# Performance work log

Hardware: AMD Instinct MI355X
Metric: run time of the kernel (lower is better)

The kernel has to match this reference:

```python
"""Hybrid parallel-head-group decoder trunk (4 layers), causal over all positions.

Per layer:
  h   = RMSNorm(x) * (1 + scale1(c)) + shift1(c)                      (adaLN)
  z   = h @ W_in      single combined projection, columns partitioned into
        [FoX q,k,v,forget | NSA q, k/v per branch (cmp, slc, win), branch gates | conv GLU a,g]
  mix = concat(FoX heads (12), NSA heads (12), Conformer-conv channel groups (8))
  x   = x + gate1(c) * (mix @ W_out)
  h   = RMSNorm(x) * (1 + scale2(c)) + shift2(c)
  x   = x + gate2(c) * (relu(h @ W1)^2 @ W2)
Output: RMSNorm(x) with a final gain.
Inputs: x (BATCH, SEQ, D_MODEL) f32, c (BATCH, D_MODEL) f32, per-layer weights stacked on a
leading DEPTH axis, one T5 relative-position bias table (N_BUCKETS, N_NSA_HEADS) shared by all layers.
Returns (BATCH, SEQ, D_MODEL).
"""
import math
import jax, jax.numpy as jnp
from jax import lax
import numpy as np

D_MODEL = 2048
BATCH = 2
SEQ = 4096
DEPTH = 4

HEAD_DIM = 64
D_MIX = D_MODEL
N_MIX_HEADS = D_MIX // HEAD_DIM
N_CONV_GROUPS = N_MIX_HEADS // 4
N_FOX_HEADS = (N_MIX_HEADS - N_CONV_GROUPS) // 2
N_NSA_HEADS = N_MIX_HEADS - N_CONV_GROUPS - N_FOX_HEADS
NSA_GROUP = 4
N_NSA_KV = N_NSA_HEADS // NSA_GROUP
D_FOX = N_FOX_HEADS * HEAD_DIM
D_NSA = N_NSA_HEADS * HEAD_DIM
D_NSA_KV = N_NSA_KV * HEAD_DIM
D_CONV = N_CONV_GROUPS * HEAD_DIM
IN_SPLITS = (D_FOX, D_FOX, D_FOX, N_FOX_HEADS,
             D_NSA, D_NSA_KV, D_NSA_KV, D_NSA_KV, D_NSA_KV, D_NSA_KV, D_NSA_KV, 3 * N_NSA_HEADS,
             D_CONV, D_CONV)
D_IN = sum(IN_SPLITS)
D_FF = 4 * D_MODEL
Q_BLOCK = 128
CMP_LEN = 32
CMP_STRIDE = 16
SEL_LEN = 64
N_SEL = 16
WINDOW = 512
CONV_WIDTH = 31
N_BUCKETS = 32
MAX_DISTANCE = 128
EPS = 1e-6
NEG = -1e30
BIG = 1e9


def rms_norm(x, g):
    xf = x.astype(jnp.float32)
    y = xf * lax.rsqrt(jnp.mean(xf * xf, axis=-1, keepdims=True) + EPS)
    return (y * g.astype(jnp.float32)).astype(x.dtype)


def layer_norm(x, g, b):
    xf = x.astype(jnp.float32)
    mu = jnp.mean(xf, axis=-1, keepdims=True)
    var = jnp.mean(jnp.square(xf - mu), axis=-1, keepdims=True)
    y = (xf - mu) * lax.rsqrt(var + EPS) * g.astype(jnp.float32) + b.astype(jnp.float32)
    return y.astype(x.dtype)


def masked_softmax(s, mask):
    p = jax.nn.softmax(jnp.where(mask, s, NEG), axis=-1)
    return jnp.where(mask, p, 0.0)


def t5_bucket(dist):
    n = jnp.maximum(dist, 0)
    max_exact = N_BUCKETS // 2
    nf = jnp.maximum(n, 1).astype(jnp.float32)
    large = max_exact + (jnp.log(nf / max_exact) / math.log(MAX_DISTANCE / max_exact)
                         * (N_BUCKETS - max_exact)).astype(jnp.int32)
    large = jnp.minimum(large, N_BUCKETS - 1)
    return jnp.where(n < max_exact, n, large)


def qk_bias(table, dist):
    q_len, k_len = dist.shape
    b = table[t5_bucket(dist)]
    return b.reshape(q_len, k_len, N_NSA_KV, NSA_GROUP).transpose(2, 3, 0, 1)


def fox_attention(q, k, v, log_f):
    """Forgetting attention. q,k,v (B,S,H,Dh); log_f (B,S,H) f32. logit += F[t] - F[s]."""
    B, S, H, Dh = q.shape
    scale = Dh ** -0.5
    Fh = jnp.cumsum(log_f, axis=1).transpose(0, 2, 1)
    kpos = jnp.arange(S)

    def block(i):
        t0 = i * Q_BLOCK
        qpos = t0 + jnp.arange(Q_BLOCK)
        qb = lax.dynamic_slice_in_dim(q, t0, Q_BLOCK, axis=1)
        Fq = lax.dynamic_slice_in_dim(Fh, t0, Q_BLOCK, axis=2)
        s = jnp.einsum('bqhd,bkhd->bhqk', qb, k, preferred_element_type=jnp.float32) * scale
        s = s + Fq[..., :, None] - Fh[..., None, :]
        p = masked_softmax(s, kpos[None, :] <= qpos[:, None])
        return jnp.einsum('bhqk,bkhd->bqhd', p.astype(v.dtype), v)

    out = lax.map(block, jnp.arange(S // Q_BLOCK))
    return out.transpose(1, 0, 2, 3, 4).reshape(B, S, H * Dh)


def nsa_attention(q, kc, vc, ks, vs, kw, vw, gates, w_cmp_k, w_cmp_v, pos_cmp, rel_bias):
    """Native sparse attention. q (B,S,H,Dh); k*/v* (B,S,G,Dh) per branch; gates (B,S,3H)."""
    B, S, H, Dh = q.shape
    G, R = N_NSA_KV, NSA_GROUP
    scale = Dh ** -0.5
    n_cmp = (S - CMP_LEN) // CMP_STRIDE + 1
    n_sel = S // SEL_LEN
    n_top = min(N_SEL, n_sel)
    T = n_top * SEL_LEN
    cidx = jnp.arange(n_cmp)[:, None] * CMP_STRIDE + jnp.arange(CMP_LEN)[None, :]
    cmp_end = cidx[:, -1]
    pos = pos_cmp[None, None, :, None, :]
    k_cmp = jnp.einsum('bnlgd,lde->bnge', kc[:, cidx] + pos, w_cmp_k)
    v_cmp = jnp.einsum('bnlgd,lde->bnge', vc[:, cidx] + pos, w_cmp_v)
    sel_start = jnp.arange(n_sel) * SEL_LEN
    overlap = ((cidx[:, 0][:, None] < sel_start[None, :] + SEL_LEN)
               & (cmp_end[:, None] >= sel_start[None, :])).astype(jnp.float32)
    ks_t = ks.transpose(0, 2, 1, 3)
    vs_t = vs.transpose(0, 2, 1, 3)
    pad = ((0, 0), (WINDOW, 0), (0, 0), (0, 0))
    kw_pad = jnp.pad(kw, pad)
    vw_pad = jnp.pad(vw, pad)
    table = rel_bias.astype(jnp.float32)
    tbl_g = table.reshape(N_BUCKETS, G, R).transpose(1, 0, 2)
    gates = gates.reshape(B, S, H, 3)
    gather = jax.vmap(jax.vmap(lambda a, ix: a[ix]))
    lookup = jax.vmap(lambda tb, bk: tb[bk], in_axes=(0, 1), out_axes=1)
    j = jnp.arange(n_sel)

    def block(i):
        t0 = i * Q_BLOCK
        qpos = t0 + jnp.arange(Q_BLOCK)
        qg = lax.dynamic_slice_in_dim(q, t0, Q_BLOCK, axis=1).reshape(B, Q_BLOCK, G, R, Dh)
        gb = lax.dynamic_slice_in_dim(gates, t0, Q_BLOCK, axis=1).reshape(B, Q_BLOCK, G, R, 3)
        s_c = jnp.einsum('bqgrd,bngd->bgrqn', qg, k_cmp, preferred_element_type=jnp.float32) * scale
        s_c = s_c + qk_bias(table, qpos[:, None] - cmp_end[None, :])
        p_c = masked_softmax(s_c, cmp_end[None, :] <= qpos[:, None])
        o_c = jnp.einsum('bgrqn,bngd->bqgrd', p_c.astype(v_cmp.dtype), v_cmp)
        imp = jnp.einsum('bgrqn,nj->bgqj', p_c, overlap)
        cur = qpos // SEL_LEN
        forced = (j[None, :] == 0) | (j[None, :] == cur[:, None]) | (j[None, :] == cur[:, None] - 1)
        valid = sel_start[None, :] <= qpos[:, None]
        imp = jnp.where(forced, BIG, jnp.where(valid, imp, NEG))
        _, top = lax.top_k(imp, n_top)
        tok = (top[..., None] * SEL_LEN + jnp.arange(SEL_LEN)).reshape(B, G, Q_BLOCK, T)
        flat = tok.reshape(B, G, Q_BLOCK * T)
        k_sel = gather(ks_t, flat).reshape(B, G, Q_BLOCK, T, Dh)
        v_sel = gather(vs_t, flat).reshape(B, G, Q_BLOCK, T, Dh)
        b_sel = lookup(tbl_g, t5_bucket(qpos[None, None, :, None] - tok))
        s_s = jnp.einsum('bqgrd,bgqtd->bgrqt', qg, k_sel, preferred_element_type=jnp.float32) * scale
        s_s = s_s + b_sel.transpose(0, 1, 4, 2, 3)
        p_s = masked_softmax(s_s, (tok <= qpos[None, None, :, None])[:, :, None])
        o_s = jnp.einsum('bgrqt,bgqtd->bqgrd', p_s.astype(v_sel.dtype), v_sel)
        kwb = lax.dynamic_slice_in_dim(kw_pad, t0, WINDOW + Q_BLOCK, axis=1)
        vwb = lax.dynamic_slice_in_dim(vw_pad, t0, WINDOW + Q_BLOCK, axis=1)
        kpos = t0 - WINDOW + jnp.arange(WINDOW + Q_BLOCK)
        dist = qpos[:, None] - kpos[None, :]
        s_w = jnp.einsum('bqgrd,bkgd->bgrqk', qg, kwb, preferred_element_type=jnp.float32) * scale
        s_w = s_w + qk_bias(table, dist)
        p_w = masked_softmax(s_w, (dist >= 0) & (dist < WINDOW) & (kpos[None, :] >= 0))
        o_w = jnp.einsum('bgrqk,bkgd->bqgrd', p_w.astype(vwb.dtype), vwb)
        g = jax.nn.sigmoid(gb.astype(jnp.float32))
        out = g[..., 0:1] * o_c + g[..., 1:2] * o_s + g[..., 2:3] * o_w
        return out.astype(q.dtype)

    out = lax.map(block, jnp.arange(S // Q_BLOCK))
    return out.transpose(1, 0, 2, 3, 4, 5).reshape(B, S, H * Dh)


def conformer_conv(a, gate, w_dw, b_dw, ln_g, ln_b):
    """GLU -> causal depthwise conv (width 31) -> LayerNorm over channels -> swish. (B,S,C)."""
    u = a * jax.nn.sigmoid(gate)
    y = lax.conv_general_dilated(u, w_dw[:, None, :], window_strides=(1,),
                                 padding=[(CONV_WIDTH - 1, 0)],
                                 dimension_numbers=('NWC', 'WIO', 'NWC'),
                                 feature_group_count=u.shape[-1])
    y = layer_norm(y + b_dw, ln_g, ln_b)
    return jax.nn.silu(y)


def split_in(z):
    pts = np.cumsum(np.array(IN_SPLITS))[:-1].tolist()
    return jnp.split(z, pts, axis=-1)


def setup_inputs(seed: int = 0) -> dict:
    key = jax.random.key(seed)
    ks = jax.random.split(key, 24)
    n = jax.random.normal
    f32 = jnp.float32
    L, Dh = CMP_LEN, HEAD_DIM
    return {
        "x": n(ks[0], (BATCH, SEQ, D_MODEL), f32),
        "c": n(ks[1], (BATCH, D_MODEL), f32),
        "w_mod": n(ks[2], (DEPTH, D_MODEL, 6 * D_MODEL), f32) * (0.5 * D_MODEL ** -0.5),
        "b_mod": n(ks[3], (DEPTH, 6 * D_MODEL), f32) * 0.02,
        "norm1_g": 1.0 + 0.05 * n(ks[4], (DEPTH, D_MODEL), f32),
        "w_in": n(ks[5], (DEPTH, D_MODEL, D_IN), f32) * D_MODEL ** -0.5,
        "b_f": jax.random.uniform(ks[6], (DEPTH, N_FOX_HEADS), f32, 3.0, 6.0),
        "w_cmp_k": n(ks[7], (DEPTH, L, Dh, Dh), f32) * (L * Dh) ** -0.5,
        "w_cmp_v": n(ks[8], (DEPTH, L, Dh, Dh), f32) * (L * Dh) ** -0.5,
        "pos_cmp": n(ks[9], (DEPTH, L, Dh), f32) * 0.5,
        "conv_w": n(ks[10], (DEPTH, CONV_WIDTH, D_CONV), f32) * CONV_WIDTH ** -0.5,
        "conv_b": n(ks[11], (DEPTH, D_CONV), f32) * 0.02,
        "conv_ln_g": 1.0 + 0.05 * n(ks[12], (DEPTH, D_CONV), f32),
        "conv_ln_b": n(ks[13], (DEPTH, D_CONV), f32) * 0.02,
        "w_out": n(ks[14], (DEPTH, D_MIX, D_MODEL), f32) * D_MIX ** -0.5,
        "norm2_g": 1.0 + 0.05 * n(ks[15], (DEPTH, D_MODEL), f32),
        "w_mlp1": n(ks[16], (DEPTH, D_MODEL, D_FF), f32) * D_MODEL ** -0.5,
        "w_mlp2": n(ks[17], (DEPTH, D_FF, D_MODEL), f32) * D_FF ** -0.5,
        "rel_bias": n(ks[18], (N_BUCKETS, N_NSA_HEADS), f32) * 0.5,
        "final_g": 1.0 + 0.05 * n(ks[19], (D_MODEL,), f32),
    }


def reference(x, c, w_mod, b_mod, norm1_g, w_in, b_f, w_cmp_k, w_cmp_v, pos_cmp,
              conv_w, conv_b, conv_ln_g, conv_ln_b, w_out, norm2_g, w_mlp1, w_mlp2,
              rel_bias, final_g):
    B, S, _ = x.shape
    c_act = jax.nn.silu(c)
    for l in range(DEPTH):
        mod = (c_act @ w_mod[l] + b_mod[l])[:, None, :]
        sh1, sc1, g1, sh2, sc2, g2 = jnp.split(mod, 6, axis=-1)
        h = rms_norm(x, norm1_g[l]) * (1.0 + sc1) + sh1
        (fq, fk, fv, ff, nq, kc, vc, ksl, vsl, kwn, vwn, ng, ca, cg) = split_in(h @ w_in[l])
        hd = lambda t: t.reshape(B, S, -1, HEAD_DIM)
        log_f = jax.nn.log_sigmoid(ff.astype(jnp.float32) + b_f[l].astype(jnp.float32))
        o_fox = fox_attention(hd(fq), hd(fk), hd(fv), log_f)
        o_nsa = nsa_attention(hd(nq), hd(kc), hd(vc), hd(ksl), hd(vsl), hd(kwn), hd(vwn), ng,
                              w_cmp_k[l], w_cmp_v[l], pos_cmp[l], rel_bias)
        o_conv = conformer_conv(ca, cg, conv_w[l], conv_b[l], conv_ln_g[l], conv_ln_b[l])
        mixed = jnp.concatenate([o_fox, o_nsa, o_conv], axis=-1)
        x = x + g1 * (mixed @ w_out[l])
        h = rms_norm(x, norm2_g[l]) * (1.0 + sc2) + sh2
        x = x + g2 * (jnp.square(jax.nn.relu(h @ w_mlp1[l])) @ w_mlp2[l])
    return rms_norm(x, final_g)
```

## Files before the change

### kernel.hip

```cpp
#include <hip/hip_runtime.h>
#include <cstdio>
#include <cstdint>
#include <math.h>
#define MK_MODE 0
namespace pg8 {
#define PG8_LAS __attribute__((address_space(3)))
typedef unsigned short bf16_t;
typedef short bf16x8 __attribute__((ext_vector_type(8)));
typedef float f32x4 __attribute__((ext_vector_type(4)));
typedef unsigned u32x4 __attribute__((ext_vector_type(4)));
constexpr int BM = 256, BK = 64, HALF = 128, HTB = HALF * BK * 2  , STAGE_BYTES = 8 * HTB, NXCD = 8, WGM = 8;

__host__ __device__ __forceinline__ int lds_byte(int r, int c) { const int st = (r >> 4) * 2 + (c >> 5), rr = r & 15, cc = c & 31, ob = rr * 64 + cc * 2; return st * 1024 + (ob ^ (((ob >> 9) & 1) << 5)); }
__host__ __device__ __forceinline__ void stage_rc(int b, int& R, int& C) { const int st = b / 1024, sb = b % 1024, swz = sb ^ (((sb >> 9) & 1) << 5); R = (st >> 1) * 16 + swz / 64; C = (st & 1) * 32 + (swz % 64) / 2; }
__host__ __device__ __forceinline__ int perm32(int rho) { const int n = rho >> 4, i = rho & 15; return 8 * (i >> 2) + 4 * n + (i & 3); }

struct Unit { int pm, pn; };
struct Gemm { const bf16_t* A; const bf16_t* Bt; int M, N, K; };

struct StaticOrder {
    int nM, nN, nwg, G, c;
    __host__ __device__ void init(int M, int N, int G_, int c_) { nM = M / BM; nN = N / BM; nwg = nM * nN; G = G_; c = c_; }
    __host__ __device__ bool next(int i, Unit& u) const {
        const long L = (long)i * G + c; if (L >= nwg) return false;
        int wgid = (int)L; { const int q = nwg / NXCD, r = nwg % NXCD, xcd = wgid % NXCD, off = wgid / NXCD; wgid = (xcd < r ? xcd * (q + 1) : r * (q + 1) + (xcd - r) * q) + off; }
        const int nig = WGM * nN, gid = wgid / nig, fm = gid * WGM, gsz = (nM - fm) < WGM ? (nM - fm) : WGM;
        u.pm = fm + ((wgid % nig) % gsz); u.pn = (wgid % nig) / gsz; return true;
    }
    __device__ __forceinline__ void a_ready(const Unit&) const {}
    __device__ __forceinline__ void done(const Unit&) const {}
};

__device__ __forceinline__ unsigned cvt_pk_bf16(float lo, float hi) { unsigned r; asm volatile("v_cvt_pk_bf16_f32 %0, %1, %2" : "=v"(r) : "v"(lo), "v"(hi)); return r; }
typedef float f32x2 __attribute__((ext_vector_type(2)));
struct EpiZ {
    static constexpr bool PERM = true, AFTER_DRAIN = false;
    bf16_t* O; int ldc; unsigned scale_mask; float sc;
    __device__ __forceinline__ void operator()(const f32x4 (&acc)[2][2][4][2], const Unit& u, int wr, int wc, int fr, int fq) const {
        const int row0 = u.pm * BM + wr * 64 + fr; const int col0 = u.pn * BM + wc * 32 + 8 * fq;
        const float s = ((scale_mask >> u.pn) & 1u) ? sc : 1.f;
#pragma unroll
        for (int ai = 0; ai < 2; ++ai)
#pragma unroll
            for (int m = 0; m < 4; ++m) { bf16_t* rowp = O + (size_t)(row0 + ai * HALF + m * 16) * ldc + col0;
#pragma unroll
                for (int bj = 0; bj < 2; ++bj) { const f32x4 v0 = acc[ai][bj][m][0] * s, v1 = acc[ai][bj][m][1] * s;
                    u32x4 w; w.x = cvt_pk_bf16(v0[0], v0[1]); w.y = cvt_pk_bf16(v0[2], v0[3]); w.z = cvt_pk_bf16(v1[0], v1[1]); w.w = cvt_pk_bf16(v1[2], v1[3]);
                    *(u32x4*)(rowp + bj * HALF) = w; } }
    }
};
struct EpiRelu2 {
    static constexpr bool PERM = true, AFTER_DRAIN = false;
    bf16_t* O; int ldc;
    __device__ __forceinline__ void operator()(const f32x4 (&acc)[2][2][4][2], const Unit& u, int wr, int wc, int fr, int fq) const {
        const int row0 = u.pm * BM + wr * 64 + fr; const int col0 = u.pn * BM + wc * 32 + 8 * fq;
#pragma unroll
        for (int ai = 0; ai < 2; ++ai)
#pragma unroll
            for (int m = 0; m < 4; ++m) { bf16_t* rowp = O + (size_t)(row0 + ai * HALF + m * 16) * ldc + col0;
#pragma unroll
                for (int bj = 0; bj < 2; ++bj) { f32x4 v0 = acc[ai][bj][m][0], v1 = acc[ai][bj][m][1];
#pragma unroll
                    for (int i = 0; i < 4; ++i) { v0[i] = v0[i] > 0.f ? v0[i] : 0.f; v1[i] = v1[i] > 0.f ? v1[i] : 0.f; }
                    v0 = v0 * v0; v1 = v1 * v1;
                    u32x4 w; w.x = cvt_pk_bf16(v0[0], v0[1]); w.y = cvt_pk_bf16(v0[2], v0[3]); w.z = cvt_pk_bf16(v1[0], v1[1]); w.w = cvt_pk_bf16(v1[2], v1[3]);
                    *(u32x4*)(rowp + bj * HALF) = w; } }
    }
};
struct EpiResGate {
    static constexpr bool PERM = false, AFTER_DRAIN = false;
    const float* base; float* out; int ldc; const float* gate; int gpitch; int rows_per_batch;
    __device__ __forceinline__ void operator()(const f32x4 (&acc)[2][2][4][2], const Unit& u, int wr, int wc, int fr, int fq) const {
        const int col0 = u.pn * BM + wc * 32 + 4 * fq; const int b = (u.pm * BM) / rows_per_batch;
        f32x4 gv[2][2];
#pragma unroll
        for (int bj = 0; bj < 2; ++bj)
#pragma unroll
            for (int n = 0; n < 2; ++n) gv[bj][n] = *(const f32x4*)(gate + (size_t)b * gpitch + col0 + bj * HALF + n * 16);
#pragma unroll
        for (int ai = 0; ai < 2; ++ai)
#pragma unroll
            for (int m = 0; m < 4; ++m) { const size_t off = (size_t)(u.pm * BM + ai * HALF + wr * 64 + m * 16 + fr) * ldc + col0;
#pragma unroll
                for (int bj = 0; bj < 2; ++bj)
#pragma unroll
                    for (int n = 0; n < 2; ++n) { const f32x4 bs = *(const f32x4*)(base + off + bj * HALF + n * 16);
                        *(f32x4*)(out + off + bj * HALF + n * 16) = bs + gv[bj][n] * acc[ai][bj][m][n]; }
                if (m & 1) asm volatile("" ::: "memory"); }
    }
};
template <class Epi, class Sched, bool ALIGN_EPI = false, bool SP2 = false>
__device__ __forceinline__ void gemm_phase(PG8_LAS unsigned char* lds, const Gemm g, const Sched& S, const Epi& E) {
    int tid_ = threadIdx.x; asm volatile("" : "+v"(tid_));
    const int tid = tid_, wid = __builtin_amdgcn_readfirstlane(tid >> 6), lane = tid & 63, wr = wid >> 2, wc = wid & 3, fr = lane & 15, fq = lane >> 4;
    const int K = g.K, nt = K / BK;
    unsigned voffA[2], voffB[2];
#pragma unroll
    for (int i = 0; i < 2; ++i) { int R, C; stage_rc(tid * 16 + i * 8192, R, C); const int Rb = Epi::PERM ? ((R & ~31) + perm32(R & 31)) : R;
        voffA[i] = (unsigned)(R * K + C) * 2u; voffB[i] = (unsigned)(Rb * K + C) * 2u; }
    const size_t kstep = (size_t)(BK * 2);
    const size_t hstep = (size_t)HALF * K * 2;
    const size_t tstep = 2 * hstep;
    const unsigned ldsw = (unsigned)wid * 1024u;
    const int aoff = lds_byte(wr * 64 + fr, fq * 8), boff = lds_byte(wc * 32 + fr, fq * 8);
#define PG8_SA(b, h) (((b) * 2 + (h)) * HTB)
#define PG8_SB(b, h) ((4 + (b) * 2 + (h)) * HTB)
#define PG8_STAGE(bufoff, gbase, voff) do { _Pragma("unroll") for (int _i = 0; _i < 2; ++_i) \
        __builtin_amdgcn_global_load_lds((const unsigned*)((const char*)(gbase) + (voff)[_i]), (PG8_LAS unsigned*)(lds + (bufoff) + ldsw + _i * 8192), 16, 0, 0); } while (0)
#define PG8_LDA(dst, b, h) do { _Pragma("unroll") for (int m = 0; m < 4; ++m) _Pragma("unroll") for (int k = 0; k < 2; ++k) dst[m][k] = *(const PG8_LAS bf16x8*)(lds + PG8_SA(b, h) + aoff + m * 2048 + k * 1024); } while (0)
#define PG8_LDB(dst, b, h) do { _Pragma("unroll") for (int n = 0; n < 2; ++n) _Pragma("unroll") for (int k = 0; k < 2; ++k) dst[n][k] = *(const PG8_LAS bf16x8*)(lds + PG8_SB(b, h) + boff + n * 2048 + k * 1024); } while (0)
#define PG8_MMA(ai, bj, At, Bt) do { __builtin_amdgcn_s_setprio(1); _Pragma("unroll") for (int m = 0; m < 4; ++m) _Pragma("unroll") for (int n = 0; n < 2; ++n) _Pragma("unroll") for (int k = 0; k < 2; ++k) \
        acc[ai][bj][m][n] = __builtin_amdgcn_mfma_f32_16x16x32_bf16(Bt[n][k], At[m][k], acc[ai][bj][m][n], 0, 0, 0); __builtin_amdgcn_s_setprio(0); } while (0)
#define PG8_WAIT_V(n) asm volatile("s_waitcnt vmcnt(" #n ")" ::: "memory")
#define PG8_WAIT_L(n) asm volatile("s_waitcnt lgkmcnt(" #n ")" ::: "memory")
#define PG8_BAR __builtin_amdgcn_s_barrier()
#define PG8_SCHED __builtin_amdgcn_sched_barrier(0)
    Unit cur, nxt; int ui = 0;
    if (!S.next(0, cur)) return;
    f32x4 acc[2][2][4][2];
#pragma unroll
    for (int a = 0; a < 2; ++a)
#pragma unroll
        for (int b = 0; b < 2; ++b)
#pragma unroll
            for (int m = 0; m < 4; ++m)
#pragma unroll
                for (int n = 0; n < 2; ++n) acc[a][b][m][n] = (f32x4){0.f, 0.f, 0.f, 0.f};
    bf16x8 At[4][2], B0[2][2], B1[2][2];
    const char* cA = (const char*)g.A + (size_t)cur.pm * tstep; const char* cB = (const char*)g.Bt + (size_t)cur.pn * tstep;
    S.a_ready(cur);
    if constexpr (SP2) {
        PG8_STAGE(PG8_SB(0, 0), cB, voffB); PG8_STAGE(PG8_SB(0, 1), cB + hstep, voffB); PG8_STAGE(PG8_SA(0, 0), cA, voffA); PG8_STAGE(PG8_SA(0, 1), cA + hstep, voffA);
        if (wr == 1) PG8_BAR;
        PG8_WAIT_V(2); PG8_BAR;
        PG8_STAGE(PG8_SB(1, 0), cB + kstep, voffB); PG8_STAGE(PG8_SA(1, 0), cA + kstep, voffA); PG8_STAGE(PG8_SB(1, 1), cB + hstep + kstep, voffB);
        PG8_WAIT_V(6); PG8_BAR;
    } else {
        PG8_STAGE(PG8_SB(0, 0), cB, voffB); PG8_STAGE(PG8_SA(0, 0), cA, voffA); PG8_STAGE(PG8_SB(0, 1), cB + hstep, voffB); PG8_STAGE(PG8_SA(0, 1), cA + hstep, voffA);
        if (wr == 1) PG8_BAR;
        PG8_WAIT_V(4); PG8_BAR;
        PG8_STAGE(PG8_SB(1, 0), cB + kstep, voffB); PG8_STAGE(PG8_SA(1, 0), cA + kstep, voffA); PG8_STAGE(PG8_SB(1, 1), cB + hstep + kstep, voffB);
        PG8_WAIT_V(6); PG8_BAR;
    }
    for (;;) {
        const bool has_next = S.next(ui + 1, nxt);
        const char* nA = has_next ? (const char*)g.A + (size_t)nxt.pm * tstep : cA; const char* nB = has_next ? (const char*)g.Bt + (size_t)nxt.pn * tstep : cB;
        for (int t = 0; t < nt; t += 2) {
            const bool last = (t == nt - 2);
            const char* a1 = cA + (size_t)(t + 1) * kstep;
            const char* a2 = last ? nA : cA + (size_t)(t + 2) * kstep; const char* b2 = last ? nB : cB + (size_t)(t + 2) * kstep;
            const char* a3 = a2 + kstep; const char* b3 = b2 + kstep;
            if (last && has_next) S.a_ready(nxt);
            if constexpr (SP2) {
            PG8_LDB(B0, 0, 0); PG8_LDB(B1, 0, 1); PG8_SCHED; PG8_LDA(At, 0, 0); PG8_STAGE(PG8_SA(1, 1), a1 + hstep, voffA);
            PG8_WAIT_V(8); PG8_WAIT_L(0); PG8_BAR; PG8_MMA(0, 0, At, B0); PG8_MMA(0, 1, At, B1); PG8_BAR; PG8_SCHED;
            PG8_LDA(At, 0, 1); PG8_STAGE(PG8_SB(0, 0), b2, voffB); PG8_STAGE(PG8_SB(0, 1), b2 + hstep, voffB); PG8_STAGE(PG8_SA(0, 0), a2, voffA);
            PG8_WAIT_V(8); PG8_WAIT_L(0); PG8_BAR; PG8_MMA(1, 0, At, B0); PG8_MMA(1, 1, At, B1); PG8_BAR; PG8_SCHED;
            PG8_LDB(B0, 1, 0); PG8_LDB(B1, 1, 1); PG8_SCHED; PG8_LDA(At, 1, 0); PG8_STAGE(PG8_SA(0, 1), a2 + hstep, voffA);
            PG8_WAIT_V(8); PG8_WAIT_L(0); PG8_BAR; PG8_MMA(0, 0, At, B0); PG8_MMA(0, 1, At, B1); PG8_BAR; PG8_SCHED;
            PG8_LDA(At, 1, 1); PG8_STAGE(PG8_SB(1, 0), b3, voffB); PG8_STAGE(PG8_SB(1, 1), b3 + hstep, voffB); PG8_STAGE(PG8_SA(1, 0), a3, voffA);
            PG8_WAIT_V(8); PG8_WAIT_L(0); PG8_BAR; PG8_MMA(1, 0, At, B0); PG8_MMA(1, 1, At, B1); PG8_BAR; PG8_SCHED;
            } else {
            PG8_LDB(B0, 0, 0); PG8_SCHED; PG8_LDA(At, 0, 0); PG8_STAGE(PG8_SA(1, 1), a1 + hstep, voffA);
            PG8_WAIT_L(8); PG8_BAR; PG8_WAIT_L(0); PG8_MMA(0, 0, At, B0); PG8_BAR; PG8_SCHED;
            PG8_LDB(B1, 0, 1); PG8_STAGE(PG8_SB(0, 0), b2, voffB);
            PG8_BAR; PG8_WAIT_L(0); PG8_MMA(0, 1, At, B1); PG8_BAR;
            PG8_LDA(At, 0, 1); PG8_STAGE(PG8_SA(0, 0), a2, voffA);
            PG8_BAR; PG8_WAIT_L(0); PG8_MMA(1, 0, At, B0); PG8_BAR; PG8_SCHED;
            PG8_STAGE(PG8_SB(0, 1), b2 + hstep, voffB);
            PG8_WAIT_V(6); PG8_BAR; PG8_MMA(1, 1, At, B1); PG8_BAR;
            PG8_LDB(B0, 1, 0); PG8_SCHED; PG8_LDA(At, 1, 0); PG8_STAGE(PG8_SA(0, 1), a2 + hstep, voffA);
            PG8_WAIT_L(8); PG8_BAR; PG8_WAIT_L(0); PG8_MMA(0, 0, At, B0); PG8_BAR; PG8_SCHED;
            PG8_LDB(B1, 1, 1); PG8_STAGE(PG8_SB(1, 0), b3, voffB);
            PG8_BAR; PG8_WAIT_L(0); PG8_MMA(0, 1, At, B1); PG8_BAR;
            PG8_LDA(At, 1, 1); PG8_STAGE(PG8_SA(1, 0), a3, voffA);
            PG8_BAR; PG8_WAIT_L(0); PG8_MMA(1, 0, At, B0); PG8_BAR; PG8_SCHED;
            PG8_STAGE(PG8_SB(1, 1), b3 + hstep, voffB);
            PG8_WAIT_V(6); PG8_BAR; PG8_MMA(1, 1, At, B1); PG8_BAR;
            }
        }
        if constexpr (ALIGN_EPI) { if (wr == 0) PG8_BAR; }
        if constexpr (!Epi::AFTER_DRAIN) { E(acc, cur, wr, wc, fr, fq); S.done(cur); }
        if (!has_next) break;
#pragma unroll
        for (int a = 0; a < 2; ++a)
#pragma unroll
            for (int b = 0; b < 2; ++b)
#pragma unroll
                for (int m = 0; m < 4; ++m)
#pragma unroll
                    for (int n = 0; n < 2; ++n) acc[a][b][m][n] = (f32x4){0.f, 0.f, 0.f, 0.f};
        cur = nxt; cA = nA; cB = nB; ++ui;
        if constexpr (ALIGN_EPI) { if (wr == 1) PG8_BAR; }
    }
    PG8_WAIT_V(0);
    if constexpr (!ALIGN_EPI) { if (wr == 0) PG8_BAR; }
    PG8_BAR;
    if constexpr (Epi::AFTER_DRAIN) { E.fused(acc, cur, wr, wc, fr, fq, lds, wid, lane); S.done(cur); }
#undef PG8_SA
#undef PG8_SB
#undef PG8_STAGE
#undef PG8_LDA
#undef PG8_LDB
#undef PG8_MMA
#undef PG8_WAIT_V
#undef PG8_WAIT_L
#undef PG8_BAR
#undef PG8_SCHED
}
}
constexpr int NWAVES = 8;
constexpr int NB = 2, SEQ = 4096, DM = 2048, NL = 4, MTOK = NB * SEQ, DIN = 5296, DFF = 8192, MODW = 6 * DM;
constexpr int ZP = 5376;
constexpr int Z_FQ = 0, Z_FK = 768, Z_FV = 1536, Z_NQ = 2304, Z_KC = 3072, Z_VC = 3264, Z_KS = 3456, Z_VS = 3648, Z_KW = 3840, Z_VW = 4032, Z_FF = 4224, Z_NG = 4236, Z_CA = 4352, Z_CG = 4864;
__host__ __device__ constexpr int zsrc(int n) {
    return n < 2304 ? n : n < 3072 ? 2316 + (n - 2304) : n < 4224 ? 3084 + (n - 3072) : n < 4236 ? 2304 + (n - 4224) : n < 4272 ? n : n < 4352 ? -1 : 4272 + (n - 4352);
}
constexpr unsigned Z_QTILES = 0xE07u;
constexpr float LOG2E = 1.4426950408889634f;
constexpr float QSCALE = 0.125f * LOG2E;
constexpr float RMS_EPS = 1e-6f;
constexpr int PH_PRO = 0, PH_FIN = 1, PH_L0 = 2, PH_PER_LAYER = 8, PH_FINAL = PH_L0 + NL * PH_PER_LAYER, NPH = PH_FINAL + 1;
enum { LP_NORM1 = 0, LP_GIN = 1, LP_PRE = 2, LP_ATTN = 3, LP_GOUT = 4, LP_NORM2 = 5, LP_G1 = 6, LP_G2 = 7 };
constexpr size_t MiB = 1u << 20;
constexpr size_t WS_CTL = 0, CTL_ZERO_BYTES = 1 * MiB;
constexpr size_t WS_WIN = 1 * MiB, WS_WOUT = 85 * MiB, WS_W1 = 117 * MiB, WS_W2 = 245 * MiB;
constexpr size_t WS_MODP = 373 * MiB, WS_MOD = 379 * MiB, WS_LUT = 380 * MiB, WS_WCT = 381 * MiB;
constexpr size_t WS_X = 384 * MiB, WS_XN = 448 * MiB, WS_Z = 480 * MiB, WS_MIX = 564 * MiB, WS_HB = 596 * MiB;
constexpr size_t WS_F2 = 724 * MiB, WS_KCMP = 725 * MiB, WS_VCMP = 725 * MiB + 256 * 1024;
constexpr size_t WS_DBG = 728 * MiB;
constexpr size_t WS_END = 760 * MiB;
static_assert((size_t)NL * ZP * DM * 2 == 84 * MiB && (size_t)MTOK * ZP * 2 == 84 * MiB && (size_t)MTOK * DFF * 2 == 128 * MiB, "ws map");
constexpr int MOD_KCH = 16;
constexpr int CW_TMO = 0, CW_CODE = 1, CW_BAR = 4096, CW_Q = 8192;
constexpr int RING_OFF = 0, RING_BYTES = 131072, LDSCTL_OFF = RING_BYTES, MISC_OFF = LDSCTL_OFF + 320, LDS_BYTES = 147456;

#define GAS __attribute__((address_space(1)))
#define LAS __attribute__((address_space(3)))
typedef unsigned short bf16;
typedef unsigned v4u __attribute__((ext_vector_type(4)));
typedef unsigned v2u __attribute__((ext_vector_type(2)));
typedef float f32x4 __attribute__((ext_vector_type(4)));
typedef float f32x16 __attribute__((ext_vector_type(16)));
typedef short bf16x8 __attribute__((ext_vector_type(8)));
typedef short s16x4 __attribute__((ext_vector_type(4)));
typedef GAS unsigned gu32;
#define RLX_AGENT __ATOMIC_RELAXED, __HIP_MEMORY_SCOPE_AGENT
#define LDS_WAIT() asm volatile("s_waitcnt lgkmcnt(0)" ::: "memory")
#define VM_WAIT() asm volatile("s_waitcnt vmcnt(0)" ::: "memory")
__device__ __forceinline__ unsigned pk2(float lo, float hi) { unsigned r; asm volatile("v_cvt_pk_bf16_f32 %0, %1, %2" : "=v"(r) : "v"(lo), "v"(hi)); return r; }
__device__ __forceinline__ float bf_lo(unsigned w) { return __uint_as_float(w << 16); }
__device__ __forceinline__ float bf_hi(unsigned w) { return __uint_as_float(w & 0xffff0000u); }
__device__ __forceinline__ float bf1(bf16 h) { return __uint_as_float((unsigned)h << 16); }
__device__ __forceinline__ float sigm(float x) { return 1.f / (1.f + __expf(-x)); }
__device__ __forceinline__ float wave_sum(float v) {
#pragma unroll
    for (int o = 1; o < 64; o <<= 1) v += __shfl_xor(v, o);
    return v;
}
__device__ __forceinline__ int t5_bucket(int dist) {
    int n = dist > 0 ? dist : 0;
    if (n < 16) return n;
    int large = 16 + (int)(logf((float)n / 16.0f) / 2.0794415416798357f * 16.0f);
    return large < 31 ? large : 31;
}
#define XB_TMO      128
#define XB_XCNT(j)  (256  + 64 * (j))
#define XB_XSUB(j)  (1280 + 64 * (j))
#define XB_XGEN(j)  (2304 + 64 * (j))
#define XB_TOP      3328
#define XB_TOPGEN   3392
#define XCD_BAR_WORDS 3456
#define XB_SPIN_CAP (1u << 18)

__device__ __forceinline__ unsigned xb_ld(unsigned* p)              { return __hip_atomic_load(p, __ATOMIC_RELAXED, __HIP_MEMORY_SCOPE_AGENT); }
__device__ __forceinline__ unsigned xb_add(unsigned* p, unsigned v) { return __hip_atomic_fetch_add(p, v, __ATOMIC_RELAXED, __HIP_MEMORY_SCOPE_AGENT); }
__device__ __forceinline__ unsigned xb_xcc_id() { return (unsigned)__builtin_amdgcn_s_getreg((3 << 11) | 20) & 0xFu; }
#define XB_SPIN(cond, bar) do { unsigned _sp = 0; while (cond) { __builtin_amdgcn_s_sleep(1); \
    if ((++_sp & 255u) == 0u) { if (xb_ld(&(bar)[XB_TMO])) break; if (_sp > XB_SPIN_CAP) { atomicAdd(&(bar)[XB_TMO], 1u); break; } } } } while (0)

struct XcdBarrier {
    unsigned* bar; unsigned x;
    volatile LAS unsigned* st;
};

__device__ __forceinline__ XcdBarrier xcd_barrier_post(unsigned* bar, volatile LAS unsigned* st) {
    XcdBarrier b; b.bar = bar; b.x = xb_xcc_id(); b.st = st;
    if (threadIdx.x == 0) (void)xb_add(&bar[XB_XCNT(b.x)], 1u);
    return b;
}
__device__ __forceinline__ void xcd_barrier_complete(unsigned* bar, unsigned x, unsigned& nloc, unsigned& nx) {
    const unsigned G = gridDim.x * gridDim.y * gridDim.z;
    unsigned sum, cnt, mine, sp = 0u;
    for (;;) {
        sum = 0u; cnt = 0u; mine = 0u;
#pragma unroll
        for (unsigned j = 0; j < 16; ++j) { const unsigned c = xb_ld(&bar[XB_XCNT(j)]); sum += c; cnt += (c > 0u) ? 1u : 0u; mine = (j == x) ? c : mine; }
        if (sum == G) break;
        __builtin_amdgcn_s_sleep(1);
        if ((++sp & 255u) == 0u) { if (xb_ld(&bar[XB_TMO])) break; if (sp > XB_SPIN_CAP) { atomicAdd(&bar[XB_TMO], 1u); break; } }
    }
    nloc = mine > 0u ? mine : 1u; nx = cnt > 0u ? cnt : 1u;
}

__device__ __forceinline__ void xcd_barrier(const XcdBarrier& b) {
    asm volatile("s_waitcnt vmcnt(0)" ::: "memory");
    __syncthreads();
    if (threadIdx.x == 0) {
        unsigned* bar = b.bar; unsigned bx_ = b.x;
        asm volatile("" : "+s"(bar), "+s"(bx_));
        __builtin_amdgcn_s_waitcnt(0);
        unsigned nloc = b.st[0], nx = b.st[1];
        if (nloc == 0u) { xcd_barrier_complete(bar, bx_, nloc, nx); b.st[0] = nloc; b.st[1] = nx; }
        const unsigned old = xb_add(&bar[XB_XSUB(bx_)], 1u);
        const unsigned gen = old / nloc;
        if (old + 1u == (gen + 1u) * nloc) {
            __builtin_amdgcn_fence(__ATOMIC_RELEASE, "agent");
            asm volatile("s_waitcnt vmcnt(0)" ::: "memory");
            const unsigned og = xb_add(&bar[XB_TOP], 1u);
            const unsigned tg = og / nx;
            if (og + 1u == (tg + 1u) * nx) xb_add(&bar[XB_TOPGEN], 1u);
            else XB_SPIN(xb_ld(&bar[XB_TOPGEN]) == tg, bar);
            __builtin_amdgcn_fence(__ATOMIC_ACQUIRE, "agent");
            xb_add(&bar[XB_XGEN(bx_)], 1u);
            asm volatile("s_waitcnt vmcnt(0)" ::: "memory");
        } else {
            XB_SPIN(xb_ld(&bar[XB_XGEN(bx_)]) == gen, bar);
            __builtin_amdgcn_fence(__ATOMIC_ACQUIRE, "agent");
            asm volatile("s_waitcnt vmcnt(0)" ::: "memory");
        }
    }
    __syncthreads();
}
struct Frame {
    LAS unsigned char* lds;
    volatile LAS unsigned* MISC;
    gu32* ctl;
    int tid, lane, wave, gw, ngw;
    unsigned char* ws;
};
struct Args { const float* in[20]; float* out; unsigned char* ws; int ph_lo, ph_hi, flags, pad; };
typedef const __attribute__((address_space(4))) Args* KA;
__device__ __forceinline__ KA kargs() { KA p = (KA)__builtin_amdgcn_kernarg_segment_ptr(); asm volatile("" : "+s"(p)); return p; }
enum { IN_X = 0, IN_C, IN_WMOD, IN_BMOD, IN_N1G, IN_WIN, IN_BF, IN_WCK, IN_WCV, IN_POS, IN_CW, IN_CB, IN_CLG, IN_CLB, IN_WOUT, IN_N2G, IN_W1, IN_W2, IN_RELB, IN_FING };
enum { FL_FOX = 1, FL_NSA = 2, FL_PRE = 4 };

template <bool PERM> __device__ __forceinline__ void tr_item(const float* W, int K, int N, bf16* WT, LAS float* scr, int kb, int nb, int lane) {
    const int k0 = 64 * kb, n0 = 32 * nb; const int nd = n0 + (lane & 31); const int sc = PERM ? zsrc(nd) : nd;
    const float* src = W + (size_t)(k0 + (lane >> 5)) * N + (sc >= 0 ? sc : 0);
    float v[32];
#pragma unroll
    for (int i = 0; i < 32; ++i) v[i] = src[(size_t)(2 * i) * N];
#pragma unroll
    for (int i = 0; i < 32; ++i) scr[(2 * i + (lane >> 5)) * 33 + (lane & 31)] = sc >= 0 ? v[i] : 0.f;
    LDS_WAIT(); asm volatile("" ::: "memory");
    const int c = lane & 7;
#pragma unroll
    for (int j = 0; j < 4; ++j) { const int n = (lane >> 3) + 8 * j; const LAS float* s = scr + (8 * c) * 33 + n;
        v4u o; o.x = pk2(s[0 * 33], s[1 * 33]); o.y = pk2(s[2 * 33], s[3 * 33]); o.z = pk2(s[4 * 33], s[5 * 33]); o.w = pk2(s[6 * 33], s[7 * 33]);
        *(GAS v4u*)(WT + (size_t)(n0 + n) * K + k0 + 8 * c) = o; }
    LDS_WAIT(); asm volatile("" ::: "memory");
}
constexpr int IT_MOD = NL * 48 * MOD_KCH;
constexpr int IT_TIN = (DM / 64) * (ZP / 32), IT_TOUT = (DM / 64) * (DM / 32), IT_T1 = (DM / 64) * (DFF / 32), IT_T2 = (DFF / 64) * (DM / 32), IT_TL = IT_TIN + IT_TOUT + IT_T1 + IT_T2;
constexpr int IT_WCT = NL * 2 * 32, IT_TOTAL = IT_MOD + NL * IT_TL + IT_WCT + 1;
constexpr int PRO_CACT_OFF = 8 * 8448;

__device__ __forceinline__ void p_prologue(Frame& F, KA A) {
    LAS float* scr = (LAS float*)(F.lds + RING_OFF + F.wave * 8448);
    LAS float* cact = (LAS float*)(F.lds + RING_OFF + PRO_CACT_OFF);
    for (int i = F.tid; i < 2 * DM; i += NWAVES * 64) { const float v = A->in[IN_C][i]; cact[i] = v * sigm(v); }
    LDS_WAIT(); __syncthreads();
    bf16* WIN = (bf16*)(F.ws + WS_WIN); bf16* WOUT = (bf16*)(F.ws + WS_WOUT); bf16* W1 = (bf16*)(F.ws + WS_W1); bf16* W2 = (bf16*)(F.ws + WS_W2);
    float* MODP = (float*)(F.ws + WS_MODP);
    for (int it = F.gw; it < IT_TOTAL; it += F.ngw) {
        int r = it;
        if (r < IT_MOD) {
            const int kc = r % MOD_KCH, cg = (r / MOD_KCH) % 48, l = r / (MOD_KCH * 48); constexpr int KCL = DM / MOD_KCH;
            const float* w = A->in[IN_WMOD] + ((size_t)l * DM + KCL * kc) * MODW + 256 * cg + 4 * F.lane;
            f32x4 a0 = {0.f, 0.f, 0.f, 0.f}, a1 = {0.f, 0.f, 0.f, 0.f};
#pragma unroll 16
            for (int k = 0; k < KCL; ++k) { const f32x4 wv = *(const GAS f32x4*)(w + (size_t)k * MODW); a0 += wv * cact[KCL * kc + k]; a1 += wv * cact[DM + KCL * kc + k]; }
            *(GAS f32x4*)(MODP + ((size_t)(kc * NL + l) * 2 + 0) * MODW + 256 * cg + 4 * F.lane) = a0;
            *(GAS f32x4*)(MODP + ((size_t)(kc * NL + l) * 2 + 1) * MODW + 256 * cg + 4 * F.lane) = a1;
            continue; }
        r -= IT_MOD;
        if (r < NL * IT_TL) { const int l = r / IT_TL; r %= IT_TL;
            if (r < IT_TIN) { tr_item<true>(A->in[IN_WIN] + (size_t)l * DM * DIN, DM, DIN, WIN + (size_t)l * ZP * DM, scr, r / (ZP / 32), r % (ZP / 32), F.lane); continue; } r -= IT_TIN;
            if (r < IT_TOUT) { tr_item<false>(A->in[IN_WOUT] + (size_t)l * DM * DM, DM, DM, WOUT + (size_t)l * DM * DM, scr, r / (DM / 32), r % (DM / 32), F.lane); continue; } r -= IT_TOUT;
            if (r < IT_T1) { tr_item<false>(A->in[IN_W1] + (size_t)l * DM * DFF, DM, DFF, W1 + (size_t)l * DFF * DM, scr, r / (DFF / 32), r % (DFF / 32), F.lane); continue; } r -= IT_T1;
            tr_item<false>(A->in[IN_W2] + (size_t)l * DFF * DM, DFF, DM, W2 + (size_t)l * DM * DFF, scr, r / (DM / 32), r % (DM / 32), F.lane); continue; }
        r -= NL * IT_TL;
        if (r < IT_WCT) {
            const int lp = r % 32, kv = (r / 32) & 1, l = r / 64;
            const float* w = A->in[kv ? IN_WCV : IN_WCK] + ((size_t)(l * 32 + lp) * 64) * 64 + F.lane;
            bf16* o = (bf16*)(F.ws + WS_WCT) + ((size_t)((l * 2 + kv) * 32 + lp) * 64 + F.lane) * 64;
#pragma unroll
            for (int d8 = 0; d8 < 8; ++d8) { float x[8];
#pragma unroll
                for (int i = 0; i < 8; ++i) x[i] = w[(size_t)(8 * d8 + i) * 64];
                v4u q; q.x = pk2(x[0], x[1]); q.y = pk2(x[2], x[3]); q.z = pk2(x[4], x[5]); q.w = pk2(x[6], x[7]);
                *(GAS v4u*)(o + 8 * d8) = q; }
            continue; }
        {
            float* LUT = (float*)(F.ws + WS_LUT);
            for (int i = F.lane; i < 12 * 128; i += 64) { const int h = i / 128, d = i % 128; LUT[i] = A->in[IN_RELB][t5_bucket(d) * 12 + h] * LOG2E; }
        }
    }
}
__device__ __forceinline__ void p_modfin(Frame& F, KA A) {
    const float* MODP = (const float*)(F.ws + WS_MODP); float* MOD = (float*)(F.ws + WS_MOD);
    for (int i = F.gw * 64 + F.lane; i < NL * 2 * MODW; i += F.ngw * 64) { const int j = i % MODW, l = i / (2 * MODW);
        float s = A->in[IN_BMOD][l * MODW + j];
#pragma unroll
        for (int kc = 0; kc < MOD_KCH; ++kc) s += MODP[(size_t)kc * NL * 2 * MODW + i];
        MOD[i] = s; }
}
__device__ __forceinline__ void p_norm(Frame& F, const float* xin, const float* gain, const float* modl, int sh_off, int sc_off, bf16* XN) {
    for (int row = F.gw; row < MTOK; row += F.ngw) { const int b = row / SEQ;
        const GAS f32x4* xr = (const GAS f32x4*)(xin + (size_t)row * DM) + F.lane;
        f32x4 v[8]; float ss = 0.f;
#pragma unroll
        for (int j = 0; j < 8; ++j) { v[j] = xr[64 * j]; ss += (v[j].x * v[j].x + v[j].y * v[j].y) + (v[j].z * v[j].z + v[j].w * v[j].w); }
        const float rs = rsqrtf(wave_sum(ss) * (1.f / DM) + RMS_EPS);
        const float* mb = modl + (size_t)b * MODW;
        GAS v2u* o8 = (GAS v2u*)(XN + (size_t)row * DM) + F.lane;
#pragma unroll
        for (int j = 0; j < 8; ++j) { const int col = 4 * (F.lane + 64 * j);
            const f32x4 g4 = *(const GAS f32x4*)(gain + col), sc4 = *(const GAS f32x4*)(mb + sc_off + col), sh4 = *(const GAS f32x4*)(mb + sh_off + col);
            const f32x4 y = v[j] * rs * g4 * (sc4 + 1.f) + sh4;
            v2u w; w.x = pk2(y.x, y.y); w.y = pk2(y.z, y.w); o8[64 * j] = w; }
    }
}
__device__ __forceinline__ void p_final(Frame& F, const float* xin, const float* gain, float* out) {
    for (int row = F.gw; row < MTOK; row += F.ngw) {
        const GAS f32x4* xr = (const GAS f32x4*)(xin + (size_t)row * DM) + F.lane;
        f32x4 v[8]; float ss = 0.f;
#pragma unroll
        for (int j = 0; j < 8; ++j) { v[j] = xr[64 * j]; ss += (v[j].x * v[j].x + v[j].y * v[j].y) + (v[j].z * v[j].z + v[j].w * v[j].w); }
        const float rs = rsqrtf(wave_sum(ss) * (1.f / DM) + RMS_EPS);
        GAS f32x4* o = (GAS f32x4*)(out + (size_t)row * DM) + F.lane;
#pragma unroll
        for (int j = 0; j < 8; ++j) { const f32x4 g4 = *(const GAS f32x4*)(gain + 4 * (F.lane + 64 * j)); o[64 * j] = v[j] * rs * g4; }
    }
}
__device__ __forceinline__ void pre_compress_unit(Frame& F, KA A, int l, int u) {
    const int kv = u & 1, mt = (u >> 1) & 7, bg = u >> 4, b = bg / 3, g = bg % 3;
    const int w = F.wave, nb = w & 1, part = (w >> 1) & 1, kh = w >> 2, m = F.lane & 31, hi = F.lane >> 5;
    const int mb = 32 * mt + m + part;
    const bf16* Z = (const bf16*)(F.ws + WS_Z);
    const bf16* zp = Z + (size_t)(b * SEQ + 16 * (mb < 256 ? mb : 0)) * ZP + (kv ? Z_VC : Z_KC) + g * 64 + 8 * hi;
    const float* posp = A->in[IN_POS] + (size_t)l * 32 * 64 + (16 * part) * 64 + 8 * hi;
    const bf16* wt = (const bf16*)(F.ws + WS_WCT) + ((size_t)((l * 2 + kv) * 32 + 16 * part) * 64 + 32 * nb + m) * 64 + 8 * hi;
    f32x16 acc = {};
    for (int ll = 8 * kh; ll < 8 * kh + 8; ++ll) {
#pragma unroll
        for (int d0 = 0; d0 < 64; d0 += 16) {
            v4u az = *(const GAS v4u*)(zp + (size_t)ll * ZP + d0); if (mb >= 256) az = (v4u){0u, 0u, 0u, 0u};
            const f32x4 p0 = *(const GAS f32x4*)(posp + ll * 64 + d0), p1 = *(const GAS f32x4*)(posp + ll * 64 + d0 + 4);
            v4u aw; aw.x = pk2(bf_lo(az.x) + p0.x, bf_hi(az.x) + p0.y); aw.y = pk2(bf_lo(az.y) + p0.z, bf_hi(az.y) + p0.w);
            aw.z = pk2(bf_lo(az.z) + p1.x, bf_hi(az.z) + p1.y); aw.w = pk2(bf_lo(az.w) + p1.z, bf_hi(az.w) + p1.w);
            const v4u bw = *(const GAS v4u*)(wt + (size_t)ll * 64 * 64 + d0);
            acc = __builtin_amdgcn_mfma_f32_32x32x16_bf16(__builtin_bit_cast(bf16x8, aw), __builtin_bit_cast(bf16x8, bw), acc, 0, 0, 0);
        }
    }
    LAS float* red = (LAS float*)(F.lds + RING_OFF);
#pragma unroll
    for (int r = 0; r < 16; ++r) { const int mloc = (r & 3) + 8 * (r >> 2) + 4 * hi; red[w * 1024 + mloc * 32 + m] = acc[r]; }
    LDS_WAIT(); __syncthreads();
    { const int mloc = F.tid >> 4, e4 = (F.tid & 15) * 4, nb2 = e4 >> 5, el = e4 & 31;
      f32x4 s = {0.f, 0.f, 0.f, 0.f};
#pragma unroll
      for (int q = 0; q < 4; ++q) s += *(const LAS f32x4*)(red + (nb2 + 2 * q) * 1024 + mloc * 32 + el);
      bf16* dst = (bf16*)(F.ws + (kv ? WS_VCMP : WS_KCMP)) + ((size_t)(b * 3 + g) * 256 + 32 * mt + mloc) * 64 + e4;
      v2u o; o.x = pk2(s.x, s.y); o.y = pk2(s.z, s.w); *(GAS v2u*)dst = o; }
    LDS_WAIT(); __syncthreads();
}
__device__ __forceinline__ float logsig(float x) { return x >= 0.f ? -log1pf(expf(-x)) : x - log1pf(expf(x)); }
__device__ __forceinline__ void pre_cumsum(Frame& F, KA A, int l, int b) {
    const bf16* Z = (const bf16*)(F.ws + WS_Z); float* NF2 = (float*)(F.ws + WS_F2);
    const float* bfp = A->in[IN_BF] + l * 12;
    float bfv[12], run[12];
#pragma unroll
    for (int h = 0; h < 12; ++h) { bfv[h] = bfp[h]; run[h] = 0.f; }
    const int t0 = F.tid * 8;
    for (int i = 0; i < 8; ++i) { const GAS v2u* p = (const GAS v2u*)(Z + (size_t)(b * SEQ + t0 + i) * ZP + Z_FF); const v2u a = p[0], c = p[1], d = p[2];
        const unsigned wv[6] = {a.x, a.y, c.x, c.y, d.x, d.y};
#pragma unroll
        for (int h2 = 0; h2 < 6; ++h2) { run[2 * h2] += logsig(bf_lo(wv[h2]) + bfv[2 * h2]); run[2 * h2 + 1] += logsig(bf_hi(wv[h2]) + bfv[2 * h2 + 1]); } }
    LAS float* wt = (LAS float*)(F.lds + RING_OFF + 40960);
    float off[12];
#pragma unroll
    for (int h = 0; h < 12; ++h) { float v = run[h];
#pragma unroll
        for (int o = 1; o < 64; o <<= 1) { const float n = __shfl_up(v, o); if (F.lane >= o) v += n; }
        if (F.lane == 63) wt[F.wave * 12 + h] = v;
        off[h] = v - run[h]; }
    LDS_WAIT(); __syncthreads();
#pragma unroll
    for (int h = 0; h < 12; ++h) { float s = 0.f; for (int w2 = 0; w2 < F.wave; ++w2) s += wt[w2 * 12 + h]; off[h] += s; }
    for (int i = 0; i < 8; ++i) { const GAS v2u* p = (const GAS v2u*)(Z + (size_t)(b * SEQ + t0 + i) * ZP + Z_FF); const v2u a = p[0], c = p[1], d = p[2];
        const unsigned wv[6] = {a.x, a.y, c.x, c.y, d.x, d.y};
#pragma unroll
        for (int h2 = 0; h2 < 6; ++h2) { off[2 * h2] += logsig(bf_lo(wv[h2]) + bfv[2 * h2]); off[2 * h2 + 1] += logsig(bf_hi(wv[h2]) + bfv[2 * h2 + 1]);
            NF2[(size_t)(b * 12 + 2 * h2) * SEQ + t0 + i] = -LOG2E * off[2 * h2]; NF2[(size_t)(b * 12 + 2 * h2 + 1) * SEQ + t0 + i] = -LOG2E * off[2 * h2 + 1]; } }
    LDS_WAIT(); __syncthreads();
}
constexpr int CONV_W_OFF = 49152, CONV_TOK = 4;
__device__ __forceinline__ void pre_conv(Frame& F, KA A, int l) {
    const bf16* Z = (const bf16*)(F.ws + WS_Z); bf16* MIX = (bf16*)(F.ws + WS_MIX);
    LAS float* cw = (LAS float*)(F.lds + RING_OFF + CONV_W_OFF);
    { const float* src = A->in[IN_CW] + (size_t)l * 31 * 512; for (int i = F.tid; i < 31 * 512 / 4; i += NWAVES * 64) ((LAS f32x4*)cw)[i] = ((const GAS f32x4*)src)[i]; }
    LDS_WAIT(); __syncthreads();
    const int c0 = 8 * F.lane;
    float cb[8], lg[8], lb[8];
#pragma unroll
    for (int i = 0; i < 8; ++i) { cb[i] = A->in[IN_CB][l * 512 + c0 + i]; lg[i] = A->in[IN_CLG][l * 512 + c0 + i]; lb[i] = A->in[IN_CLB][l * 512 + c0 + i]; }
    for (int it = F.gw; it < MTOK / CONV_TOK; it += F.ngw) {
        const int b = it / (SEQ / CONV_TOK), t1 = (it % (SEQ / CONV_TOK)) * CONV_TOK;
        float acc[CONV_TOK][8];
#pragma unroll
        for (int o = 0; o < CONV_TOK; ++o)
#pragma unroll
            for (int i = 0; i < 8; ++i) acc[o][i] = 0.f;
        for (int tin = (t1 - 30 > 0 ? t1 - 30 : 0); tin < t1 + CONV_TOK; ++tin) {
            const bf16* zr = Z + (size_t)(b * SEQ + tin) * ZP + c0;
            const v4u av = *(const GAS v4u*)(zr + Z_CA), gv = *(const GAS v4u*)(zr + Z_CG);
            float u[8];
            u[0] = bf_lo(av.x) * sigm(bf_lo(gv.x)); u[1] = bf_hi(av.x) * sigm(bf_hi(gv.x)); u[2] = bf_lo(av.y) * sigm(bf_lo(gv.y)); u[3] = bf_hi(av.y) * sigm(bf_hi(gv.y));
            u[4] = bf_lo(av.z) * sigm(bf_lo(gv.z)); u[5] = bf_hi(av.z) * sigm(bf_hi(gv.z)); u[6] = bf_lo(av.w) * sigm(bf_lo(gv.w)); u[7] = bf_hi(av.w) * sigm(bf_hi(gv.w));
#pragma unroll
            for (int o = 0; o < CONV_TOK; ++o) { const int k = tin - (t1 + o) + 30;
                if (k >= 0 && k <= 30) { const f32x4 w0 = *(const LAS f32x4*)(cw + k * 512 + c0), w1 = *(const LAS f32x4*)(cw + k * 512 + c0 + 4);
                    acc[o][0] += w0.x * u[0]; acc[o][1] += w0.y * u[1]; acc[o][2] += w0.z * u[2]; acc[o][3] += w0.w * u[3];
                    acc[o][4] += w1.x * u[4]; acc[o][5] += w1.y * u[5]; acc[o][6] += w1.z * u[6]; acc[o][7] += w1.w * u[7]; } }
        }
#pragma unroll
        for (int o = 0; o < CONV_TOK; ++o) { float s = 0.f;
#pragma unroll
            for (int i = 0; i < 8; ++i) { acc[o][i] += cb[i]; s += acc[o][i]; }
            const float mu = wave_sum(s) * (1.f / 512.f); float q = 0.f;
#pragma unroll
            for (int i = 0; i < 8; ++i) { acc[o][i] -= mu; q += acc[o][i] * acc[o][i]; }
            const float rstd = rsqrtf(wave_sum(q) * (1.f / 512.f) + RMS_EPS);
            float y[8];
#pragma unroll
            for (int i = 0; i < 8; ++i) { const float yn = acc[o][i] * rstd * lg[i] + lb[i]; y[i] = yn * sigm(yn); }
            v4u w; w.x = pk2(y[0], y[1]); w.y = pk2(y[2], y[3]); w.z = pk2(y[4], y[5]); w.w = pk2(y[6], y[7]);
            *(GAS v4u*)(MIX + (size_t)(b * SEQ + t1 + o) * DM + 1536 + c0) = w; }
    }
}
__device__ __forceinline__ void p_pre(Frame& F, KA A, int l) {
    for (int u = blockIdx.x; u < 98; u += gridDim.x) { if (u < 96) pre_compress_unit(F, A, l, u); else pre_cumsum(F, A, l, u - 96); }
    pre_conv(F, A, l);
}
namespace att {
constexpr int SLOTB = 8192;
constexpr int A_K = 0, A_V = 2 * SLOTB, A_WS = 4 * SLOTB, A_OST = A_WS + 2048, A_F = A_OST + 32768, A_IMP = A_F + 16384, A_SEL = A_IMP + 16384, A_LUT = A_SEL + 512,
              A_LINV = A_LUT + 6144, A_IMP2 = A_LINV + 1024, A_Q = A_IMP2 + 64 * 65 * 4, A_END = A_Q + 64;
constexpr int A_IMPRAW = A_OST;
static_assert(A_IMPRAW + 65536 == A_SEL && A_END <= RING_BYTES, "attention LDS map");
enum { MODE_FOX = 0, MODE_SEL = 1, MODE_WIN = 2, MODE_CMPA = 3, MODE_CMPB = 4 };
struct BrP { int tq, ti, lutoff, tdiag; unsigned long long sel; float b31; };
#define ATT_NEG (-INFINITY)
__device__ __forceinline__ int crow(int r, int hi) { return (r & 3) + 8 * (r >> 2) + 4 * hi; }
__device__ __forceinline__ void glds16(const void* gsrc, unsigned lds_dst) { unsigned keep;
    asm volatile("s_mov_b32 %0, m0\n\ts_mov_b32 m0, %2\n\ts_nop 0\n\tglobal_load_lds_dwordx4 %1, off\n\ts_mov_b32 m0, %0" : "=&s"(keep) : "v"(gsrc), "s"(lds_dst) : "memory"); }
#define ATT_WAIT_BAR0() asm volatile("s_waitcnt vmcnt(0) lgkmcnt(0)\n\ts_barrier" ::: "memory")
#define ATT_LBAR() asm volatile("s_waitcnt lgkmcnt(0)\n\ts_barrier" ::: "memory")
__device__ __forceinline__ float xhalf_max(float m) { auto rr = __builtin_amdgcn_permlane32_swap(__float_as_uint(m), __float_as_uint(m), false, false); return fmaxf(__uint_as_float(rr[0]), __uint_as_float(rr[1])); }
__device__ __forceinline__ float xhalf_sum(float m) { auto rr = __builtin_amdgcn_permlane32_swap(__float_as_uint(m), __float_as_uint(m), false, false); return __uint_as_float(rr[0]) + __uint_as_float(rr[1]); }
__device__ __forceinline__ void qkt(f32x16& p0, f32x16& p1, const LAS unsigned char* kb, const bf16x8 (&qr)[4]) {
    const f32x16 z = {};
#pragma unroll
    for (int d0 = 0; d0 < 4; ++d0) {
        const bf16x8 b0 = *(const LAS bf16x8*)(kb + d0 * 2048), b1 = *(const LAS bf16x8*)(kb + d0 * 2048 + 512);
        p0 = __builtin_amdgcn_mfma_f32_32x32x16_bf16(b0, qr[d0], d0 ? p0 : z, 0, 0, 0);
        p1 = __builtin_amdgcn_mfma_f32_32x32x16_bf16(b1, qr[d0], d0 ? p1 : z, 0, 0, 0); }
}
__device__ __forceinline__ void pv(f32x16 (&o)[2], int vb, bf16x8 pa0, bf16x8 pa1, bf16x8 pa2, bf16x8 pa3) {
#pragma unroll
    for (int d0 = 0; d0 < 2; ++d0) { s16x4 lo[4], hi[4];
#pragma unroll
        for (int ks = 0; ks < 4; ++ks) {
            asm volatile("ds_read_b64_tr_b16 %0,%1 offset:%c2" : "=&v"(lo[ks]) : "v"(vb), "i"(d0 * 4096 + ks * 1024) : "memory");
            asm volatile("ds_read_b64_tr_b16 %0,%1 offset:%c2" : "=&v"(hi[ks]) : "v"(vb), "i"(d0 * 4096 + ks * 1024 + 512) : "memory"); }
        asm volatile("s_waitcnt lgkmcnt(0)" ::: "memory"); __builtin_amdgcn_sched_barrier(0);
#define ATT_PK(k) (bf16x8){lo[k][0], lo[k][1], lo[k][2], lo[k][3], hi[k][0], hi[k][1], hi[k][2], hi[k][3]}
        o[d0] = __builtin_amdgcn_mfma_f32_32x32x16_bf16(pa0, ATT_PK(0), o[d0], 0, 0, 0);
        o[d0] = __builtin_amdgcn_mfma_f32_32x32x16_bf16(pa1, ATT_PK(1), o[d0], 0, 0, 0);
        o[d0] = __builtin_amdgcn_mfma_f32_32x32x16_bf16(pa2, ATT_PK(2), o[d0], 0, 0, 0);
        o[d0] = __builtin_amdgcn_mfma_f32_32x32x16_bf16(pa3, ATT_PK(3), o[d0], 0, 0, 0);
#undef ATT_PK
    }
}
__device__ __forceinline__ void o_rowscale(f32x16 (&o)[2], LAS float* wsf, float f, int r32, int hi, bool accumulate, f32x16 (&acc)[2]) {
    if (hi == 0) wsf[r32] = f;
    LDS_WAIT();
#pragma unroll
    for (int a = 0; a < 4; ++a) { const f32x4 s = *(const LAS f32x4*)(wsf + 8 * a + 4 * hi);
#pragma unroll
        for (int i = 0; i < 4; ++i) {
            if (accumulate) { acc[0][4 * a + i] += o[0][4 * a + i] * s[i]; acc[1][4 * a + i] += o[1][4 * a + i] * s[i]; }
            else { o[0][4 * a + i] *= s[i]; o[1][4 * a + i] *= s[i]; } } }
    LDS_WAIT();
}
__device__ __forceinline__ void ot_update(LAS float* otw, f32x16 (&o)[2], LAS float* wsf, float f, int r32, int hi, int mode) {
    if (hi == 0) wsf[r32] = f;
    LDS_WAIT();
#pragma unroll
    for (int a = 0; a < 4; ++a) { const f32x4 s = *(const LAS f32x4*)(wsf + 8 * a + 4 * hi);
#pragma unroll
        for (int i = 0; i < 4; ++i)
#pragma unroll
            for (int d0 = 0; d0 < 2; ++d0) { LAS float* p = otw + (8 * a + 4 * hi + i) * 64 + 32 * d0 + r32; float v = o[d0][4 * a + i] * s[i];
                if (mode) v += *p;
                if (mode < 2) *p = v; else o[d0][4 * a + i] = v; } }
    LDS_WAIT();
}
template <int MODE>
__device__ __forceinline__ void run_branch(LAS unsigned char* lds, const bf16* Kg, const bf16* Vg, int pitch, int tb, int te, const bf16x8 (&qr)[4], f32x16 (&o)[2], float& m, float& l,
                                           const BrP P, int wid, int lane, LAS float* improw, bool want_imp, int tskip) {
    const int r32 = lane & 31, hi = lane >> 5;
    const unsigned lds0 = (unsigned)(uintptr_t)lds;
    const bf16* ksrc = Kg + (size_t)lane * pitch + wid * 8;
    const bf16* vsrc = Vg + (size_t)(16 * (wid & 3) + (lane >> 2)) * pitch + (wid >> 2) * 32 + (lane & 3) * 8;
    const unsigned kdst = lds0 + A_K + wid * 1024, vdst = lds0 + A_V + wid * 1024;
    const LAS unsigned char* kp0 = lds + A_K + hi * 1024 + r32 * 16;
    const int vb0 = (int)(lds0 + A_V) + ((lane >> 4) & 1) * 32 + (lane & 3) * 8 + (4 * hi + ((lane & 15) >> 2)) * 64;
    LAS float* wsf = (LAS float*)(lds + A_WS) + wid * 64;
    const LAS float* lut = (const LAS float*)(lds + A_LUT) + P.lutoff;
    float carry = 0.f;
    if (tb < te) { glds16(ksrc + (size_t)tb * 64 * pitch, (unsigned)__builtin_amdgcn_readfirstlane(kdst));
                   if (MODE != MODE_CMPA) glds16(vsrc + (size_t)tb * 64 * pitch, (unsigned)__builtin_amdgcn_readfirstlane(vdst)); }
    for (int t = tb; t < te; ++t) {
        const int cur = ((t - tb) & 1) * SLOTB;
        ATT_WAIT_BAR0();
        if (t + 1 < te) { glds16(ksrc + (size_t)(t + 1) * 64 * pitch, (unsigned)__builtin_amdgcn_readfirstlane(kdst + (cur ^ SLOTB)));
                          if (MODE != MODE_CMPA) glds16(vsrc + (size_t)(t + 1) * 64 * pitch, (unsigned)__builtin_amdgcn_readfirstlane(vdst + (cur ^ SLOTB))); }
        if (MODE == MODE_FOX && t > tskip) continue;
        f32x16 p0, p1; qkt(p0, p1, kp0 + cur, qr);
        if constexpr (MODE == MODE_FOX) {
            const LAS float* fb = (const LAS float*)(lds + A_F) + 64 * t + 4 * hi;
#pragma unroll
            for (int a = 0; a < 4; ++a) { const f32x4 v = *(const LAS f32x4*)(fb + 8 * a), w = *(const LAS f32x4*)(fb + 32 + 8 * a);
#pragma unroll
                for (int i = 0; i < 4; ++i) { p0[4 * a + i] += v[i]; p1[4 * a + i] += w[i]; } }
            if (t >= P.tdiag) { const int d0 = P.tq - 64 * t - 4 * hi;
#pragma unroll
                for (int r = 0; r < 16; ++r) { const int kk = (r & 3) + 8 * (r >> 2); if (kk > d0) p0[r] = ATT_NEG; if (kk + 32 > d0) p1[r] = ATT_NEG; } }
        }
        if constexpr (MODE == MODE_SEL || MODE == MODE_WIN) {
            const int d0 = P.tq - 64 * t - 4 * hi;
            if (t + 3 <= P.ti) {
#pragma unroll
                for (int r = 0; r < 16; ++r) { p0[r] += P.b31; p1[r] += P.b31; }
                if (MODE == MODE_WIN && t + 8 == P.ti) {
#pragma unroll
                    for (int r = 0; r < 16; ++r) { const int kk = (r & 3) + 8 * (r >> 2); if (d0 - kk > 511) p0[r] = ATT_NEG; if (d0 - kk - 32 > 511) p1[r] = ATT_NEG; } }
            } else {
#pragma unroll
                for (int r = 0; r < 16; ++r) { const int kk = (r & 3) + 8 * (r >> 2); const int di = d0 - kk, dj = di - 32;
                    p0[r] += lut[di < 0 ? 0 : (di > 127 ? 127 : di)]; p1[r] += lut[dj < 0 ? 0 : (dj > 127 ? 127 : dj)];
                    if (di < 0) p0[r] = ATT_NEG; if (dj < 0) p1[r] = ATT_NEG; } }
            if (MODE == MODE_SEL) { if (!((P.sel >> t) & 1ull)) {
#pragma unroll
                for (int r = 0; r < 16; ++r) { p0[r] = ATT_NEG; p1[r] = ATT_NEG; } } }
        }
        if constexpr (MODE == MODE_CMPA || MODE == MODE_CMPB) {
            const int e0 = P.tq - 31 - 1024 * t - 64 * hi;
#pragma unroll
            for (int r = 0; r < 16; ++r) { const int kk = (r & 3) + 8 * (r >> 2); const int di = e0 - 16 * kk, dj = di - 512;
                p0[r] += lut[di < 0 ? 0 : (di > 127 ? 127 : di)]; p1[r] += lut[dj < 0 ? 0 : (dj > 127 ? 127 : dj)];
                if (di < 0) p0[r] = ATT_NEG; if (dj < 0) p1[r] = ATT_NEG; }
        }
        float rm = fmaxf(p0[0], p1[0]);
#pragma unroll
        for (int r = 1; r < 16; ++r) rm = fmaxf(rm, fmaxf(p0[r], p1[r]));
        rm = xhalf_max(rm);
        if constexpr (MODE == MODE_CMPA) { m = fmaxf(m, rm); continue; }
        if constexpr (MODE != MODE_CMPB) {
            if (__any(rm > m + 8.f)) { const float mn = fmaxf(m, rm); const float al = __builtin_amdgcn_exp2f(m - mn); m = mn; l *= al; o_rowscale(o, wsf, al, r32, hi, false, o); }
        }
        float sum = 0.f;
#pragma unroll
        for (int r = 0; r < 16; ++r) { p0[r] = __builtin_amdgcn_exp2f(p0[r] - m); p1[r] = __builtin_amdgcn_exp2f(p1[r] - m); sum += p0[r] + p1[r]; }
        l += sum;
        if constexpr (MODE == MODE_CMPB) {
            if (want_imp) { float x[4], y[4];
#pragma unroll
                for (int a = 0; a < 4; ++a) { x[a] = __shfl_xor(p0[4 * a + 3], 32); y[a] = __shfl_xor(p1[4 * a + 3], 32); }
#pragma unroll
                for (int a = 0; a < 4; ++a) {
                    const float pr0 = hi ? x[a] : (a ? x[a > 0 ? a - 1 : 0] : carry), pr1 = hi ? y[a] : (a ? y[a > 0 ? a - 1 : 0] : x[3]);
                    improw[16 * t + 2 * a + hi] = (p0[4 * a] + p0[4 * a + 1]) + (p0[4 * a + 2] + p0[4 * a + 3]) + pr0;
                    improw[16 * t + 8 + 2 * a + hi] = (p1[4 * a] + p1[4 * a + 1]) + (p1[4 * a + 2] + p1[4 * a + 3]) + pr1; }
                carry = y[3]; }
        }
        v4u w0, w1, w2, w3;
        w0.x = pk2(p0[0], p0[1]); w0.y = pk2(p0[2], p0[3]); w0.z = pk2(p0[4], p0[5]); w0.w = pk2(p0[6], p0[7]);
        w1.x = pk2(p0[8], p0[9]); w1.y = pk2(p0[10], p0[11]); w1.z = pk2(p0[12], p0[13]); w1.w = pk2(p0[14], p0[15]);
        w2.x = pk2(p1[0], p1[1]); w2.y = pk2(p1[2], p1[3]); w2.z = pk2(p1[4], p1[5]); w2.w = pk2(p1[6], p1[7]);
        w3.x = pk2(p1[8], p1[9]); w3.y = pk2(p1[10], p1[11]); w3.z = pk2(p1[12], p1[13]); w3.w = pk2(p1[14], p1[15]);
        pv(o, vb0 + cur, __builtin_bit_cast(bf16x8, w0), __builtin_bit_cast(bf16x8, w1), __builtin_bit_cast(bf16x8, w2), __builtin_bit_cast(bf16x8, w3));
    }
    ATT_LBAR();
}
__device__ __forceinline__ void store_o(LAS bf16* stg, const f32x16 (&o)[2], bf16* dst, int pitch, int lane) {
    const int r32 = lane & 31, hi = lane >> 5;
#pragma unroll
    for (int r = 0; r < 16; ++r) { const int orow = crow(r, hi);
#pragma unroll
        for (int d0 = 0; d0 < 2; ++d0) stg[orow * 64 + d0 * 32 + r32] = (bf16)(pk2(o[d0][r], 0.f) & 0xffffu); }
    LDS_WAIT();
#pragma unroll
    for (int i = 0; i < 4; ++i) { const int row = i * 8 + (lane >> 3), ch = lane & 7; const v4u v = *(const LAS v4u*)(stg + row * 64 + ch * 8); *(GAS v4u*)(dst + (size_t)row * pitch + ch * 8) = v; }
    LDS_WAIT();
}
__device__ __forceinline__ void fox_unit(Frame& F, int b, int h, int qb) {
    int tid_ = F.tid; asm volatile("" : "+v"(tid_));
    LAS unsigned char* lds = F.lds + RING_OFF; const int wid = __builtin_amdgcn_readfirstlane(tid_ >> 6), lane = tid_ & 63, r32 = lane & 31, hi = lane >> 5;
    const bf16* Z = (const bf16*)(F.ws + WS_Z); bf16* MIX = (bf16*)(F.ws + WS_MIX);
    const int q0 = 256 * qb; const size_t rowbase = (size_t)b * SEQ;
    { const GAS f32x4* src = (const GAS f32x4*)((const float*)(F.ws + WS_F2) + (size_t)(b * 12 + h) * SEQ); LAS f32x4* dst = (LAS f32x4*)(lds + A_F);
      for (int i = F.tid; i < (q0 + 256) / 4; i += NWAVES * 64) dst[i] = src[i]; }
    bf16x8 qr[4]; const bf16* qp = Z + (rowbase + q0 + 32 * wid + r32) * ZP + Z_FQ + h * 64 + hi * 8;
#pragma unroll
    for (int d0 = 0; d0 < 4; ++d0) qr[d0] = *(const GAS bf16x8*)(qp + d0 * 16);
    f32x16 o[2]; o[0] = f32x16{}; o[1] = f32x16{}; float m = -1e30f, l = 0.f;
    BrP P; P.tq = q0 + 32 * wid + r32; P.ti = 0; P.lutoff = 0; P.tdiag = 4 * qb; P.sel = 0ull; P.b31 = 0.f;
    run_branch<MODE_FOX>(lds, Z + rowbase * ZP + Z_FK + h * 64, Z + rowbase * ZP + Z_FV + h * 64, ZP, 0, 4 * qb + 4, qr, o, m, l, P, wid, lane, nullptr, false, (q0 + 32 * wid + 31) >> 6);
    l = xhalf_sum(l);
    o_rowscale(o, (LAS float*)(lds + A_WS) + wid * 64, l > 0.f ? 1.f / l : 0.f, r32, hi, false, o);
    store_o((LAS bf16*)(lds + A_OST) + wid * 2048, o, MIX + (rowbase + q0 + 32 * wid) * DM + h * 64, DM, lane);
    ATT_LBAR();
}
__device__ __forceinline__ void nsa_unit(Frame& F, int b, int g, int ti) {
    int tid_ = F.tid; asm volatile("" : "+v"(tid_));
    LAS unsigned char* lds = F.lds + RING_OFF; const int wid = __builtin_amdgcn_readfirstlane(tid_ >> 6), lane = tid_ & 63, r32 = lane & 31, hi = lane >> 5;
    const bf16* Z = (const bf16*)(F.ws + WS_Z); bf16* MIX = (bf16*)(F.ws + WS_MIX);
    const int head = wid >> 1, h = g * 4 + head, tokl = 32 * (wid & 1) + r32, t0 = 64 * ti, tq = t0 + tokl; const size_t rowbase = (size_t)b * SEQ;
    LAS float* wsf = (LAS float*)(lds + A_WS) + wid * 64;
    const bf16* zq = Z + (rowbase + tq) * ZP;
    bf16x8 qr[4];
#pragma unroll
    for (int d0 = 0; d0 < 4; ++d0) qr[d0] = *(const GAS bf16x8*)(zq + Z_NQ + h * 64 + hi * 8 + d0 * 16);
    const float g0 = sigm(bf1(zq[Z_NG + h * 3 + 0])), g1 = sigm(bf1(zq[Z_NG + h * 3 + 1])), g2 = sigm(bf1(zq[Z_NG + h * 3 + 2]));
    if (F.tid < 128) ((LAS unsigned*)(lds + A_SEL))[F.tid] = 0u;
    LAS float* otw = (LAS float*)(lds + A_OST) + wid * 2048;
    BrP P; P.tq = tq; P.ti = ti; P.lutoff = h * 128; P.tdiag = 0; P.sel = 0ull; P.b31 = ((const LAS float*)(lds + A_LUT))[h * 128 + 127];
    const bool need_topk = ti >= 16;
    f32x16 oc[2]; oc[0] = f32x16{}; oc[1] = f32x16{}; float fc = 0.f;
#ifndef X_NSA_NO_CMP
    { const bf16* Kc = (const bf16*)(F.ws + WS_KCMP) + (size_t)(b * 3 + g) * 256 * 64; const bf16* Vc = (const bf16*)(F.ws + WS_VCMP) + (size_t)(b * 3 + g) * 256 * 64;
      const int nct = (4 * ti + 66) >> 6;
      float m = -1e30f, l = 0.f;
      run_branch<MODE_CMPA>(lds, Kc, Vc, 64, 0, nct, qr, oc, m, l, P, wid, lane, nullptr, false, 0);
      run_branch<MODE_CMPB>(lds, Kc, Vc, 64, 0, nct, qr, oc, m, l, P, wid, lane, (LAS float*)(lds + A_IMPRAW) + (head * 64 + tokl) * 64, need_topk, 0);
      l = xhalf_sum(l); const float linv = l > 0.f ? 1.f / l : 0.f;
      if (hi == 0) ((LAS float*)(lds + A_LINV))[head * 64 + tokl] = linv;
      fc = g0 * linv;
    }
#endif
    unsigned long long sel = (ti == 63) ? ~0ull : ((1ull << (ti + 1)) - 1ull);
#ifndef X_NSA_NO_TOPK
    if (need_topk) {
        ATT_LBAR();
        { const int tok = F.tid >> 3, jg = (F.tid & 7) * 8; const LAS float* raw = (const LAS float*)(lds + A_IMPRAW); const LAS float* li = (const LAS float*)(lds + A_LINV);
          LAS float* imp2 = (LAS float*)(lds + A_IMP2) + tok * 65;
#pragma unroll
          for (int j = 0; j < 8; ++j) { float s = 0.f;
#pragma unroll
              for (int r = 0; r < 4; ++r) s += raw[(r * 64 + tok) * 64 + jg + j] * li[r * 64 + tok];
              imp2[jg + j] = (jg + j <= ti) ? s : 0.f; } }
        ATT_LBAR();
        { const int tok = F.tid >> 3, jg = (F.tid & 7) * 8; const LAS float* imp2 = (const LAS float*)(lds + A_IMP2) + tok * 65;
          unsigned bits = 0u;
#pragma unroll
          for (int j = 0; j < 8; ++j) { const int jj = jg + j; bool on;
              if (jj > ti) on = false;
              else if (jj == 0 || jj + 1 >= ti) on = true;
              else { const float v = imp2[jj]; int rank = 3;
                  for (int k = 1; k + 1 < ti; ++k) { const float ov = imp2[k]; rank += (ov > v || (ov == v && k < jj)) ? 1 : 0; }
                  on = rank < 16; }
              bits |= on ? (1u << j) : 0u; }
          if (bits) (void)__hip_atomic_fetch_or((LAS unsigned*)(lds + A_SEL) + tok * 2 + (jg >> 5), bits << (jg & 31), __ATOMIC_RELAXED, __HIP_MEMORY_SCOPE_WORKGROUP); }
        ATT_LBAR();
        { const LAS unsigned* sp = (const LAS unsigned*)(lds + A_SEL) + tokl * 2; sel = (unsigned long long)sp[0] | ((unsigned long long)sp[1] << 32); }
    }
#endif
    ot_update(otw, oc, wsf, fc, r32, hi, 0);
#ifndef X_NSA_NO_SEL
    { f32x16 o[2]; o[0] = f32x16{}; o[1] = f32x16{}; float m = -1e30f, l = 0.f; P.sel = sel;
      run_branch<MODE_SEL>(lds, Z + rowbase * ZP + Z_KS + g * 64, Z + rowbase * ZP + Z_VS + g * 64, ZP, 0, ti + 1, qr, o, m, l, P, wid, lane, nullptr, false, 0);
      l = xhalf_sum(l); ot_update(otw, o, wsf, l > 0.f ? g1 / l : 0.f, r32, hi, 1); }
#endif
#ifndef X_NSA_NO_WIN
    { f32x16 o[2]; o[0] = f32x16{}; o[1] = f32x16{}; float m = -1e30f, l = 0.f;
      run_branch<MODE_WIN>(lds, Z + rowbase * ZP + Z_KW + g * 64, Z + rowbase * ZP + Z_VW + g * 64, ZP, ti >= 8 ? ti - 8 : 0, ti + 1, qr, o, m, l, P, wid, lane, nullptr, false, 0);
      l = xhalf_sum(l); ot_update(otw, o, wsf, l > 0.f ? g2 / l : 0.f, r32, hi, 2);
      store_o((LAS bf16*)otw, o, MIX + (rowbase + t0 + 32 * (wid & 1)) * DM + 768 + h * 64, DM, lane); }
#endif
    ATT_LBAR();
}
struct OrderTab { unsigned short v[768]; };
constexpr int fox_cost(int qb) { return 4 * (qb + 1) + 1; }
constexpr int nsa_cost(int i) { return (i + 1) + (i + 1 < 9 ? i + 1 : 9) + 2 * ((4 * i + 66) >> 6) + 3; }
constexpr OrderTab make_order() {
    OrderTab T{}; int n = 0;
    for (int c = 100; c >= 0; --c) {
        for (int qb = 0; qb < 16; ++qb) if (fox_cost(qb) == c) for (int bh = 0; bh < 24; ++bh) T.v[n++] = (unsigned short)((bh << 4) | qb);
        for (int i = 0; i < 64; ++i) if (nsa_cost(i) == c) for (int bg = 0; bg < 6; ++bg) T.v[n++] = (unsigned short)(0x8000 | (bg << 6) | i);
    }
    return T;
}
__device__ const OrderTab g_order = make_order();
}
__device__ __forceinline__ void p_attn(Frame& F, KA A, int l) {
    LAS unsigned char* lds = F.lds + RING_OFF;
    { const GAS f32x4* src = (const GAS f32x4*)(F.ws + WS_LUT); LAS f32x4* dst = (LAS f32x4*)(lds + att::A_LUT); for (int i = F.tid; i < 12 * 128 / 4; i += NWAVES * 64) dst[i] = src[i]; }
    LDS_WAIT(); __syncthreads();
    LAS unsigned* qs = (LAS unsigned*)(lds + att::A_Q);
    for (;;) {
        if (F.tid == 0) qs[0] = __hip_atomic_fetch_add(F.ctl + CW_Q + 64 * l, 1u, RLX_AGENT);
        LDS_WAIT(); __syncthreads();
        const unsigned qi = qs[0];
        LDS_WAIT(); __syncthreads();
        if (qi >= 768u) break;
        const unsigned code = att::g_order.v[qi];
        if (code & 0x8000u) {
#ifndef X_NO_NSA
            if (A->flags & FL_NSA) { const int bg = (code >> 6) & 7; att::nsa_unit(F, bg / 3, bg % 3, (int)(code & 63u)); }
#endif
        }
        else {
#ifndef X_NO_FOX
            if (A->flags & FL_FOX) { const int bh = (code >> 4) & 31; att::fox_unit(F, bh / 12, bh % 12, (int)(code & 15u)); }
#endif
        }
    }
}
__global__ void __launch_bounds__(NWAVES * 64, 2) mk_fwd(Args args) {
    extern __shared__ __attribute__((aligned(16))) unsigned char lds[];
    Frame F;
    F.lds = (LAS unsigned char*)lds; F.MISC = (volatile LAS unsigned*)(F.lds + MISC_OFF);
    F.tid = threadIdx.x; F.lane = F.tid & 63; F.wave = __builtin_amdgcn_readfirstlane(F.tid >> 6);
    F.gw = blockIdx.x * NWAVES + F.wave; F.ngw = gridDim.x * NWAVES;
    F.ws = args.ws; F.ctl = (gu32*)(args.ws + WS_CTL);
    for (int u = F.tid; u < (LDS_BYTES - LDSCTL_OFF) / 4; u += NWAVES * 64) ((LAS unsigned*)(F.lds + LDSCTL_OFF))[u] = 0u;
    __syncthreads();
    const int lo = args.ph_lo, hi = args.ph_hi;
    XcdBarrier bar; bar.bar = (unsigned*)(F.ctl + CW_BAR); bar.x = 0; bar.st = nullptr;
    if (hi - lo > 1) bar = xcd_barrier_post((unsigned*)(F.ctl + CW_BAR), F.MISC + 8);
#define IN(k) (lo <= (k) && (k) < hi)
#define SEAM(k) do { if ((k) + 1 < hi) xcd_barrier(bar); } while (0)
#define WSP(T, off) ((T*)(kargs()->ws + (off)))
#define FRESH() do { asm volatile("" : "+v"(F.tid)); F.lane = F.tid & 63; F.wave = __builtin_amdgcn_readfirstlane(F.tid >> 6); F.gw = blockIdx.x * NWAVES + F.wave; F.ws = kargs()->ws; F.ctl = (gu32*)(F.ws + WS_CTL); } while (0)

    #ifndef X_NO_PRO
    if (IN(PH_PRO)) { FRESH(); p_prologue(F, kargs()); SEAM(PH_PRO); }
#endif
    if (IN(PH_FIN)) { FRESH(); p_modfin(F, kargs()); SEAM(PH_FIN); }
    for (int l = 0; l < NL; ++l) {
        const int pb = PH_L0 + PH_PER_LAYER * l;
#define XIN() ((l == 0) ? kargs()->in[IN_X] : WSP(const float, WS_X))
#define MODL() (WSP(const float, WS_MOD) + (size_t)l * 2 * MODW)
        if (IN(pb + LP_NORM1)) { FRESH(); p_norm(F, XIN(), kargs()->in[IN_N1G] + l * DM, MODL(), 0, DM, WSP(bf16, WS_XN)); SEAM(pb + LP_NORM1); }
#ifndef X_NO_GIN
        if (IN(pb + LP_GIN)) {
            pg8::Gemm g{WSP(bf16, WS_XN), WSP(const bf16, WS_WIN) + (size_t)l * ZP * DM, MTOK, ZP, DM}; pg8::StaticOrder S; S.init(MTOK, ZP, (int)gridDim.x, (int)blockIdx.x);
            pg8::EpiZ E{WSP(bf16, WS_Z), ZP, Z_QTILES, QSCALE};
            pg8::gemm_phase<pg8::EpiZ, pg8::StaticOrder, true, true>(F.lds + RING_OFF, g, S, E);
            SEAM(pb + LP_GIN); }
#endif
#ifndef X_NO_PRE
        if (IN(pb + LP_PRE)) { FRESH(); if (kargs()->flags & FL_PRE) p_pre(F, kargs(), l); SEAM(pb + LP_PRE); }
#endif
#ifndef X_NO_ATTN
        if (IN(pb + LP_ATTN)) { FRESH(); p_attn(F, kargs(), l); SEAM(pb + LP_ATTN); }
#endif
#ifndef X_NO_GOUT
        if (IN(pb + LP_GOUT)) {
            pg8::Gemm g{WSP(bf16, WS_MIX), WSP(const bf16, WS_WOUT) + (size_t)l * DM * DM, MTOK, DM, DM}; pg8::StaticOrder S; S.init(MTOK, DM, (int)gridDim.x, (int)blockIdx.x);
            pg8::EpiResGate E{XIN(), WSP(float, WS_X), DM, MODL() + 2 * DM, MODW, SEQ};
            pg8::gemm_phase<pg8::EpiResGate, pg8::StaticOrder, true, true>(F.lds + RING_OFF, g, S, E);
            SEAM(pb + LP_GOUT); }
#endif
        if (IN(pb + LP_NORM2)) { FRESH(); p_norm(F, WSP(const float, WS_X), kargs()->in[IN_N2G] + l * DM, MODL(), 3 * DM, 4 * DM, WSP(bf16, WS_XN)); SEAM(pb + LP_NORM2); }
#ifndef X_NO_G1
        if (IN(pb + LP_G1)) {
            pg8::Gemm g{WSP(bf16, WS_XN), WSP(const bf16, WS_W1) + (size_t)l * DFF * DM, MTOK, DFF, DM}; pg8::StaticOrder S; S.init(MTOK, DFF, (int)gridDim.x, (int)blockIdx.x);
            pg8::EpiRelu2 E{WSP(bf16, WS_HB), DFF};
            pg8::gemm_phase<pg8::EpiRelu2, pg8::StaticOrder, true, true>(F.lds + RING_OFF, g, S, E);
            SEAM(pb + LP_G1); }
#endif
#ifndef X_NO_G2
        if (IN(pb + LP_G2)) {
            pg8::Gemm g{WSP(bf16, WS_HB), WSP(const bf16, WS_W2) + (size_t)l * DM * DFF, MTOK, DM, DFF}; pg8::StaticOrder S; S.init(MTOK, DM, (int)gridDim.x, (int)blockIdx.x);
            pg8::EpiResGate E{WSP(const float, WS_X), WSP(float, WS_X), DM, MODL() + 5 * DM, MODW, SEQ};
            pg8::gemm_phase<pg8::EpiResGate, pg8::StaticOrder, true, true>(F.lds + RING_OFF, g, S, E);
            SEAM(pb + LP_G2); }
#endif
    }
    if (IN(PH_FINAL)) { FRESH(); p_final(F, WSP(const float, WS_X), kargs()->in[IN_FING], kargs()->out); }
#undef IN
#undef SEAM
}
#ifndef MK_MODE
#define MK_MODE 0
#endif
#ifndef MK_NAIVE
#define MK_NAIVE 0
#endif
#if MK_MODE == 2
namespace nv2 {
__device__ __forceinline__ float wmax(float v) { for (int o = 32; o; o >>= 1) v = fmaxf(v, __shfl_xor(v, o)); return v; }
__device__ __forceinline__ bf16 tobf(float v) { return (bf16)(pk2(v, 0.f) & 0xffffu); }
__global__ void __launch_bounds__(256) k_cumsum(const bf16* Z, const float* bfp, float* NF2) {
    __shared__ float sc[256];
    const int bh = blockIdx.x, b = bh / 12, h = bh % 12, tid = threadIdx.x, t0 = tid * 16;
    float run = 0.f;
    for (int i = 0; i < 16; ++i) run += logsig(bf1(Z[(size_t)(b * SEQ + t0 + i) * ZP + Z_FF + h]) + bfp[h]);
    sc[tid] = run; __syncthreads();
    float off = 0.f; for (int k = 0; k < tid; ++k) off += sc[k];
    run = off;
    for (int i = 0; i < 16; ++i) { run += logsig(bf1(Z[(size_t)(b * SEQ + t0 + i) * ZP + Z_FF + h]) + bfp[h]); NF2[(size_t)bh * SEQ + t0 + i] = -LOG2E * run; }
}
__global__ void __launch_bounds__(64) k_compress(const bf16* Z, const float* wk, const float* wv, const float* pos, bf16* KC, bf16* VC) {
    const int idx = blockIdx.x, n = idx % 256, g = (idx / 256) % 3, b = idx / (3 * 256), e = threadIdx.x;
    float ak = 0.f, av = 0.f;
    if (n < 255) for (int l = 0; l < 32; ++l) { const bf16* zr = Z + (size_t)(b * SEQ + 16 * n + l) * ZP;
        for (int d = 0; d < 64; ++d) { const float pk = pos[l * 64 + d]; ak += (bf1(zr[Z_KC + g * 64 + d]) + pk) * wk[(l * 64 + d) * 64 + e]; av += (bf1(zr[Z_VC + g * 64 + d]) + pk) * wv[(l * 64 + d) * 64 + e]; } }
    KC[(size_t)idx * 64 + e] = tobf(ak); VC[(size_t)idx * 64 + e] = tobf(av);
}
__device__ __forceinline__ float dotz(const float* q, const bf16* k) { float a = 0.f;
#pragma unroll 16
    for (int d = 0; d < 64; ++d) a += q[d] * bf1(k[d]); return a; }
__global__ void __launch_bounds__(64) k_nsa(const bf16* Z, const bf16* KC, const bf16* VC, const float* relb, bf16* MIX) {
    __shared__ float q[4][64]; __shared__ float sc[4][1024]; __shared__ float impv[64];
    const int idx = blockIdx.x, t = idx % SEQ, g = (idx / SEQ) % 3, b = idx / (3 * SEQ), lane = threadIdx.x;
    const bf16* zrow = Z + (size_t)(b * SEQ + t) * ZP;
    for (int r = 0; r < 4; ++r) q[r][lane] = bf1(zrow[Z_NQ + (g * 4 + r) * 64 + lane]);
    __syncthreads();
    float oc[4], os[4], ow[4];
    const int nvalid = t >= 31 ? ((t - 31) / 16 + 1 < 255 ? (t - 31) / 16 + 1 : 255) : 0;
    for (int n = lane; n < 256; n += 64)
        for (int r = 0; r < 4; ++r) { float s = -INFINITY;
            if (n < nvalid) s = dotz(q[r], KC + (size_t)((b * 3 + g) * 256 + n) * 64) + LOG2E * relb[t5_bucket(t - (16 * n + 31)) * 12 + g * 4 + r];
            sc[r][n] = s; }
    __syncthreads();
    for (int r = 0; r < 4; ++r) { float m = -INFINITY; for (int n = lane; n < 256; n += 64) m = fmaxf(m, sc[r][n]); m = wmax(m);
        float e[4], sum = 0.f;
#pragma unroll
        for (int i = 0; i < 4; ++i) { const float s = sc[r][lane + 64 * i]; e[i] = (s == -INFINITY) ? 0.f : exp2f(s - m); sum += e[i]; }
        sum = wave_sum(sum); const float inv = sum > 0.f ? 1.f / sum : 0.f;
#pragma unroll
        for (int i = 0; i < 4; ++i) sc[r][lane + 64 * i] = e[i] * inv; }
    __syncthreads();
#pragma unroll
    for (int r = 0; r < 4; ++r) { float a = 0.f; for (int n = 0; n < nvalid; ++n) a += sc[r][n] * bf1(VC[(size_t)((b * 3 + g) * 256 + n) * 64 + lane]); oc[r] = a; }
    { float im = 0.f; for (int r = 0; r < 4; ++r) for (int n = 4 * lane - 1; n <= 4 * lane + 3; ++n) if (n >= 0 && n < 255) im += sc[r][n];
      const int cur = t / 64; const bool forced = (lane == 0) || (lane == cur) || (lane == cur - 1); const bool valid = 64 * lane <= t;
      impv[lane] = forced ? 1e9f : (valid ? im : -1e30f); }
    __syncthreads();
    unsigned long long selm;
    { const float val = impv[lane]; int rank = 0; for (int k = 0; k < 64; ++k) { const float o = impv[k]; rank += (o > val || (o == val && k < lane)) ? 1 : 0; }
      selm = __ballot(rank < 16 && 64 * lane <= t); }
    __syncthreads();
    int nslot = 0;
    for (unsigned long long mm = selm; mm; mm &= mm - 1) { const int j = __builtin_ctzll(mm); const int tok = 64 * j + lane;
        for (int r = 0; r < 4; ++r) { float s = -INFINITY;
            if (tok <= t) s = dotz(q[r], Z + (size_t)(b * SEQ + tok) * ZP + Z_KS + g * 64) + LOG2E * relb[t5_bucket(t - tok) * 12 + g * 4 + r];
            sc[r][nslot * 64 + lane] = s; }
        ++nslot; }
    __syncthreads();
    for (int r = 0; r < 4; ++r) { float m = -INFINITY; for (int p = 0; p < nslot; ++p) m = fmaxf(m, sc[r][p * 64 + lane]); m = wmax(m);
        float sum = 0.f; for (int p = 0; p < nslot; ++p) { const float s = sc[r][p * 64 + lane]; const float e = (s == -INFINITY) ? 0.f : exp2f(s - m); sc[r][p * 64 + lane] = e; sum += e; }
        sum = wave_sum(sum); const float inv = sum > 0.f ? 1.f / sum : 0.f;
        for (int p = 0; p < nslot; ++p) sc[r][p * 64 + lane] *= inv; }
    __syncthreads();
#pragma unroll
    for (int r = 0; r < 4; ++r) os[r] = 0.f;
    { int p = 0; for (unsigned long long mm = selm; mm; mm &= mm - 1, ++p) { const int j = __builtin_ctzll(mm);
        for (int kk = 0; kk < 64; ++kk) { const float vv = bf1(Z[(size_t)(b * SEQ + 64 * j + kk) * ZP + Z_VS + g * 64 + lane]);
#pragma unroll
            for (int r = 0; r < 4; ++r) os[r] += sc[r][p * 64 + kk] * vv; } } }
    __syncthreads();
    for (int i = 0; i < 8; ++i) { const int s_ = t - 511 + lane + 64 * i;
        for (int r = 0; r < 4; ++r) { float s = -INFINITY;
            if (s_ >= 0) s = dotz(q[r], Z + (size_t)(b * SEQ + s_) * ZP + Z_KW + g * 64) + LOG2E * relb[t5_bucket(t - s_) * 12 + g * 4 + r];
            sc[r][i * 64 + lane] = s; } }
    __syncthreads();
    for (int r = 0; r < 4; ++r) { float m = -INFINITY; for (int p = 0; p < 8; ++p) m = fmaxf(m, sc[r][p * 64 + lane]); m = wmax(m);
        float sum = 0.f; for (int p = 0; p < 8; ++p) { const float s = sc[r][p * 64 + lane]; const float e = (s == -INFINITY) ? 0.f : exp2f(s - m); sc[r][p * 64 + lane] = e; sum += e; }
        sum = wave_sum(sum); const float inv = sum > 0.f ? 1.f / sum : 0.f;
        for (int p = 0; p < 8; ++p) sc[r][p * 64 + lane] *= inv; }
    __syncthreads();
#pragma unroll
    for (int r = 0; r < 4; ++r) ow[r] = 0.f;
    for (int kk = 0; kk < 512; ++kk) { const int s_ = t - 511 + kk; if (s_ < 0) continue; const float vv = bf1(Z[(size_t)(b * SEQ + s_) * ZP + Z_VW + g * 64 + lane]);
#pragma unroll
        for (int r = 0; r < 4; ++r) ow[r] += sc[r][kk] * vv; }
#pragma unroll
    for (int r = 0; r < 4; ++r) { const int h = g * 4 + r; const float g0 = sigm(bf1(zrow[Z_NG + h * 3 + 0])), g1 = sigm(bf1(zrow[Z_NG + h * 3 + 1])), g2 = sigm(bf1(zrow[Z_NG + h * 3 + 2]));
        MIX[(size_t)(b * SEQ + t) * DM + 768 + h * 64 + lane] = tobf(g0 * oc[r] + g1 * os[r] + g2 * ow[r]); }
}
__global__ void __launch_bounds__(64) k_fox(const bf16* Z, const float* NF2, bf16* MIX) {
    __shared__ float q[64]; __shared__ float sc[SEQ];
    const int idx = blockIdx.x, t = idx % SEQ, h = (idx / SEQ) % 12, b = idx / (12 * SEQ), lane = threadIdx.x;
    q[lane] = bf1(Z[(size_t)(b * SEQ + t) * ZP + Z_FQ + h * 64 + lane]);
    __syncthreads();
    const float* Fh = NF2 + (size_t)(b * 12 + h) * SEQ;
    float m = -INFINITY;
    for (int s = lane; s <= t; s += 64) { const float v = dotz(q, Z + (size_t)(b * SEQ + s) * ZP + Z_FK + h * 64) + Fh[s]; sc[s] = v; m = fmaxf(m, v); }
    m = wmax(m); float sum = 0.f;
    for (int s = lane; s <= t; s += 64) { const float e = exp2f(sc[s] - m); sc[s] = e; sum += e; }
    sum = wave_sum(sum);
    __syncthreads();
    float o = 0.f; for (int s = 0; s <= t; ++s) o += sc[s] * bf1(Z[(size_t)(b * SEQ + s) * ZP + Z_FV + h * 64 + lane]);
    MIX[(size_t)(b * SEQ + t) * DM + h * 64 + lane] = tobf(o / sum);
}
__global__ void __launch_bounds__(512) k_conv(const bf16* Z, const float* w, const float* bias, const float* lg, const float* lb, bf16* MIX) {
    __shared__ float red[8]; __shared__ float red2[8];
    const int row = blockIdx.x, b = row / SEQ, t = row % SEQ, c = threadIdx.x;
    float y = 0.f;
    for (int k = 0; k < 31; ++k) { const int tt = t - 30 + k; if (tt < 0) continue; const bf16* zr = Z + (size_t)(b * SEQ + tt) * ZP; y += bf1(zr[Z_CA + c]) * sigm(bf1(zr[Z_CG + c])) * w[k * 512 + c]; }
    y += bias[c];
    float s1 = wave_sum(y); if ((c & 63) == 0) red[c >> 6] = s1; __syncthreads();
    float mu = 0.f; for (int i = 0; i < 8; ++i) mu += red[i]; mu *= (1.f / 512.f);
    const float dy = y - mu; float s2 = wave_sum(dy * dy); if ((c & 63) == 0) red2[c >> 6] = s2; __syncthreads();
    float var = 0.f; for (int i = 0; i < 8; ++i) var += red2[i]; var *= (1.f / 512.f);
    const float yn = dy * rsqrtf(var + 1e-6f) * lg[c] + lb[c];
    MIX[(size_t)row * DM + 1536 + c] = tobf(yn * sigm(yn));
}
}
#endif

extern "C" void kernel_launch(void* const* d_in, const int* in_sizes, int n_in, void* d_out, int out_size, void* d_ws, size_t ws_size, hipStream_t stream) {
    static int grid = 0;
    if (grid == 0) {
        if (n_in != 20 || in_sizes[0] != MTOK * DM || out_size != MTOK * DM || ws_size < WS_END) { fprintf(stderr, "kernel_launch: unexpected shapes (n_in %d, in0 %d, out %d, ws %zu); nothing launched\n", n_in, n_in > 0 ? in_sizes[0] : -1, out_size, ws_size); grid = -1; return; }
        int dev = 0, cus = 0, per_cu = 0;
        if (hipGetDevice(&dev) != hipSuccess || hipDeviceGetAttribute(&cus, hipDeviceAttributeMultiprocessorCount, dev) != hipSuccess) { grid = -1; return; }
        if (hipFuncSetAttribute((const void*)mk_fwd, hipFuncAttributeMaxDynamicSharedMemorySize, LDS_BYTES) != hipSuccess) { fprintf(stderr, "kernel_launch: hipFuncSetAttribute failed\n"); grid = -1; return; }
        if (hipOccupancyMaxActiveBlocksPerMultiprocessor(&per_cu, (const void*)mk_fwd, NWAVES * 64, LDS_BYTES) != hipSuccess || per_cu < 1) { fprintf(stderr, "kernel_launch: occupancy query says %d blocks per CU\n", per_cu); }
        (void)hipGetLastError();
        grid = cus;
    }
    if (grid < 0) return;
    if (hipMemsetAsync((char*)d_ws + WS_CTL, 0, CTL_ZERO_BYTES, stream) != hipSuccess) return;
    Args a{};
    for (int i = 0; i < 20; ++i) a.in[i] = (const float*)d_in[i];
    a.out = (float*)d_out; a.ws = (unsigned char*)d_ws; a.flags = FL_FOX | FL_NSA | FL_PRE; a.pad = 0;
#if MK_MODE == 0
    a.ph_lo = 0; a.ph_hi = NPH;
    hipLaunchKernelGGL(mk_fwd, dim3(grid), dim3(NWAVES * 64), LDS_BYTES, stream, a);
#else
#if MK_MODE == 2
    if (MK_NAIVE & 1) a.flags &= ~FL_PRE;
    if (MK_NAIVE & 2) a.flags &= ~FL_FOX;
    if (MK_NAIVE & 4) a.flags &= ~FL_NSA;
    unsigned char* ws = (unsigned char*)d_ws; const bf16* Zb = (const bf16*)(ws + WS_Z); bf16* MIXb = (bf16*)(ws + WS_MIX); float* NF2 = (float*)(ws + WS_F2); bf16* KC = (bf16*)(ws + WS_KCMP); bf16* VC = (bf16*)(ws + WS_VCMP);
#endif
    for (int p = 0; p < NPH; ++p) {
        a.ph_lo = p; a.ph_hi = p + 1;
        hipLaunchKernelGGL(mk_fwd, dim3(grid), dim3(NWAVES * 64), LDS_BYTES, stream, a);
#if MK_MODE == 2
        const int lp = (p - PH_L0) % PH_PER_LAYER, l = (p - PH_L0) / PH_PER_LAYER;
        if (p >= PH_L0 && p < PH_FINAL && lp == LP_PRE && (MK_NAIVE & 1)) {
            hipLaunchKernelGGL(nv2::k_cumsum, dim3(NB * 12), dim3(256), 0, stream, Zb, a.in[IN_BF] + l * 12, NF2);
            hipLaunchKernelGGL(nv2::k_compress, dim3(NB * 3 * 256), dim3(64), 0, stream, Zb, a.in[IN_WCK] + (size_t)l * 32 * 64 * 64, a.in[IN_WCV] + (size_t)l * 32 * 64 * 64, a.in[IN_POS] + l * 32 * 64, KC, VC);
            hipLaunchKernelGGL(nv2::k_conv, dim3(MTOK), dim3(512), 0, stream, Zb, a.in[IN_CW] + (size_t)l * 31 * 512, a.in[IN_CB] + l * 512, a.in[IN_CLG] + l * 512, a.in[IN_CLB] + l * 512, MIXb); }
        if (p >= PH_L0 && p < PH_FINAL && lp == LP_ATTN) {
            if (MK_NAIVE & 2) hipLaunchKernelGGL(nv2::k_fox, dim3(NB * 12 * SEQ), dim3(64), 0, stream, Zb, NF2, MIXb);
            if (MK_NAIVE & 4) hipLaunchKernelGGL(nv2::k_nsa, dim3(NB * 3 * SEQ), dim3(64), 0, stream, Zb, KC, VC, a.in[IN_RELB], MIXb); }
#endif
    }
#endif
}
```

Measured before the change: 4.992 ms.

## Fuse conv GLU into projection epilogue, split NSA/FoX queues, add new FoX kernel

The input-projection epilogue now applies the GLU (a*sigmoid(g)) for the conv tiles. It does this by interleaving the a/g columns so that each 256-wide tile holds matching a and g halves, and writes only the gated product. This removes a re-read of both halves and the sigmoid work from the conv pre-pass. The conv pre-pass is rewritten with a sliding register window of weights and runs on spare blocks when the grid is large. The forget-gate log-sigmoid switches to a fast approximation. Attention work is split into separate NSA and FoX queues, with a new FoX implementation using LDS DMA and transposed reads. NSA is broken into cmp/sel/win sub-steps. These changes add numerical risk from the fast math and bf16 rounding of the GLU product.

```diff
diff --git a/kernel.hip b/kernel.hip
--- a/kernel.hip
+++ b/kernel.hip
@@ -35,10 +35,21 @@
 typedef float f32x2 __attribute__((ext_vector_type(2)));
 struct EpiZ {
     static constexpr bool PERM = true, AFTER_DRAIN = false;
-    bf16_t* O; int ldc; unsigned scale_mask; float sc;
+    bf16_t* O; int ldc; unsigned scale_mask; float sc; int glu_tile0;
     __device__ __forceinline__ void operator()(const f32x4 (&acc)[2][2][4][2], const Unit& u, int wr, int wc, int fr, int fq) const {
         const int row0 = u.pm * BM + wr * 64 + fr; const int col0 = u.pn * BM + wc * 32 + 8 * fq;
         const float s = ((scale_mask >> u.pn) & 1u) ? sc : 1.f;
+        if (u.pn >= glu_tile0) {
+#pragma unroll
+            for (int ai = 0; ai < 2; ++ai)
+#pragma unroll
+                for (int m = 0; m < 4; ++m) { bf16_t* rowp = O + (size_t)(row0 + ai * HALF + m * 16) * ldc + col0;
+                    f32x4 v0 = acc[ai][0][m][0], v1 = acc[ai][0][m][1]; const f32x4 g0 = acc[ai][1][m][0], g1 = acc[ai][1][m][1];
+#pragma unroll
+                    for (int i = 0; i < 4; ++i) { v0[i] = v0[i] * __builtin_amdgcn_rcpf(1.f + __expf(-g0[i])); v1[i] = v1[i] * __builtin_amdgcn_rcpf(1.f + __expf(-g1[i])); }
+                    u32x4 w; w.x = cvt_pk_bf16(v0[0], v0[1]); w.y = cvt_pk_bf16(v0[2], v0[3]); w.z = cvt_pk_bf16(v1[0], v1[1]); w.w = cvt_pk_bf16(v1[2], v1[3]);
+                    *(u32x4*)(rowp) = w; }
+            return; }
 #pragma unroll
         for (int ai = 0; ai < 2; ++ai)
 #pragma unroll
@@ -212,10 +223,11 @@
 constexpr int NWAVES = 8;
 constexpr int NB = 2, SEQ = 4096, DM = 2048, NL = 4, MTOK = NB * SEQ, DIN = 5296, DFF = 8192, MODW = 6 * DM;
 constexpr int ZP = 5376;
-constexpr int Z_FQ = 0, Z_FK = 768, Z_FV = 1536, Z_NQ = 2304, Z_KC = 3072, Z_VC = 3264, Z_KS = 3456, Z_VS = 3648, Z_KW = 3840, Z_VW = 4032, Z_FF = 4224, Z_NG = 4236, Z_CA = 4352, Z_CG = 4864;
+constexpr int Z_FQ = 0, Z_FK = 768, Z_FV = 1536, Z_NQ = 2304, Z_KC = 3072, Z_VC = 3264, Z_KS = 3456, Z_VS = 3648, Z_KW = 3840, Z_VW = 4032, Z_FF = 4224, Z_NG = 4236, Z_CU = 4352;
 __host__ __device__ constexpr int zsrc(int n) {
-    return n < 2304 ? n : n < 3072 ? 2316 + (n - 2304) : n < 4224 ? 3084 + (n - 3072) : n < 4236 ? 2304 + (n - 4224) : n < 4272 ? n : n < 4352 ? -1 : 4272 + (n - 4352);
-}
+    return n < 2304 ? n : n < 3072 ? 2316 + (n - 2304) : n < 4224 ? 3084 + (n - 3072) : n < 4236 ? 2304 + (n - 4224) : n < 4272 ? n : n < 4352 ? -1 : (((n - 4352) & 255) < 128 ? 4272 + 128 * ((n - 4352) >> 8) + ((n - 4352) & 127) : 4784 + 128 * ((n - 4352) >> 8) + ((n - 4352) & 127));
+}
+constexpr int Z_GLU_TILE0 = 17;
 constexpr unsigned Z_QTILES = 0xE07u;
 constexpr float LOG2E = 1.4426950408889634f;
 constexpr float QSCALE = 0.125f * LOG2E;
@@ -233,7 +245,7 @@
 static_assert((size_t)NL * ZP * DM * 2 == 84 * MiB && (size_t)MTOK * ZP * 2 == 84 * MiB && (size_t)MTOK * DFF * 2 == 128 * MiB, "ws map");
 constexpr int MOD_KCH = 16;
 constexpr int CW_TMO = 0, CW_CODE = 1, CW_BAR = 4096, CW_Q = 8192;
-constexpr int RING_OFF = 0, RING_BYTES = 131072, LDSCTL_OFF = RING_BYTES, MISC_OFF = LDSCTL_OFF + 320, LDS_BYTES = 147456;
+constexpr int RING_OFF = 0, RING_BYTES = 144384, LDSCTL_OFF = RING_BYTES, MISC_OFF = LDSCTL_OFF + 320, LDS_BYTES = 147456;
 
 #define GAS __attribute__((address_space(1)))
 #define LAS __attribute__((address_space(3)))
@@ -477,6 +489,7 @@
     LDS_WAIT(); __syncthreads();
 }
 __device__ __forceinline__ float logsig(float x) { return x >= 0.f ? -log1pf(expf(-x)) : x - log1pf(expf(x)); }
+__device__ __forceinline__ float logsig_fast(float x) { const float e = __expf(-fabsf(x)); return fminf(x, 0.f) - __logf(1.f + e); }
 __device__ __forceinline__ void pre_cumsum(Frame& F, KA A, int l, int b) {
     const bf16* Z = (const bf16*)(F.ws + WS_Z); float* NF2 = (float*)(F.ws + WS_F2);
     const float* bfp = A->in[IN_BF] + l * 12;
@@ -484,10 +497,11 @@
 #pragma unroll
     for (int h = 0; h < 12; ++h) { bfv[h] = bfp[h]; run[h] = 0.f; }
     const int t0 = F.tid * 8;
+#pragma unroll
     for (int i = 0; i < 8; ++i) { const GAS v2u* p = (const GAS v2u*)(Z + (size_t)(b * SEQ + t0 + i) * ZP + Z_FF); const v2u a = p[0], c = p[1], d = p[2];
         const unsigned wv[6] = {a.x, a.y, c.x, c.y, d.x, d.y};
 #pragma unroll
-        for (int h2 = 0; h2 < 6; ++h2) { run[2 * h2] += logsig(bf_lo(wv[h2]) + bfv[2 * h2]); run[2 * h2 + 1] += logsig(bf_hi(wv[h2]) + bfv[2 * h2 + 1]); } }
+        for (int h2 = 0; h2 < 6; ++h2) { run[2 * h2] += logsig_fast(bf_lo(wv[h2]) + bfv[2 * h2]); run[2 * h2 + 1] += logsig_fast(bf_hi(wv[h2]) + bfv[2 * h2 + 1]); } }
     LAS float* wt = (LAS float*)(F.lds + RING_OFF + 40960);
     float off[12];
 #pragma unroll
@@ -499,47 +513,57 @@
     LDS_WAIT(); __syncthreads();
 #pragma unroll
     for (int h = 0; h < 12; ++h) { float s = 0.f; for (int w2 = 0; w2 < F.wave; ++w2) s += wt[w2 * 12 + h]; off[h] += s; }
+#pragma unroll
     for (int i = 0; i < 8; ++i) { const GAS v2u* p = (const GAS v2u*)(Z + (size_t)(b * SEQ + t0 + i) * ZP + Z_FF); const v2u a = p[0], c = p[1], d = p[2];
         const unsigned wv[6] = {a.x, a.y, c.x, c.y, d.x, d.y};
 #pragma unroll
-        for (int h2 = 0; h2 < 6; ++h2) { off[2 * h2] += logsig(bf_lo(wv[h2]) + bfv[2 * h2]); off[2 * h2 + 1] += logsig(bf_hi(wv[h2]) + bfv[2 * h2 + 1]);
+        for (int h2 = 0; h2 < 6; ++h2) { off[2 * h2] += logsig_fast(bf_lo(wv[h2]) + bfv[2 * h2]); off[2 * h2 + 1] += logsig_fast(bf_hi(wv[h2]) + bfv[2 * h2 + 1]);
             NF2[(size_t)(b * 12 + 2 * h2) * SEQ + t0 + i] = -LOG2E * off[2 * h2]; NF2[(size_t)(b * 12 + 2 * h2 + 1) * SEQ + t0 + i] = -LOG2E * off[2 * h2 + 1]; } }
     LDS_WAIT(); __syncthreads();
 }
 constexpr int CONV_W_OFF = 49152, CONV_TOK = 4;
-__device__ __forceinline__ void pre_conv(Frame& F, KA A, int l) {
+__device__ __forceinline__ void pre_conv(Frame& F, KA A, int l, int w0, int nw) {
     const bf16* Z = (const bf16*)(F.ws + WS_Z); bf16* MIX = (bf16*)(F.ws + WS_MIX);
     LAS float* cw = (LAS float*)(F.lds + RING_OFF + CONV_W_OFF);
-    { const float* src = A->in[IN_CW] + (size_t)l * 31 * 512; for (int i = F.tid; i < 31 * 512 / 4; i += NWAVES * 64) ((LAS f32x4*)cw)[i] = ((const GAS f32x4*)src)[i]; }
+    if (w0 < 0) return;
+    { const GAS f32x4* src = (const GAS f32x4*)(A->in[IN_CW] + (size_t)l * 31 * 512); f32x4 tmp[8];
+#pragma unroll
+      for (int q = 0; q < 8; ++q) { const int i = F.tid + q * NWAVES * 64; if (i < 31 * 512 / 4) tmp[q] = src[i]; }
+#pragma unroll
+      for (int q = 0; q < 8; ++q) { const int i = F.tid + q * NWAVES * 64; if (i < 31 * 512 / 4) ((LAS f32x4*)cw)[i] = tmp[q]; } }
     LDS_WAIT(); __syncthreads();
     const int c0 = 8 * F.lane;
     float cb[8], lg[8], lb[8];
 #pragma unroll
     for (int i = 0; i < 8; ++i) { cb[i] = A->in[IN_CB][l * 512 + c0 + i]; lg[i] = A->in[IN_CLG][l * 512 + c0 + i]; lb[i] = A->in[IN_CLB][l * 512 + c0 + i]; }
-    for (int it = F.gw; it < MTOK / CONV_TOK; it += F.ngw) {
+    for (int it = w0; it < MTOK / CONV_TOK; it += nw) {
         const int b = it / (SEQ / CONV_TOK), t1 = (it % (SEQ / CONV_TOK)) * CONV_TOK;
-        float acc[CONV_TOK][8];
+        float acc[CONV_TOK][8]; f32x4 wl[CONV_TOK][2];
 #pragma unroll
         for (int o = 0; o < CONV_TOK; ++o)
 #pragma unroll
             for (int i = 0; i < 8; ++i) acc[o][i] = 0.f;
-        for (int tin = (t1 - 30 > 0 ? t1 - 30 : 0); tin < t1 + CONV_TOK; ++tin) {
-            const bf16* zr = Z + (size_t)(b * SEQ + tin) * ZP + c0;
-            const v4u av = *(const GAS v4u*)(zr + Z_CA), gv = *(const GAS v4u*)(zr + Z_CG);
-            float u[8];
-            u[0] = bf_lo(av.x) * sigm(bf_lo(gv.x)); u[1] = bf_hi(av.x) * sigm(bf_hi(gv.x)); u[2] = bf_lo(av.y) * sigm(bf_lo(gv.y)); u[3] = bf_hi(av.y) * sigm(bf_hi(gv.y));
-            u[4] = bf_lo(av.z) * sigm(bf_lo(gv.z)); u[5] = bf_hi(av.z) * sigm(bf_hi(gv.z)); u[6] = bf_lo(av.w) * sigm(bf_lo(gv.w)); u[7] = bf_hi(av.w) * sigm(bf_hi(gv.w));
-#pragma unroll
-            for (int o = 0; o < CONV_TOK; ++o) { const int k = tin - (t1 + o) + 30;
-                if (k >= 0 && k <= 30) { const f32x4 w0 = *(const LAS f32x4*)(cw + k * 512 + c0), w1 = *(const LAS f32x4*)(cw + k * 512 + c0 + 4);
-                    acc[o][0] += w0.x * u[0]; acc[o][1] += w0.y * u[1]; acc[o][2] += w0.z * u[2]; acc[o][3] += w0.w * u[3];
-                    acc[o][4] += w1.x * u[4]; acc[o][5] += w1.y * u[5]; acc[o][6] += w1.z * u[6]; acc[o][7] += w1.w * u[7]; } }
-        }
-#pragma unroll
-        for (int o = 0; o < CONV_TOK; ++o) { float s = 0.f;
-#pragma unroll
-            for (int i = 0; i < 8; ++i) { acc[o][i] += cb[i]; s += acc[o][i]; }
-            const float mu = wave_sum(s) * (1.f / 512.f); float q = 0.f;
+        const bf16* zr = Z + ((ptrdiff_t)(b * SEQ + t1) - 30) * ZP + Z_CU + 256 * (F.lane >> 4) + 8 * (F.lane & 15);
+        int tin = t1 - 30; const LAS float* cwj = cw + c0;
+#define CONV_STEP(JM, LDW, OLO, OHI) do { \
+            const v4u uv = *(const GAS v4u*)(zr); \
+            if (LDW) { wl[(JM) & 3][0] = *(const LAS f32x4*)(cwj); wl[(JM) & 3][1] = *(const LAS f32x4*)(cwj + 4); } \
+            const bool ok = tin >= 0; float u[8]; \
+            u[0] = ok ? bf_lo(uv.x) : 0.f; u[1] = ok ? bf_hi(uv.x) : 0.f; u[2] = ok ? bf_lo(uv.y) : 0.f; u[3] = ok ? bf_hi(uv.y) : 0.f; \
+            u[4] = ok ? bf_lo(uv.z) : 0.f; u[5] = ok ? bf_hi(uv.z) : 0.f; u[6] = ok ? bf_lo(uv.w) : 0.f; u[7] = ok ? bf_hi(uv.w) : 0.f; \
+            _Pragma("unroll") for (int o = (OLO); o <= (OHI); ++o) { const f32x4 w0_ = wl[((JM) - o) & 3][0], w1_ = wl[((JM) - o) & 3][1]; \
+                acc[o][0] += w0_.x * u[0]; acc[o][1] += w0_.y * u[1]; acc[o][2] += w0_.z * u[2]; acc[o][3] += w0_.w * u[3]; \
+                acc[o][4] += w1_.x * u[4]; acc[o][5] += w1_.y * u[5]; acc[o][6] += w1_.z * u[6]; acc[o][7] += w1_.w * u[7]; } \
+            zr += ZP; ++tin; cwj += 512; } while (0)
+        CONV_STEP(0, true, 0, 0); CONV_STEP(1, true, 0, 1); CONV_STEP(2, true, 0, 2);
+        for (int jj = 0; jj < 7; ++jj) { CONV_STEP(3, true, 0, 3); CONV_STEP(4, true, 0, 3); CONV_STEP(5, true, 0, 3); CONV_STEP(6, true, 0, 3); }
+        CONV_STEP(31, false, 1, 3); CONV_STEP(32, false, 2, 3); CONV_STEP(33, false, 3, 3);
+#undef CONV_STEP
+#pragma unroll
+        for (int o = 0; o < CONV_TOK; ++o) { float s_ = 0.f;
+#pragma unroll
+            for (int i = 0; i < 8; ++i) { acc[o][i] += cb[i]; s_ += acc[o][i]; }
+            const float mu = wave_sum(s_) * (1.f / 512.f); float q = 0.f;
 #pragma unroll
             for (int i = 0; i < 8; ++i) { acc[o][i] -= mu; q += acc[o][i] * acc[o][i]; }
             const float rstd = rsqrtf(wave_sum(q) * (1.f / 512.f) + RMS_EPS);
@@ -551,15 +575,457 @@
     }
 }
 __device__ __forceinline__ void p_pre(Frame& F, KA A, int l) {
-    for (int u = blockIdx.x; u < 98; u += gridDim.x) { if (u < 96) pre_compress_unit(F, A, l, u); else pre_cumsum(F, A, l, u - 96); }
-    pre_conv(F, A, l);
+    const int G = (int)gridDim.x, bx = (int)blockIdx.x;
+    for (int u = bx; u < 98; u += G) { if (u < 96) pre_compress_unit(F, A, l, u); else pre_cumsum(F, A, l, u - 96); }
+    if (G > 128) { if (bx >= 98) pre_conv(F, A, l, (bx - 98) * NWAVES + F.wave, (G - 98) * NWAVES); }
+    else pre_conv(F, A, l, F.gw, F.ngw);
+}
+namespace fxf {
+using u32x4=__attribute__((ext_vector_type(4)))unsigned;
+constexpr int NW=8,QBLK=32,QB=QBLK*NW,KVBLK=64;
+__device__ __forceinline__ int crow(int r,int hi){return (r&3)+8*(r>>2)+4*hi;}
+#define SBAR() __builtin_amdgcn_sched_barrier(0)
+__device__ __forceinline__ void cmask(f32x16&p0,f32x16&p1,int jb,int qrel,int hi){
+  const float NEG=-INFINITY; int kb=64*jb+4*hi;
+  #pragma unroll
+  for(int r=0;r<16;++r){int kv=kb+(r&3)+8*(r>>2); if(kv>qrel)p0[r]=NEG; if(kv+32>qrel)p1[r]=NEG;}
+}
+
+constexpr int NSLOT=3, SLOTB=8192;
+constexpr int LDS_K=0, LDS_V=NSLOT*SLOTB, LDS_WS=2*NSLOT*SLOTB, LDS_OST=LDS_WS+NW*64*4, LDS_BYTES=LDS_OST+NW*4096, LDS_F=LDS_BYTES  , LDS_END=LDS_F+16384;
+__device__ __forceinline__ void glds16(const void*gsrc,unsigned lds_dst){unsigned keep;
+  asm volatile("s_mov_b32 %0, m0\n\ts_mov_b32 m0, %2\n\ts_nop 0\n\tglobal_load_lds_dwordx4 %1, off\n\ts_mov_b32 m0, %0":"=&s"(keep):"v"(gsrc),"s"(lds_dst):"memory");}
+__device__ __forceinline__ float max3f(float a,float b,float c){float r;asm("v_max3_f32 %0, %1, %2, %3":"=v"(r):"v"(a),"v"(b),"v"(c));return r;}
+__device__ __forceinline__ float max2f(float a,float b){float r;asm("v_max_f32_e32 %0, %1, %2":"=v"(r):"v"(a),"v"(b));return r;}
+__device__ __forceinline__ float fadd_s(float a,float b){float r;asm("v_add_f32_e32 %0, %1, %2":"=v"(r):"v"(a),"v"(b));return r;}
+__device__ __forceinline__ float fsub_s(float a,float b){float r;asm("v_sub_f32_e32 %0, %1, %2":"=v"(r):"v"(a),"v"(b));return r;}
+typedef float f32x2_t __attribute__((ext_vector_type(2))); typedef __bf16 bf16x2_t __attribute__((ext_vector_type(2)));
+__device__ __forceinline__ unsigned cvtpk_s(float lo,float hi){f32x2_t v={lo,hi};bf16x2_t b=__builtin_convertvector(v,bf16x2_t);return __builtin_bit_cast(unsigned,b);}
+#define WAIT_BAR(N) asm volatile("s_waitcnt vmcnt(" #N ") lgkmcnt(0)\n\ts_barrier":::"memory")
+
+__device__ __forceinline__ void qkt(f32x16&p0,f32x16&p1,const char*Kslot,const bf16x8*qr,const f32x16&negm,int r32,int hi){
+  const char*kb=Kslot+hi*1024+r32*16;
+  #pragma unroll
+  for(int d0=0;d0<4;++d0){
+    const bf16x8 b0=*reinterpret_cast<const bf16x8*>(kb+d0*2048);
+    const bf16x8 b1=*reinterpret_cast<const bf16x8*>(kb+d0*2048+512);
+    if(d0==0){p0=__builtin_amdgcn_mfma_f32_32x32x16_bf16(b0,qr[0],negm,0,0,0);p1=__builtin_amdgcn_mfma_f32_32x32x16_bf16(b1,qr[0],negm,0,0,0);}
+    else{p0=__builtin_amdgcn_mfma_f32_32x32x16_bf16(b0,qr[d0],p0,0,0,0);p1=__builtin_amdgcn_mfma_f32_32x32x16_bf16(b1,qr[d0],p1,0,0,0);}}
+}
+typedef __attribute__((address_space(3))) const char* lds_cptr;
+typedef short v4i16_t __attribute__((ext_vector_type(4)));
+__device__ __forceinline__ void kload8(bf16x8*kf,lds_cptr kp){
+  kf[0]=*(const __attribute__((address_space(3))) bf16x8*)(kp);      kf[1]=*(const __attribute__((address_space(3))) bf16x8*)(kp+512);
+  kf[2]=*(const __attribute__((address_space(3))) bf16x8*)(kp+2048); kf[3]=*(const __attribute__((address_space(3))) bf16x8*)(kp+2560);
+  kf[4]=*(const __attribute__((address_space(3))) bf16x8*)(kp+4096); kf[5]=*(const __attribute__((address_space(3))) bf16x8*)(kp+4608);
+  kf[6]=*(const __attribute__((address_space(3))) bf16x8*)(kp+6144); kf[7]=*(const __attribute__((address_space(3))) bf16x8*)(kp+6656);
+}
+__device__ __forceinline__ void kload2(bf16x8*kf,lds_cptr kp,int j){ kf[2*j]=*(const __attribute__((address_space(3))) bf16x8*)(kp+j*2048); kf[2*j+1]=*(const __attribute__((address_space(3))) bf16x8*)(kp+j*2048+512); }
+__device__ __forceinline__ s16x4 vtr(lds_cptr p){ return __builtin_bit_cast(s16x4,__builtin_amdgcn_ds_read_tr16_b64_v4i16((__attribute__((address_space(3))) v4i16_t*)p)); }
+__device__ __forceinline__ float rowmax(const f32x16&p0,const f32x16&p1){
+  float a=max3f(p0[0],p0[1],p1[0]),b=max3f(p0[2],p0[3],p1[1]);a=max3f(a,p1[2],p1[3]);
+  #pragma unroll
+  for(int r=4;r<16;r+=4){a=max3f(a,p0[r],p0[r+1]);b=max3f(b,p0[r+2],p0[r+3]);a=max3f(a,p1[r],p1[r+1]);b=max3f(b,p1[r+2],p1[r+3]);}
+  const float m=max2f(a,b);
+  auto rr=__builtin_amdgcn_permlane32_swap(__float_as_uint(m),__float_as_uint(m),false,false);
+  return max2f(__uint_as_float(rr[0]),__uint_as_float(rr[1]));
+}
+__device__ __forceinline__ void pv(f32x16*o,int vb,bf16x8 pa0,bf16x8 pa1,bf16x8 pa2,bf16x8 pa3){
+  #pragma unroll
+  for(int d0=0;d0<2;++d0){s16x4 lo[4],hi[4];
+    #pragma unroll
+    for(int ks=0;ks<4;++ks){
+      asm volatile("ds_read_b64_tr_b16 %0,%1 offset:%c2":"=&v"(lo[ks]):"v"(vb),"i"(d0*4096+ks*1024):"memory");
+      asm volatile("ds_read_b64_tr_b16 %0,%1 offset:%c2":"=&v"(hi[ks]):"v"(vb),"i"(d0*4096+ks*1024+512):"memory");}
+    asm volatile("s_waitcnt lgkmcnt(0)":::"memory");SBAR();
+    #define PK(k) (bf16x8){lo[k][0],lo[k][1],lo[k][2],lo[k][3],hi[k][0],hi[k][1],hi[k][2],hi[k][3]}
+    o[d0]=__builtin_amdgcn_mfma_f32_32x32x16_bf16(pa0,PK(0),o[d0],0,0,0);
+    o[d0]=__builtin_amdgcn_mfma_f32_32x32x16_bf16(pa1,PK(1),o[d0],0,0,0);
+    o[d0]=__builtin_amdgcn_mfma_f32_32x32x16_bf16(pa2,PK(2),o[d0],0,0,0);
+    o[d0]=__builtin_amdgcn_mfma_f32_32x32x16_bf16(pa3,PK(3),o[d0],0,0,0);
+    #undef PK
+  }
+}
+
+#ifndef ATTN_STORE16
+#define ATTN_STORE16(p,v) (*(u32x4*)(p)=(v))
+#endif
+template<int THRL,int DMQ,int DMK,int DMO> __device__ __forceinline__ void attn_unit(int tid_,int q0,const bf16*Qu,const bf16*__restrict__ Kh,const bf16*__restrict__ Vh,bf16*Ou,char*shm){
+  const int tid=tid_,lane=tid&63,r32=lane&31,hi=lane>>5; const int wid=__builtin_amdgcn_readfirstlane(tid>>6);
+  const bf16*Qw=Qu+(long)(wid*QBLK)*DMQ;
+  const __attribute__((address_space(3))) float* fbL=(const __attribute__((address_space(3))) float*)((__attribute__((address_space(3))) const char*)shm+LDS_F)+4*hi;
+  const unsigned lds0=(unsigned)(uintptr_t)shm;
+  float*wsf=(float*)(shm+LDS_WS)+wid*64;
+  const bf16*ksrc=Kh+(long)lane*DMK+wid*8;
+  const bf16*vsrc=Vh+(long)(16*(wid&3)+(lane>>2))*DMK+(wid>>2)*32+(lane&3)*8;
+  const unsigned kdst=lds0+LDS_K+wid*1024, vdst=lds0+LDS_V+wid*1024;
+  #define DMA_K(t,slot) glds16(ksrc+(long)(t)*KVBLK*DMK,(unsigned)__builtin_amdgcn_readfirstlane(kdst+(slot)))
+  #define DMA_V(t,slot) glds16(vsrc+(long)(t)*KVBLK*DMK,(unsigned)__builtin_amdgcn_readfirstlane(vdst+(slot)))
+  const int vb0=(int)(lds0+LDS_V)+((lane>>4)&1)*32+(lane&3)*8+(4*hi+((lane&15)>>2))*64;
+  const char*Kbase=shm+LDS_K; bf16x8 kf[8];
+  const lds_cptr shm3=(lds_cptr)shm; const lds_cptr kp0=shm3+LDS_K+hi*1024+r32*16; const lds_cptr vp0=shm3+LDS_V+((lane>>4)&1)*32+(lane&3)*8+(4*hi+((lane&15)>>2))*64;
+  const int NT=(q0+QB)/KVBLK;
+  DMA_K(0,0);DMA_V(0,0);DMA_K(1,SLOTB);
+  bf16x8 qr[4];
+  #pragma unroll
+  for(int d0=0;d0<4;++d0)qr[d0]=*reinterpret_cast<const bf16x8*>(&Qw[(long)r32*DMQ+d0*16+hi*8]);
+  float mhat=0.f,l_reg=0.f;f32x16 o[2];o[0]=f32x16{};o[1]=f32x16{};const f32x16 zero16=f32x16{};
+  const int qrel=wid*QBLK+r32;
+  #define CMASK(P0,P1,t) do{int jb_=(t)-(NT-4); if(jb_>=0)cmask(P0,P1,jb_,qrel,hi);}while(0)
+  #define FBIAS(P0,P1,t) do{ const __attribute__((address_space(3))) float* fb_=fbL+64*(t); \
+    _Pragma("unroll") for(int a_=0;a_<4;++a_){ const f32x4 v_=*(const __attribute__((address_space(3))) f32x4*)(fb_+8*a_)-mhat, w_=*(const __attribute__((address_space(3))) f32x4*)(fb_+32+8*a_)-mhat; \
+      _Pragma("unroll") for(int i_=0;i_<4;++i_){ P0[4*a_+i_]+=v_[i_]; P1[4*a_+i_]+=w_[i_]; } } }while(0)
+  bool resc=false;
+  #define START(P0,P1) do{ const float rm=rowmax(P0,P1); resc=false; \
+    { const float dl=rm; mhat=fadd_s(mhat,dl); \
+      _Pragma("unroll") for(int r=0;r<16;++r){P0[r]=fsub_s(P0[r],dl);P1[r]=fsub_s(P1[r],dl);} \
+      } \
+    _Pragma("unroll") for(int r=0;r<16;++r)P0[r]=__builtin_amdgcn_exp2f(P0[r]); }while(0)
+  #define RESC() do{ if(resc){ asm volatile("s_waitcnt lgkmcnt(0)":::"memory"); \
+      _Pragma("unroll") for(int d_=0;d_<2;++d_) _Pragma("unroll") for(int r=0;r<16;++r)o[d_][r]*=wsf[crow(r,hi)]; } }while(0)
+  f32x16 pA0,pA1,pB0,pB1;
+  int sl_prev=0,sl_cur=0,sl_next=SLOTB;
+  #define ROT() do{sl_prev=sl_cur;sl_cur=sl_next;sl_next=(sl_next==(NSLOT-1)*SLOTB)?0:sl_next+SLOTB;}while(0)
+  DMA_K(2,2*SLOTB);
+  WAIT_BAR(3);
+  qkt(pA0,pA1,Kbase,qr,zero16,r32,hi);asm volatile("s_nop 15\n\ts_nop 7":"+v"(pA0),"+v"(pA1));FBIAS(pA0,pA1,0);CMASK(pA0,pA1,0);
+  START(pA0,pA1);
+  _Pragma("unroll") for(int r=0;r<16;++r)pA1[r]=__builtin_amdgcn_exp2f(pA1[r]);
+  WAIT_BAR(0);
+  DMA_K(3,0);DMA_V(1,SLOTB);
+  ROT();
+  kload8(kf,kp0+sl_cur);
+  WAIT_BAR(2);
+  s16x4 vlo[8],vhi[8]; u32x4 pw0,pw1,pw2,pw3;
+  #define PKW(P,B) cvtpk_s(P[B],P[B+1])
+  #define PAF(k) __builtin_bit_cast(bf16x8,pw##k)
+  #define VFR(i) (bf16x8){vlo[i][0],vlo[i][1],vlo[i][2],vlo[i][3],vhi[i][0],vhi[i][1],vhi[i][2],vhi[i][3]}
+  #define PIN(x) asm volatile("":"+v"(x))
+  #define MX3(a,b,c) __builtin_fmaxf(__builtin_fmaxf((a),(b)),(c))
+  #define GAPA(MF,A0,A1,A2,A3,W0,W1,PW) do{ MF; sacc+=A0; sacc+=A1; sacc+=A2; sacc+=A3; PIN(sacc); W0; W1; PIN(PW); SBAR(); }while(0)
+  #define EX(v) __builtin_amdgcn_exp2f(v)
+  #define GAPB(MF,X,B) do{ MF; X[B]=EX(X[B]); X[B+1]=EX(X[B+1]); X[B+2]=EX(X[B+2]); X[B+3]=EX(X[B+3]); PIN(X); SBAR(); }while(0)
+  #define VRD(i) do{ vlo[i]=vtr(vp_+(((i)>>2)*4096+((i)&3)*1024)); vhi[i]=vtr(vp_+(((i)>>2)*4096+((i)&3)*1024+512)); }while(0)
+  #define KRD(G,j) do{ if(G){ kload2(kf,kp0+sl_next,j); SBAR(); } }while(0)
+  #define STEP(C0,C1,P0,P1,t,GK,GV,GL) do{ SBAR(); \
+    const lds_cptr vp_=vp0+sl_prev; \
+    VRD(0); SBAR(); float sacc=(P0[0]+P0[1]); \
+    GAPA(C0=__builtin_amdgcn_mfma_f32_32x32x16_bf16(kf[0],qr[0],zero16,0,0,0), P0[2],P0[3],P0[4],P0[5],     pw0[0]=PKW(P0,0), pw0[1]=PKW(P0,2), pw0); \
+    VRD(4); SBAR(); GAPA(C1=__builtin_amdgcn_mfma_f32_32x32x16_bf16(kf[1],qr[0],zero16,0,0,0), P0[6],P0[7],P0[8],P0[9],     pw0[2]=PKW(P0,4), pw0[3]=PKW(P0,6), pw0); \
+    VRD(1); SBAR(); GAPA(C0=__builtin_amdgcn_mfma_f32_32x32x16_bf16(kf[2],qr[1],C0,0,0,0),   P0[10],P0[11],P0[12],P0[13], pw1[0]=PKW(P0,8), pw1[1]=PKW(P0,10), pw1); \
+    VRD(5); SBAR(); GAPA(C1=__builtin_amdgcn_mfma_f32_32x32x16_bf16(kf[3],qr[1],C1,0,0,0),   P0[14],P0[15],P1[0],P1[1],   pw1[2]=PKW(P0,12),pw1[3]=PKW(P0,14), pw1); \
+    VRD(2); SBAR(); GAPA(C0=__builtin_amdgcn_mfma_f32_32x32x16_bf16(kf[4],qr[2],C0,0,0,0),   P1[2],P1[3],P1[4],P1[5],     pw2[0]=PKW(P1,0), pw2[1]=PKW(P1,2), pw2); \
+    VRD(6); SBAR(); GAPA(C1=__builtin_amdgcn_mfma_f32_32x32x16_bf16(kf[5],qr[2],C1,0,0,0),   P1[6],P1[7],P1[8],P1[9],     pw2[2]=PKW(P1,4), pw2[3]=PKW(P1,6), pw2); \
+    VRD(3); SBAR(); GAPA(C0=__builtin_amdgcn_mfma_f32_32x32x16_bf16(kf[6],qr[3],C0,0,0,0),   P1[10],P1[11],P1[12],P1[13], pw3[0]=PKW(P1,8), pw3[1]=PKW(P1,10), pw3); \
+    VRD(7); SBAR(); GAPA(C1=__builtin_amdgcn_mfma_f32_32x32x16_bf16(kf[7],qr[3],C1,0,0,0),   P1[14],P1[15],0.f,0.f,       pw3[2]=PKW(P1,12),pw3[3]=PKW(P1,14), pw3); \
+    l_reg+=sacc; \
+    if(GK){DMA_K((t)+3,sl_cur);} if(GV){DMA_V((t)+1,sl_next);} \
+    FBIAS(C0,C1,t); CMASK(C0,C1,t); \
+    { float a=MX3(C0[0],C0[1],C1[0]),b=MX3(C0[2],C0[3],C1[1]); a=MX3(a,C1[2],C1[3]); \
+      _Pragma("unroll") for(int r=4;r<16;r+=4){a=MX3(a,C0[r],C0[r+1]);b=MX3(b,C0[r+2],C0[r+3]);a=MX3(a,C1[r],C1[r+1]);b=MX3(b,C1[r+2],C1[r+3]);} \
+      float rm=__builtin_fmaxf(a,b); { auto rr=__builtin_amdgcn_permlane32_swap(__float_as_uint(rm),__float_as_uint(rm),false,false); rm=__builtin_fmaxf(__uint_as_float(rr[0]),__uint_as_float(rr[1])); } \
+      resc=false; \
+      if(__builtin_expect(__any(rm>(float)THRL),0)){ const float dl=__builtin_fmaxf(rm,0.f); mhat+=dl; \
+        _Pragma("unroll") for(int r=0;r<16;++r){C0[r]-=dl;C1[r]-=dl;} \
+        const float f=__builtin_amdgcn_exp2f(-dl); l_reg*=f; if(hi==0)wsf[r32]=f; resc=true; } } \
+    SBAR(); \
+    GAPB(o[0]=__builtin_amdgcn_mfma_f32_32x32x16_bf16(PAF(0),VFR(0),o[0],0,0,0), C0,0); \
+    GAPB(o[1]=__builtin_amdgcn_mfma_f32_32x32x16_bf16(PAF(0),VFR(4),o[1],0,0,0), C0,4); \
+    KRD(GL,0); GAPB(o[0]=__builtin_amdgcn_mfma_f32_32x32x16_bf16(PAF(1),VFR(1),o[0],0,0,0), C0,8); \
+    KRD(GL,1); GAPB(o[1]=__builtin_amdgcn_mfma_f32_32x32x16_bf16(PAF(1),VFR(5),o[1],0,0,0), C0,12); \
+    KRD(GL,2); GAPB(o[0]=__builtin_amdgcn_mfma_f32_32x32x16_bf16(PAF(2),VFR(2),o[0],0,0,0), C1,0); \
+    KRD(GL,3); GAPB(o[1]=__builtin_amdgcn_mfma_f32_32x32x16_bf16(PAF(2),VFR(6),o[1],0,0,0), C1,4); \
+    GAPB(o[0]=__builtin_amdgcn_mfma_f32_32x32x16_bf16(PAF(3),VFR(3),o[0],0,0,0), C1,8); \
+    GAPB(o[1]=__builtin_amdgcn_mfma_f32_32x32x16_bf16(PAF(3),VFR(7),o[1],0,0,0), C1,12); \
+    }while(0)
+  int t=1;
+  #undef CMASK
+  #define CMASK(P0,P1,t) do{}while(0)
+  for(;t+5<NT;t+=2){
+    STEP(pB0,pB1,pA0,pA1,t,true,true,true);     WAIT_BAR(2); RESC(); ROT();
+    STEP(pA0,pA1,pB0,pB1,t+1,true,true,true);   WAIT_BAR(2); RESC(); ROT();
+  }
+  #undef CMASK
+  #define CMASK(P0,P1,t) do{int jb_=(t)-(NT-4); if(jb_>=0)cmask(P0,P1,jb_,qrel,hi);}while(0)
+  #define ENDW(tt) do{ if((tt)+3<NT){WAIT_BAR(2);} else if((tt)+2<NT){WAIT_BAR(1);} else {WAIT_BAR(0);} }while(0)
+  for(;t+1<NT;t+=2){
+    STEP(pB0,pB1,pA0,pA1,t,(t+3<NT),(t+1<NT),(t+1<NT));       ENDW(t);   RESC(); ROT();
+    STEP(pA0,pA1,pB0,pB1,t+1,(t+4<NT),(t+2<NT),(t+2<NT));     ENDW(t+1); RESC(); ROT();
+  }
+  STEP(pB0,pB1,pA0,pA1,NT-1,false,false,false); RESC();
+  { float sacc=pB0[0]+pB0[1]; _Pragma("unroll") for(int r=2;r<16;++r)sacc+=pB0[r]; _Pragma("unroll") for(int r=0;r<16;++r)sacc+=pB1[r]; l_reg+=sacc;
+    pw0=(u32x4){PKW(pB0,0),PKW(pB0,2),PKW(pB0,4),PKW(pB0,6)};pw1=(u32x4){PKW(pB0,8),PKW(pB0,10),PKW(pB0,12),PKW(pB0,14)};pw2=(u32x4){PKW(pB1,0),PKW(pB1,2),PKW(pB1,4),PKW(pB1,6)};pw3=(u32x4){PKW(pB1,8),PKW(pB1,10),PKW(pB1,12),PKW(pB1,14)};
+    SBAR(); pv(o,vb0+sl_cur,PAF(0),PAF(1),PAF(2),PAF(3)); }
+  #undef PKW
+  #undef PAF
+  #undef VFR
+  #undef PIN
+  #undef MX3
+  #undef GAPA
+  #undef GAPB
+  #undef EX
+  #undef VRD
+  #undef KRD
+  #undef STEP
+  #undef ENDW
+  {auto rr=__builtin_amdgcn_permlane32_swap(__float_as_uint(l_reg),__float_as_uint(l_reg),false,false);l_reg=__uint_as_float(rr[0])+__uint_as_float(rr[1]);}
+  if(hi==0)wsf[32+r32]=l_reg;asm volatile("s_waitcnt lgkmcnt(0)":::"memory");
+  float rli[16];
+  #pragma unroll
+  for(int r=0;r<16;++r)rli[r]=__builtin_amdgcn_rcpf(wsf[32+crow(r,hi)]);
+  bf16*Ow=Ou+(long)(wid*QBLK)*DMO;
+  { bf16*stg=(bf16*)(shm+LDS_OST)+wid*2048;
+    #pragma unroll
+    for(int r=0;r<16;++r){const int orow=crow(r,hi);
+      #pragma unroll
+      for(int d0=0;d0<2;++d0)stg[orow*64+d0*32+r32]=(bf16)(cvtpk_s(o[d0][r]*rli[r],0.f)&0xffffu);}
+    asm volatile("s_waitcnt lgkmcnt(0)":::"memory");
+    #pragma unroll
+    for(int i=0;i<4;++i){const int row=i*8+(lane>>3),ch=lane&7; const u32x4 v=*(const u32x4*)(stg+row*64+ch*8); ATTN_STORE16(Ow+(long)row*DMO+ch*8,v);} }
+  asm volatile("s_waitcnt lgkmcnt(0)\n\ts_barrier":::"memory");
+  #undef DMA_K
+  #undef DMA_V
+  #undef CMASK
+  #undef FBIAS
+  #undef START
+  #undef RESC
+  #undef ROT
+}
+#undef SBAR
+#undef WAIT_BAR
+}
+namespace fx {
+using u32x4=__attribute__((ext_vector_type(4)))unsigned;
+constexpr int NW=8,QBLK=32,QB=QBLK*NW,KVBLK=64;
+__device__ __forceinline__ int crow(int r,int hi){return (r&3)+8*(r>>2)+4*hi;}
+#define SBAR() __builtin_amdgcn_sched_barrier(0)
+__device__ __forceinline__ void cmask(f32x16&p0,f32x16&p1,int jb,int qrel,int hi){
+  const float NEG=-INFINITY; int kb=64*jb+4*hi;
+  #pragma unroll
+  for(int r=0;r<16;++r){int kv=kb+(r&3)+8*(r>>2); if(kv>qrel)p0[r]=NEG; if(kv+32>qrel)p1[r]=NEG;}
+}
+
+constexpr int NSLOT=3, SLOTB=8192;
+constexpr int LDS_K=0, LDS_V=NSLOT*SLOTB, LDS_WS=2*NSLOT*SLOTB, LDS_OST=LDS_WS+NW*64*4, LDS_BYTES=LDS_OST+NW*4096, LDS_F=LDS_BYTES  , LDS_END=LDS_F+16384;
+__device__ __forceinline__ void glds16(const void*gsrc,unsigned lds_dst){unsigned keep;
+  asm volatile("s_mov_b32 %0, m0\n\ts_mov_b32 m0, %2\n\ts_nop 0\n\tglobal_load_lds_dwordx4 %1, off\n\ts_mov_b32 m0, %0":"=&s"(keep):"v"(gsrc),"s"(lds_dst):"memory");}
+__device__ __forceinline__ float max3f(float a,float b,float c){float r;asm("v_max3_f32 %0, %1, %2, %3":"=v"(r):"v"(a),"v"(b),"v"(c));return r;}
+__device__ __forceinline__ float max2f(float a,float b){float r;asm("v_max_f32_e32 %0, %1, %2":"=v"(r):"v"(a),"v"(b));return r;}
+__device__ __forceinline__ float fadd_s(float a,float b){float r;asm("v_add_f32_e32 %0, %1, %2":"=v"(r):"v"(a),"v"(b));return r;}
+__device__ __forceinline__ float fsub_s(float a,float b){float r;asm("v_sub_f32_e32 %0, %1, %2":"=v"(r):"v"(a),"v"(b));return r;}
+typedef float f32x2_t __attribute__((ext_vector_type(2))); typedef __bf16 bf16x2_t __attribute__((ext_vector_type(2)));
+__device__ __forceinline__ unsigned cvtpk_s(float lo,float hi){f32x2_t v={lo,hi};bf16x2_t b=__builtin_convertvector(v,bf16x2_t);return __builtin_bit_cast(unsigned,b);}
+#define WAIT_BAR(N) asm volatile("s_waitcnt vmcnt(" #N ") lgkmcnt(0)\n\ts_barrier":::"memory")
+
+__device__ __forceinline__ void qkt(f32x16&p0,f32x16&p1,const char*Kslot,const bf16x8*qr,const f32x16&negm,int r32,int hi){
+  const char*kb=Kslot+hi*1024+r32*16;
+  #pragma unroll
+  for(int d0=0;d0<4;++d0){
+    const bf16x8 b0=*reinterpret_cast<const bf16x8*>(kb+d0*2048);
+    const bf16x8 b1=*reinterpret_cast<const bf16x8*>(kb+d0*2048+512);
+    if(d0==0){p0=__builtin_amdgcn_mfma_f32_32x32x16_bf16(b0,qr[0],negm,0,0,0);p1=__builtin_amdgcn_mfma_f32_32x32x16_bf16(b1,qr[0],negm,0,0,0);}
+    else{p0=__builtin_amdgcn_mfma_f32_32x32x16_bf16(b0,qr[d0],p0,0,0,0);p1=__builtin_amdgcn_mfma_f32_32x32x16_bf16(b1,qr[d0],p1,0,0,0);}}
+}
+typedef __attribute__((address_space(3))) const char* lds_cptr;
+typedef short v4i16_t __attribute__((ext_vector_type(4)));
+__device__ __forceinline__ void kload8(bf16x8*kf,lds_cptr kp){
+  kf[0]=*(const __attribute__((address_space(3))) bf16x8*)(kp);      kf[1]=*(const __attribute__((address_space(3))) bf16x8*)(kp+512);
+  kf[2]=*(const __attribute__((address_space(3))) bf16x8*)(kp+2048); kf[3]=*(const __attribute__((address_space(3))) bf16x8*)(kp+2560);
+  kf[4]=*(const __attribute__((address_space(3))) bf16x8*)(kp+4096); kf[5]=*(const __attribute__((address_space(3))) bf16x8*)(kp+4608);
+  kf[6]=*(const __attribute__((address_space(3))) bf16x8*)(kp+6144); kf[7]=*(const __attribute__((address_space(3))) bf16x8*)(kp+6656);
+}
+__device__ __forceinline__ void kload2(bf16x8*kf,lds_cptr kp,int j){ kf[2*j]=*(const __attribute__((address_space(3))) bf16x8*)(kp+j*2048); kf[2*j+1]=*(const __attribute__((address_space(3))) bf16x8*)(kp+j*2048+512); }
+__device__ __forceinline__ s16x4 vtr(lds_cptr p){ return __builtin_bit_cast(s16x4,__builtin_amdgcn_ds_read_tr16_b64_v4i16((__attribute__((address_space(3))) v4i16_t*)p)); }
+__device__ __forceinline__ float rowmax(const f32x16&p0,const f32x16&p1){
+  float a=max3f(p0[0],p0[1],p1[0]),b=max3f(p0[2],p0[3],p1[1]);a=max3f(a,p1[2],p1[3]);
+  #pragma unroll
+  for(int r=4;r<16;r+=4){a=max3f(a,p0[r],p0[r+1]);b=max3f(b,p0[r+2],p0[r+3]);a=max3f(a,p1[r],p1[r+1]);b=max3f(b,p1[r+2],p1[r+3]);}
+  const float m=max2f(a,b);
+  auto rr=__builtin_amdgcn_permlane32_swap(__float_as_uint(m),__float_as_uint(m),false,false);
+  return max2f(__uint_as_float(rr[0]),__uint_as_float(rr[1]));
+}
+__device__ __forceinline__ void pv(f32x16*o,int vb,bf16x8 pa0,bf16x8 pa1,bf16x8 pa2,bf16x8 pa3){
+  #pragma unroll
+  for(int d0=0;d0<2;++d0){s16x4 lo[4],hi[4];
+    #pragma unroll
+    for(int ks=0;ks<4;++ks){
+      asm volatile("ds_read_b64_tr_b16 %0,%1 offset:%c2":"=&v"(lo[ks]):"v"(vb),"i"(d0*4096+ks*1024):"memory");
+      asm volatile("ds_read_b64_tr_b16 %0,%1 offset:%c2":"=&v"(hi[ks]):"v"(vb),"i"(d0*4096+ks*1024+512):"memory");}
+    asm volatile("s_waitcnt lgkmcnt(0)":::"memory");SBAR();
+    #define PK(k) (bf16x8){lo[k][0],lo[k][1],lo[k][2],lo[k][3],hi[k][0],hi[k][1],hi[k][2],hi[k][3]}
+    o[d0]=__builtin_amdgcn_mfma_f32_32x32x16_bf16(pa0,PK(0),o[d0],0,0,0);
+    o[d0]=__builtin_amdgcn_mfma_f32_32x32x16_bf16(pa1,PK(1),o[d0],0,0,0);
+    o[d0]=__builtin_amdgcn_mfma_f32_32x32x16_bf16(pa2,PK(2),o[d0],0,0,0);
+    o[d0]=__builtin_amdgcn_mfma_f32_32x32x16_bf16(pa3,PK(3),o[d0],0,0,0);
+    #undef PK
+  }
+}
+
+#ifndef ATTN_STORE16
+#define ATTN_STORE16(p,v) (*(u32x4*)(p)=(v))
+#endif
+enum { MODE_FOX = 0, MODE_SEL = 1 };
+struct HookP { const __attribute__((address_space(3))) float* tab; int qrel, ti, tq; unsigned long long sel; float b31; };
+__device__ __forceinline__ void sel_near(f32x16&p0,f32x16&p1,const __attribute__((address_space(3))) float* lut,int d0,float ca){
+  #pragma unroll
+  for(int r=0;r<16;++r){ const int kk=(r&3)+8*(r>>2); const int di=d0-kk, dj=di-32;
+    p0[r]+=lut[di<0?0:(di>127?127:di)]+ca; p1[r]+=lut[dj<0?0:(dj>127?127:dj)]+ca;
+    if(di<0)p0[r]=-INFINITY; if(dj<0)p1[r]=-INFINITY; }
+}
+template<int THRL,int MODE,int DMK> __device__ __forceinline__ void attn_core(int tid_,int NT,const bf16*qrow,const bf16*__restrict__ Kh,const bf16*__restrict__ Vh,char*shm,const HookP hp,f32x16 (&o)[2],float&l_out){
+  const int tid=tid_,lane=tid&63,r32=lane&31,hi=lane>>5; const int wid=__builtin_amdgcn_readfirstlane(tid>>6);
+  const unsigned lds0=(unsigned)(uintptr_t)shm;
+  float*wsf=(float*)(shm+LDS_WS)+wid*64;
+  const bf16*ksrc=Kh+(long)lane*DMK+wid*8;
+  const bf16*vsrc=Vh+(long)(16*(wid&3)+(lane>>2))*DMK+(wid>>2)*32+(lane&3)*8;
+  const unsigned kdst=lds0+LDS_K+wid*1024, vdst=lds0+LDS_V+wid*1024;
+  #define DMA_K(t,slot) glds16(ksrc+(long)(t)*KVBLK*DMK,(unsigned)__builtin_amdgcn_readfirstlane(kdst+(slot)))
+  #define DMA_V(t,slot) glds16(vsrc+(long)(t)*KVBLK*DMK,(unsigned)__builtin_amdgcn_readfirstlane(vdst+(slot)))
+  const int vb0=(int)(lds0+LDS_V)+((lane>>4)&1)*32+(lane&3)*8+(4*hi+((lane&15)>>2))*64;
+  const char*Kbase=shm+LDS_K; bf16x8 kf[8];
+  const lds_cptr shm3=(lds_cptr)shm; const lds_cptr kp0=shm3+LDS_K+hi*1024+r32*16; const lds_cptr vp0=shm3+LDS_V+((lane>>4)&1)*32+(lane&3)*8+(4*hi+((lane&15)>>2))*64;
+  DMA_K(0,0);DMA_V(0,0);DMA_K(1,SLOTB);
+  bf16x8 qr[4];
+  #pragma unroll
+  for(int d0=0;d0<4;++d0)qr[d0]=*reinterpret_cast<const bf16x8*>(&qrow[d0*16+hi*8]);
+  float mhat=0.f,l_reg=0.f;o[0]=f32x16{};o[1]=f32x16{};const f32x16 zero16=f32x16{};
+  #define FBIAS(P0,P1,t) do{ const __attribute__((address_space(3))) float* fb_=hp.tab+64*(t); \
+    _Pragma("unroll") for(int a_=0;a_<4;++a_){ const f32x4 v_=*(const __attribute__((address_space(3))) f32x4*)(fb_+8*a_)-mhat, w_=*(const __attribute__((address_space(3))) f32x4*)(fb_+32+8*a_)-mhat; \
+      _Pragma("unroll") for(int i_=0;i_<4;++i_){ P0[4*a_+i_]+=v_[i_]; P1[4*a_+i_]+=w_[i_]; } } }while(0)
+  #define HOOK(P0,P1,t,BAND) do{ \
+    if(MODE==MODE_FOX){ FBIAS(P0,P1,t); if(BAND){ const int jb_=(t)-(NT-4); if(jb_>=0)cmask(P0,P1,jb_,hp.qrel,hi); } } \
+    else { const bool on_=((hp.sel>>(t))&1ull)!=0ull; \
+      if(!(BAND)||(t)+3<=hp.ti){ const float ca_=on_?(hp.b31-mhat):-INFINITY; _Pragma("unroll") for(int r_=0;r_<16;++r_){P0[r_]+=ca_;P1[r_]+=ca_;} } \
+      else sel_near(P0,P1,hp.tab,hp.tq-64*(t)-4*hi,on_?-mhat:-INFINITY); } }while(0)
+  bool resc=false;
+  #define START(P0,P1) do{ const float rm=rowmax(P0,P1); resc=false; \
+    { const float dl=rm; mhat=fadd_s(mhat,dl); \
+      _Pragma("unroll") for(int r=0;r<16;++r){P0[r]=fsub_s(P0[r],dl);P1[r]=fsub_s(P1[r],dl);} \
+      } \
+    _Pragma("unroll") for(int r=0;r<16;++r)P0[r]=__builtin_amdgcn_exp2f(P0[r]); }while(0)
+  #define RESC() do{ if(resc){ asm volatile("s_waitcnt lgkmcnt(0)":::"memory"); \
+      _Pragma("unroll") for(int d_=0;d_<2;++d_) _Pragma("unroll") for(int r=0;r<16;++r)o[d_][r]*=wsf[crow(r,hi)]; } }while(0)
+  f32x16 pA0,pA1,pB0,pB1;
+  int sl_prev=0,sl_cur=0,sl_next=SLOTB;
+  #define ROT() do{sl_prev=sl_cur;sl_cur=sl_next;sl_next=(sl_next==(NSLOT-1)*SLOTB)?0:sl_next+SLOTB;}while(0)
+  DMA_K(2,2*SLOTB);
+  WAIT_BAR(3);
+  qkt(pA0,pA1,Kbase,qr,zero16,r32,hi);asm volatile("s_nop 15\n\ts_nop 7":"+v"(pA0),"+v"(pA1));HOOK(pA0,pA1,0,1);
+  START(pA0,pA1);
+  _Pragma("unroll") for(int r=0;r<16;++r)pA1[r]=__builtin_amdgcn_exp2f(pA1[r]);
+  WAIT_BAR(0);
+  DMA_K(3,0);DMA_V(1,SLOTB);
+  ROT();
+  kload8(kf,kp0+sl_cur);
+  WAIT_BAR(2);
+  s16x4 vlo[8],vhi[8]; u32x4 pw0,pw1,pw2,pw3;
+  #define PKW(P,B) cvtpk_s(P[B],P[B+1])
+  #define PAF(k) __builtin_bit_cast(bf16x8,pw##k)
+  #define VFR(i) (bf16x8){vlo[i][0],vlo[i][1],vlo[i][2],vlo[i][3],vhi[i][0],vhi[i][1],vhi[i][2],vhi[i][3]}
+  #define PIN(x) asm volatile("":"+v"(x))
+  #define MX3(a,b,c) __builtin_fmaxf(__builtin_fmaxf((a),(b)),(c))
+  #define GAPA(MF,A0,A1,A2,A3,W0,W1,PW) do{ MF; sacc+=A0; sacc+=A1; sacc+=A2; sacc+=A3; PIN(sacc); W0; W1; PIN(PW); SBAR(); }while(0)
+  #define EX(v) __builtin_amdgcn_exp2f(v)
+  #define GAPB(MF,X,B) do{ MF; X[B]=EX(X[B]); X[B+1]=EX(X[B+1]); X[B+2]=EX(X[B+2]); X[B+3]=EX(X[B+3]); PIN(X); SBAR(); }while(0)
+  #define VRD(i) do{ vlo[i]=vtr(vp_+(((i)>>2)*4096+((i)&3)*1024)); vhi[i]=vtr(vp_+(((i)>>2)*4096+((i)&3)*1024+512)); }while(0)
+  #define KRD(G,j) do{ if(G){ kload2(kf,kp0+sl_next,j); SBAR(); } }while(0)
+  #define STEP(C0,C1,P0,P1,t,GK,GV,GL,BAND) do{ SBAR(); \
+    const lds_cptr vp_=vp0+sl_prev; \
+    VRD(0); SBAR(); float sacc=(P0[0]+P0[1]); \
+    GAPA(C0=__builtin_amdgcn_mfma_f32_32x32x16_bf16(kf[0],qr[0],zero16,0,0,0), P0[2],P0[3],P0[4],P0[5],     pw0[0]=PKW(P0,0), pw0[1]=PKW(P0,2), pw0); \
+    VRD(4); SBAR(); GAPA(C1=__builtin_amdgcn_mfma_f32_32x32x16_bf16(kf[1],qr[0],zero16,0,0,0), P0[6],P0[7],P0[8],P0[9],     pw0[2]=PKW(P0,4), pw0[3]=PKW(P0,6), pw0); \
+    VRD(1); SBAR(); GAPA(C0=__builtin_amdgcn_mfma_f32_32x32x16_bf16(kf[2],qr[1],C0,0,0,0),   P0[10],P0[11],P0[12],P0[13], pw1[0]=PKW(P0,8), pw1[1]=PKW(P0,10), pw1); \
+    VRD(5); SBAR(); GAPA(C1=__builtin_amdgcn_mfma_f32_32x32x16_bf16(kf[3],qr[1],C1,0,0,0),   P0[14],P0[15],P1[0],P1[1],   pw1[2]=PKW(P0,12),pw1[3]=PKW(P0,14), pw1); \
+    VRD(2); SBAR(); GAPA(C0=__builtin_amdgcn_mfma_f32_32x32x16_bf16(kf[4],qr[2],C0,0,0,0),   P1[2],P1[3],P1[4],P1[5],     pw2[0]=PKW(P1,0), pw2[1]=PKW(P1,2), pw2); \
+    VRD(6); SBAR(); GAPA(C1=__builtin_amdgcn_mfma_f32_32x32x16_bf16(kf[5],qr[2],C1,0,0,0),   P1[6],P1[7],P1[8],P1[9],     pw2[2]=PKW(P1,4), pw2[3]=PKW(P1,6), pw2); \
+    VRD(3); SBAR(); GAPA(C0=__builtin_amdgcn_mfma_f32_32x32x16_bf16(kf[6],qr[3],C0,0,0,0),   P1[10],P1[11],P1[12],P1[13], pw3[0]=PKW(P1,8), pw3[1]=PKW(P1,10), pw3); \
+    VRD(7); SBAR(); GAPA(C1=__builtin_amdgcn_mfma_f32_32x32x16_bf16(kf[7],qr[3],C1,0,0,0),   P1[14],P1[15],0.f,0.f,       pw3[2]=PKW(P1,12),pw3[3]=PKW(P1,14), pw3); \
+    l_reg+=sacc; \
+    if(GK){DMA_K((t)+3,sl_cur);} if(GV){DMA_V((t)+1,sl_next);} \
+    HOOK(C0,C1,t,BAND); \
+    { float a=MX3(C0[0],C0[1],C1[0]),b=MX3(C0[2],C0[3],C1[1]); a=MX3(a,C1[2],C1[3]); \
+      _Pragma("unroll") for(int r=4;r<16;r+=4){a=MX3(a,C0[r],C0[r+1]);b=MX3(b,C0[r+2],C0[r+3]);a=MX3(a,C1[r],C1[r+1]);b=MX3(b,C1[r+2],C1[r+3]);} \
+      float rm=__builtin_fmaxf(a,b); { auto rr=__builtin_amdgcn_permlane32_swap(__float_as_uint(rm),__float_as_uint(rm),false,false); rm=__builtin_fmaxf(__uint_as_float(rr[0]),__uint_as_float(rr[1])); } \
+      resc=false; \
+      if(__builtin_expect(__any(rm>(float)THRL),0)){ const float dl=__builtin_fmaxf(rm,0.f); mhat+=dl; \
+        _Pragma("unroll") for(int r=0;r<16;++r){C0[r]-=dl;C1[r]-=dl;} \
+        const float f=__builtin_amdgcn_exp2f(-dl); l_reg*=f; if(hi==0)wsf[r32]=f; resc=true; } } \
+    SBAR(); \
+    GAPB(o[0]=__builtin_amdgcn_mfma_f32_32x32x16_bf16(PAF(0),VFR(0),o[0],0,0,0), C0,0); \
+    GAPB(o[1]=__builtin_amdgcn_mfma_f32_32x32x16_bf16(PAF(0),VFR(4),o[1],0,0,0), C0,4); \
+    KRD(GL,0); GAPB(o[0]=__builtin_amdgcn_mfma_f32_32x32x16_bf16(PAF(1),VFR(1),o[0],0,0,0), C0,8); \
+    KRD(GL,1); GAPB(o[1]=__builtin_amdgcn_mfma_f32_32x32x16_bf16(PAF(1),VFR(5),o[1],0,0,0), C0,12); \
+    KRD(GL,2); GAPB(o[0]=__builtin_amdgcn_mfma_f32_32x32x16_bf16(PAF(2),VFR(2),o[0],0,0,0), C1,0); \
+    KRD(GL,3); GAPB(o[1]=__builtin_amdgcn_mfma_f32_32x32x16_bf16(PAF(2),VFR(6),o[1],0,0,0), C1,4); \
+    GAPB(o[0]=__builtin_amdgcn_mfma_f32_32x32x16_bf16(PAF(3),VFR(3),o[0],0,0,0), C1,8); \
+    GAPB(o[1]=__builtin_amdgcn_mfma_f32_32x32x16_bf16(PAF(3),VFR(7),o[1],0,0,0), C1,12); \
+    }while(0)
+  int t=1;
+  for(;t+5<NT;t+=2){
+    STEP(pB0,pB1,pA0,pA1,t,true,true,true,0);     WAIT_BAR(2); RESC(); ROT();
+    STEP(pA0,pA1,pB0,pB1,t+1,true,true,true,0);   WAIT_BAR(2); RESC(); ROT();
+  }
+  #define ENDW(tt) do{ if((tt)+3<NT){WAIT_BAR(2);} else if((tt)+2<NT){WAIT_BAR(1);} else {WAIT_BAR(0);} }while(0)
+  for(;t+1<NT;t+=2){
+    STEP(pB0,pB1,pA0,pA1,t,(t+3<NT),(t+1<NT),(t+1<NT),1);       ENDW(t);   RESC(); ROT();
+    STEP(pA0,pA1,pB0,pB1,t+1,(t+4<NT),(t+2<NT),(t+2<NT),1);     ENDW(t+1); RESC(); ROT();
+  }
+  STEP(pB0,pB1,pA0,pA1,NT-1,false,false,false,1); RESC();
+  { float sacc=pB0[0]+pB0[1]; _Pragma("unroll") for(int r=2;r<16;++r)sacc+=pB0[r]; _Pragma("unroll") for(int r=0;r<16;++r)sacc+=pB1[r]; l_reg+=sacc;
+    pw0=(u32x4){PKW(pB0,0),PKW(pB0,2),PKW(pB0,4),PKW(pB0,6)};pw1=(u32x4){PKW(pB0,8),PKW(pB0,10),PKW(pB0,12),PKW(pB0,14)};pw2=(u32x4){PKW(pB1,0),PKW(pB1,2),PKW(pB1,4),PKW(pB1,6)};pw3=(u32x4){PKW(pB1,8),PKW(pB1,10),PKW(pB1,12),PKW(pB1,14)};
+    SBAR(); pv(o,vb0+sl_cur,PAF(0),PAF(1),PAF(2),PAF(3)); }
+  #undef PKW
+  #undef PAF
+  #undef VFR
+  #undef PIN
+  #undef MX3
+  #undef GAPA
+  #undef GAPB
+  #undef EX
+  #undef VRD
+  #undef KRD
+  #undef STEP
+  #undef ENDW
+  {auto rr=__builtin_amdgcn_permlane32_swap(__float_as_uint(l_reg),__float_as_uint(l_reg),false,false);l_out=__uint_as_float(rr[0])+__uint_as_float(rr[1]);}
+  asm volatile("s_waitcnt lgkmcnt(0)\n\ts_barrier":::"memory");
+  #undef DMA_K
+  #undef DMA_V
+  #undef HOOK
+  #undef FBIAS
+  #undef START
+  #undef RESC
+  #undef ROT
+}
+template<int THRL,int DMQ,int DMK,int DMO> __device__ __forceinline__ void attn_unit(int tid_,int q0,const bf16*Qu,const bf16*__restrict__ Kh,const bf16*__restrict__ Vh,bf16*Ou,char*shm){
+  const int tid=tid_,lane=tid&63,r32=lane&31,hi=lane>>5; const int wid=__builtin_amdgcn_readfirstlane(tid>>6);
+  HookP hp; hp.tab=(const __attribute__((address_space(3))) float*)((__attribute__((address_space(3))) const char*)shm+LDS_F)+4*hi; hp.qrel=wid*QBLK+r32; hp.ti=0; hp.tq=0; hp.sel=0ull; hp.b31=0.f;
+  f32x16 o[2]; float l_reg;
+  attn_core<THRL,MODE_FOX,DMK>(tid_,(q0+QB)/KVBLK,Qu+(long)(wid*QBLK+r32)*DMQ,Kh,Vh,shm,hp,o,l_reg);
+  float*wsf=(float*)(shm+LDS_WS)+wid*64;
+  if(hi==0)wsf[32+r32]=l_reg;asm volatile("s_waitcnt lgkmcnt(0)":::"memory");
+  float rli[16];
+  #pragma unroll
+  for(int r=0;r<16;++r)rli[r]=__builtin_amdgcn_rcpf(wsf[32+crow(r,hi)]);
+  bf16*Ow=Ou+(long)(wid*QBLK)*DMO;
+  { bf16*stg=(bf16*)(shm+LDS_OST)+wid*2048;
+    #pragma unroll
+    for(int r=0;r<16;++r){const int orow=crow(r,hi);
+      #pragma unroll
+      for(int d0=0;d0<2;++d0)stg[orow*64+d0*32+r32]=(bf16)(cvtpk_s(o[d0][r]*rli[r],0.f)&0xffffu);}
+    asm volatile("s_waitcnt lgkmcnt(0)":::"memory");
+    #pragma unroll
+    for(int i=0;i<4;++i){const int row=i*8+(lane>>3),ch=lane&7; const u32x4 v=*(const u32x4*)(stg+row*64+ch*8); ATTN_STORE16(Ow+(long)row*DMO+ch*8,v);} }
+  asm volatile("s_waitcnt lgkmcnt(0)\n\ts_barrier":::"memory");
+}
+#undef SBAR
+#undef WAIT_BAR
 }
 namespace att {
 constexpr int SLOTB = 8192;
-constexpr int A_K = 0, A_V = 2 * SLOTB, A_WS = 4 * SLOTB, A_OST = A_WS + 2048, A_F = A_OST + 32768, A_IMP = A_F + 16384, A_SEL = A_IMP + 16384, A_LUT = A_SEL + 512,
+constexpr int A_K = 0, A_V = 2 * SLOTB, A_WS = fx::LDS_WS, A_OST = fx::LDS_OST, A_F = fx::LDS_F, A_SEL = A_OST + 65536, A_LUT = A_SEL + 512,
               A_LINV = A_LUT + 6144, A_IMP2 = A_LINV + 1024, A_Q = A_IMP2 + 64 * 65 * 4, A_END = A_Q + 64;
 constexpr int A_IMPRAW = A_OST;
-static_assert(A_IMPRAW + 65536 == A_SEL && A_END <= RING_BYTES, "attention LDS map");
+static_assert(4 * SLOTB <= A_WS && A_IMPRAW + 65536 == A_SEL && A_END <= RING_BYTES && fx::LDS_END <= A_SEL, "attention LDS map");
 enum { MODE_FOX = 0, MODE_SEL = 1, MODE_WIN = 2, MODE_CMPA = 3, MODE_CMPB = 4 };
 struct BrP { int tq, ti, lutoff, tdiag; unsigned long long sel; float b31; };
 #define ATT_NEG (-INFINITY)
@@ -735,23 +1201,31 @@
     store_o((LAS bf16*)(lds + A_OST) + wid * 2048, o, MIX + (rowbase + q0 + 32 * wid) * DM + h * 64, DM, lane);
     ATT_LBAR();
 }
-__device__ __forceinline__ void nsa_unit(Frame& F, int b, int g, int ti) {
+__device__ __forceinline__ void fox2_unit(Frame& F, int b, int h, int qb) {
     int tid_ = F.tid; asm volatile("" : "+v"(tid_));
-    LAS unsigned char* lds = F.lds + RING_OFF; const int wid = __builtin_amdgcn_readfirstlane(tid_ >> 6), lane = tid_ & 63, r32 = lane & 31, hi = lane >> 5;
+    LAS unsigned char* lds = F.lds + RING_OFF;
     const bf16* Z = (const bf16*)(F.ws + WS_Z); bf16* MIX = (bf16*)(F.ws + WS_MIX);
-    const int head = wid >> 1, h = g * 4 + head, tokl = 32 * (wid & 1) + r32, t0 = 64 * ti, tq = t0 + tokl; const size_t rowbase = (size_t)b * SEQ;
-    LAS float* wsf = (LAS float*)(lds + A_WS) + wid * 64;
-    const bf16* zq = Z + (rowbase + tq) * ZP;
-    bf16x8 qr[4];
-#pragma unroll
-    for (int d0 = 0; d0 < 4; ++d0) qr[d0] = *(const GAS bf16x8*)(zq + Z_NQ + h * 64 + hi * 8 + d0 * 16);
-    const float g0 = sigm(bf1(zq[Z_NG + h * 3 + 0])), g1 = sigm(bf1(zq[Z_NG + h * 3 + 1])), g2 = sigm(bf1(zq[Z_NG + h * 3 + 2]));
-    if (F.tid < 128) ((LAS unsigned*)(lds + A_SEL))[F.tid] = 0u;
-    LAS float* otw = (LAS float*)(lds + A_OST) + wid * 2048;
-    BrP P; P.tq = tq; P.ti = ti; P.lutoff = h * 128; P.tdiag = 0; P.sel = 0ull; P.b31 = ((const LAS float*)(lds + A_LUT))[h * 128 + 127];
+    const int q0 = 256 * qb; const size_t rowbase = (size_t)b * SEQ;
+    { const GAS f32x4* src = (const GAS f32x4*)((const float*)(F.ws + WS_F2) + (size_t)(b * 12 + h) * SEQ); LAS f32x4* dst = (LAS f32x4*)(lds + fx::LDS_F);
+      for (int i = tid_; i < (q0 + 256) / 4; i += NWAVES * 64) dst[i] = src[i]; }
+    fxf::attn_unit<8, ZP, ZP, DM>(tid_, q0, Z + (rowbase + q0) * ZP + Z_FQ + h * 64, Z + rowbase * ZP + Z_FK + h * 64, Z + rowbase * ZP + Z_FV + h * 64, MIX + (rowbase + q0) * DM + h * 64, (char*)lds);
+}
+#define NSA_LANE_STATE() \
+    int tid_ = F.tid; asm volatile("" : "+v"(tid_)); \
+    LAS unsigned char* lds = F.lds + RING_OFF; const int wid = __builtin_amdgcn_readfirstlane(tid_ >> 6), lane = tid_ & 63, r32 = lane & 31, hi = lane >> 5; \
+    const bf16* Z = (const bf16*)(F.ws + WS_Z); \
+    const int head = wid >> 1, h = g * 4 + head, tokl = 32 * (wid & 1) + r32, t0 = 64 * ti, tq = t0 + tokl; const size_t rowbase = (size_t)b * SEQ; \
+    LAS float* wsf = (LAS float*)(lds + A_WS) + wid * 64; LAS float* otw = (LAS float*)(lds + A_OST) + wid * 2048; \
+    const bf16* zq = Z + (rowbase + tq) * ZP; \
+    (void)lane; (void)t0; (void)wsf; (void)otw; (void)tokl; (void)head
+#define NSA_LOAD_Q() bf16x8 qr[4]; _Pragma("unroll") for (int d0 = 0; d0 < 4; ++d0) qr[d0] = *(const GAS bf16x8*)(zq + Z_NQ + h * 64 + hi * 8 + d0 * 16)
+__device__ __forceinline__ unsigned long long nsa_cmp(Frame& F, int b, int g, int ti) {
+    NSA_LANE_STATE(); NSA_LOAD_Q();
+    const float g0 = sigm(bf1(zq[Z_NG + h * 3 + 0]));
+    if (tid_ < 128) ((LAS unsigned*)(lds + A_SEL))[tid_] = 0u;
+    BrP P; P.tq = tq; P.ti = ti; P.lutoff = h * 128; P.tdiag = 0; P.sel = 0ull; P.b31 = 0.f;
     const bool need_topk = ti >= 16;
     f32x16 oc[2]; oc[0] = f32x16{}; oc[1] = f32x16{}; float fc = 0.f;
-#ifndef X_NSA_NO_CMP
     { const bf16* Kc = (const bf16*)(F.ws + WS_KCMP) + (size_t)(b * 3 + g) * 256 * 64; const bf16* Vc = (const bf16*)(F.ws + WS_VCMP) + (size_t)(b * 3 + g) * 256 * 64;
       const int nct = (4 * ti + 66) >> 6;
       float m = -1e30f, l = 0.f;
@@ -761,12 +1235,10 @@
       if (hi == 0) ((LAS float*)(lds + A_LINV))[head * 64 + tokl] = linv;
       fc = g0 * linv;
     }
-#endif
     unsigned long long sel = (ti == 63) ? ~0ull : ((1ull << (ti + 1)) - 1ull);
-#ifndef X_NSA_NO_TOPK
     if (need_topk) {
         ATT_LBAR();
-        { const int tok = F.tid >> 3, jg = (F.tid & 7) * 8; const LAS float* raw = (const LAS float*)(lds + A_IMPRAW); const LAS float* li = (const LAS float*)(lds + A_LINV);
+        { const int tok = tid_ >> 3, jg = (tid_ & 7) * 8; const LAS float* raw = (const LAS float*)(lds + A_IMPRAW); const LAS float* li = (const LAS float*)(lds + A_LINV);
           LAS float* imp2 = (LAS float*)(lds + A_IMP2) + tok * 65;
 #pragma unroll
           for (int j = 0; j < 8; ++j) { float s = 0.f;
@@ -774,7 +1246,7 @@
               for (int r = 0; r < 4; ++r) s += raw[(r * 64 + tok) * 64 + jg + j] * li[r * 64 + tok];
               imp2[jg + j] = (jg + j <= ti) ? s : 0.f; } }
         ATT_LBAR();
-        { const int tok = F.tid >> 3, jg = (F.tid & 7) * 8; const LAS float* imp2 = (const LAS float*)(lds + A_IMP2) + tok * 65;
+        { const int tok = tid_ >> 3, jg = (tid_ & 7) * 8; const LAS float* imp2 = (const LAS float*)(lds + A_IMP2) + tok * 65;
           unsigned bits = 0u;
 #pragma unroll
           for (int j = 0; j < 8; ++j) { const int jj = jg + j; bool on;
@@ -788,20 +1260,39 @@
         ATT_LBAR();
         { const LAS unsigned* sp = (const LAS unsigned*)(lds + A_SEL) + tokl * 2; sel = (unsigned long long)sp[0] | ((unsigned long long)sp[1] << 32); }
     }
-#endif
     ot_update(otw, oc, wsf, fc, r32, hi, 0);
-#ifndef X_NSA_NO_SEL
-    { f32x16 o[2]; o[0] = f32x16{}; o[1] = f32x16{}; float m = -1e30f, l = 0.f; P.sel = sel;
+    return sel;
+}
+__device__ __forceinline__ void nsa_sel(Frame& F, int b, int g, int ti, unsigned long long sel) {
+    NSA_LANE_STATE();
+    const float g1 = sigm(bf1(zq[Z_NG + h * 3 + 1])); const float b31 = ((const LAS float*)(lds + A_LUT))[h * 128 + 127];
+#ifdef X_SEL_OLD
+    { NSA_LOAD_Q(); BrP P; P.tq = tq; P.ti = ti; P.lutoff = h * 128; P.tdiag = 0; P.sel = sel; P.b31 = b31;
+      f32x16 o[2]; o[0] = f32x16{}; o[1] = f32x16{}; float m = -1e30f, l = 0.f;
       run_branch<MODE_SEL>(lds, Z + rowbase * ZP + Z_KS + g * 64, Z + rowbase * ZP + Z_VS + g * 64, ZP, 0, ti + 1, qr, o, m, l, P, wid, lane, nullptr, false, 0);
       l = xhalf_sum(l); ot_update(otw, o, wsf, l > 0.f ? g1 / l : 0.f, r32, hi, 1); }
-#endif
-#ifndef X_NSA_NO_WIN
-    { f32x16 o[2]; o[0] = f32x16{}; o[1] = f32x16{}; float m = -1e30f, l = 0.f;
-      run_branch<MODE_WIN>(lds, Z + rowbase * ZP + Z_KW + g * 64, Z + rowbase * ZP + Z_VW + g * 64, ZP, ti >= 8 ? ti - 8 : 0, ti + 1, qr, o, m, l, P, wid, lane, nullptr, false, 0);
-      l = xhalf_sum(l); ot_update(otw, o, wsf, l > 0.f ? g2 / l : 0.f, r32, hi, 2);
-      store_o((LAS bf16*)otw, o, MIX + (rowbase + t0 + 32 * (wid & 1)) * DM + 768 + h * 64, DM, lane); }
-#endif
+#else
+    { f32x16 o[2]; float l;
+      fx::HookP hp; hp.tab = (const LAS float*)(lds + A_LUT) + h * 128; hp.qrel = 0; hp.ti = ti; hp.tq = tq; hp.sel = sel; hp.b31 = b31;
+      fx::attn_core<8, fx::MODE_SEL, ZP>(tid_, (ti + 2) & ~1, zq + Z_NQ + h * 64, Z + rowbase * ZP + Z_KS + g * 64, Z + rowbase * ZP + Z_VS + g * 64, (char*)lds, hp, o, l);
+      ot_update(otw, o, wsf, l > 0.f ? g1 / l : 0.f, r32, hi, 1); }
+#endif
+}
+__device__ __forceinline__ void nsa_win(Frame& F, int b, int g, int ti) {
+    NSA_LANE_STATE(); NSA_LOAD_Q();
+    bf16* MIX = (bf16*)(F.ws + WS_MIX);
+    const float g2 = sigm(bf1(zq[Z_NG + h * 3 + 2]));
+    BrP P; P.tq = tq; P.ti = ti; P.lutoff = h * 128; P.tdiag = 0; P.sel = 0ull; P.b31 = ((const LAS float*)(lds + A_LUT))[h * 128 + 127];
+    f32x16 o[2]; o[0] = f32x16{}; o[1] = f32x16{}; float m = -1e30f, l = 0.f;
+    run_branch<MODE_WIN>(lds, Z + rowbase * ZP + Z_KW + g * 64, Z + rowbase * ZP + Z_VW + g * 64, ZP, ti >= 8 ? ti - 8 : 0, ti + 1, qr, o, m, l, P, wid, lane, nullptr, false, 0);
+    l = xhalf_sum(l); ot_update(otw, o, wsf, l > 0.f ? g2 / l : 0.f, r32, hi, 2);
+    store_o((LAS bf16*)otw, o, MIX + (rowbase + t0 + 32 * (wid & 1)) * DM + 768 + h * 64, DM, lane);
     ATT_LBAR();
+}
+__device__ __forceinline__ void nsa_unit(Frame& F, int b, int g, int ti) {
+    const unsigned long long sel = nsa_cmp(F, b, g, ti);
+    nsa_sel(F, b, g, ti, sel);
+    nsa_win(F, b, g, ti);
 }
 struct OrderTab { unsigned short v[768]; };
 constexpr int fox_cost(int qb) { return 4 * (qb + 1) + 1; }
@@ -821,24 +1312,32 @@
     { const GAS f32x4* src = (const GAS f32x4*)(F.ws + WS_LUT); LAS f32x4* dst = (LAS f32x4*)(lds + att::A_LUT); for (int i = F.tid; i < 12 * 128 / 4; i += NWAVES * 64) dst[i] = src[i]; }
     LDS_WAIT(); __syncthreads();
     LAS unsigned* qs = (LAS unsigned*)(lds + att::A_Q);
-    for (;;) {
+#ifndef X_NO_NSA
+    if (A->flags & FL_NSA) for (;;) {
+        if (F.tid == 0) qs[0] = __hip_atomic_fetch_add(F.ctl + CW_Q + 64 * l + 16, 1u, RLX_AGENT);
+        LDS_WAIT(); __syncthreads();
+        const unsigned qi = qs[0];
+        LDS_WAIT(); __syncthreads();
+        if (qi >= 384u) break;
+        const int ti = 63 - (int)(qi / 6u), bg = (int)(qi % 6u);
+        att::nsa_unit(F, bg / 3, bg % 3, ti);
+    }
+#endif
+#ifndef X_NO_FOX
+    if (A->flags & FL_FOX) for (;;) {
         if (F.tid == 0) qs[0] = __hip_atomic_fetch_add(F.ctl + CW_Q + 64 * l, 1u, RLX_AGENT);
         LDS_WAIT(); __syncthreads();
         const unsigned qi = qs[0];
         LDS_WAIT(); __syncthreads();
-        if (qi >= 768u) break;
-        const unsigned code = att::g_order.v[qi];
-        if (code & 0x8000u) {
-#ifndef X_NO_NSA
-            if (A->flags & FL_NSA) { const int bg = (code >> 6) & 7; att::nsa_unit(F, bg / 3, bg % 3, (int)(code & 63u)); }
-#endif
-        }
-        else {
-#ifndef X_NO_FOX
-            if (A->flags & FL_FOX) { const int bh = (code >> 4) & 31; att::fox_unit(F, bh / 12, bh % 12, (int)(code & 15u)); }
-#endif
-        }
-    }
+        if (qi >= 384u) break;
+        const int qb = 15 - (int)(qi / 24u), bh = (int)(qi % 24u);
+#ifdef X_FOX_OLD
+        att::fox_unit(F, bh / 12, bh % 12, qb);
+#else
+        att::fox2_unit(F, bh / 12, bh % 12, qb);
+#endif
+    }
+#endif
 }
 __global__ void __launch_bounds__(NWAVES * 64, 2) mk_fwd(Args args) {
     extern __shared__ __attribute__((aligned(16))) unsigned char lds[];
@@ -854,30 +1353,34 @@
     if (hi - lo > 1) bar = xcd_barrier_post((unsigned*)(F.ctl + CW_BAR), F.MISC + 8);
 #define IN(k) (lo <= (k) && (k) < hi)
 #define SEAM(k) do { if ((k) + 1 < hi) xcd_barrier(bar); } while (0)
+#ifndef X_DUP
+#define X_DUP 0
+#endif
+#define REP(bit) for (int rep_ = 0; rep_ < (((X_DUP) >> (bit)) & 1) + 1; ++rep_)
 #define WSP(T, off) ((T*)(kargs()->ws + (off)))
-#define FRESH() do { asm volatile("" : "+v"(F.tid)); F.lane = F.tid & 63; F.wave = __builtin_amdgcn_readfirstlane(F.tid >> 6); F.gw = blockIdx.x * NWAVES + F.wave; F.ws = kargs()->ws; F.ctl = (gu32*)(F.ws + WS_CTL); } while (0)
+#define FRESH() do { asm volatile("" : "+v"(F.tid)); { unsigned lb_ = (unsigned)(uintptr_t)F.lds; asm volatile("" : "+s"(lb_)); F.lds = (LAS unsigned char*)(uintptr_t)lb_; F.MISC = (volatile LAS unsigned*)(F.lds + MISC_OFF); } F.lane = F.tid & 63; F.wave = __builtin_amdgcn_readfirstlane(F.tid >> 6); F.gw = blockIdx.x * NWAVES + F.wave; F.ws = kargs()->ws; F.ctl = (gu32*)(F.ws + WS_CTL); } while (0)
 
     #ifndef X_NO_PRO
-    if (IN(PH_PRO)) { FRESH(); p_prologue(F, kargs()); SEAM(PH_PRO); }
+    REP(0) if (IN(PH_PRO)) { FRESH(); p_prologue(F, kargs()); SEAM(PH_PRO); }
 #endif
     if (IN(PH_FIN)) { FRESH(); p_modfin(F, kargs()); SEAM(PH_FIN); }
     for (int l = 0; l < NL; ++l) {
         const int pb = PH_L0 + PH_PER_LAYER * l;
 #define XIN() ((l == 0) ? kargs()->in[IN_X] : WSP(const float, WS_X))
 #define MODL() (WSP(const float, WS_MOD) + (size_t)l * 2 * MODW)
-        if (IN(pb + LP_NORM1)) { FRESH(); p_norm(F, XIN(), kargs()->in[IN_N1G] + l * DM, MODL(), 0, DM, WSP(bf16, WS_XN)); SEAM(pb + LP_NORM1); }
+        REP(1) if (IN(pb + LP_NORM1)) { FRESH(); p_norm(F, XIN(), kargs()->in[IN_N1G] + l * DM, MODL(), 0, DM, WSP(bf16, WS_XN)); SEAM(pb + LP_NORM1); }
 #ifndef X_NO_GIN
-        if (IN(pb + LP_GIN)) {
+        REP(2) if (IN(pb + LP_GIN)) {
             pg8::Gemm g{WSP(bf16, WS_XN), WSP(const bf16, WS_WIN) + (size_t)l * ZP * DM, MTOK, ZP, DM}; pg8::StaticOrder S; S.init(MTOK, ZP, (int)gridDim.x, (int)blockIdx.x);
-            pg8::EpiZ E{WSP(bf16, WS_Z), ZP, Z_QTILES, QSCALE};
+            pg8::EpiZ E{WSP(bf16, WS_Z), ZP, Z_QTILES, QSCALE, Z_GLU_TILE0};
             pg8::gemm_phase<pg8::EpiZ, pg8::StaticOrder, true, true>(F.lds + RING_OFF, g, S, E);
             SEAM(pb + LP_GIN); }
 #endif
 #ifndef X_NO_PRE
-        if (IN(pb + LP_PRE)) { FRESH(); if (kargs()->flags & FL_PRE) p_pre(F, kargs(), l); SEAM(pb + LP_PRE); }
+        REP(3) if (IN(pb + LP_PRE)) { FRESH(); if (kargs()->flags & FL_PRE) p_pre(F, kargs(), l); SEAM(pb + LP_PRE); }
 #endif
 #ifndef X_NO_ATTN
-        if (IN(pb + LP_ATTN)) { FRESH(); p_attn(F, kargs(), l); SEAM(pb + LP_ATTN); }
+        REP(4) if (IN(pb + LP_ATTN)) { FRESH(); p_attn(F, kargs(), l + NL * rep_); SEAM(pb + LP_ATTN); }
 #endif
 #ifndef X_NO_GOUT
         if (IN(pb + LP_GOUT)) {
@@ -886,9 +1389,9 @@
             pg8::gemm_phase<pg8::EpiResGate, pg8::StaticOrder, true, true>(F.lds + RING_OFF, g, S, E);
             SEAM(pb + LP_GOUT); }
 #endif
-        if (IN(pb + LP_NORM2)) { FRESH(); p_norm(F, WSP(const float, WS_X), kargs()->in[IN_N2G] + l * DM, MODL(), 3 * DM, 4 * DM, WSP(bf16, WS_XN)); SEAM(pb + LP_NORM2); }
+        REP(1) if (IN(pb + LP_NORM2)) { FRESH(); p_norm(F, WSP(const float, WS_X), kargs()->in[IN_N2G] + l * DM, MODL(), 3 * DM, 4 * DM, WSP(bf16, WS_XN)); SEAM(pb + LP_NORM2); }
 #ifndef X_NO_G1
-        if (IN(pb + LP_G1)) {
+        REP(6) if (IN(pb + LP_G1)) {
             pg8::Gemm g{WSP(bf16, WS_XN), WSP(const bf16, WS_W1) + (size_t)l * DFF * DM, MTOK, DFF, DM}; pg8::StaticOrder S; S.init(MTOK, DFF, (int)gridDim.x, (int)blockIdx.x);
             pg8::EpiRelu2 E{WSP(bf16, WS_HB), DFF};
             pg8::gemm_phase<pg8::EpiRelu2, pg8::StaticOrder, true, true>(F.lds + RING_OFF, g, S, E);
@@ -1024,7 +1527,7 @@
     __shared__ float red[8]; __shared__ float red2[8];
     const int row = blockIdx.x, b = row / SEQ, t = row % SEQ, c = threadIdx.x;
     float y = 0.f;
-    for (int k = 0; k < 31; ++k) { const int tt = t - 30 + k; if (tt < 0) continue; const bf16* zr = Z + (size_t)(b * SEQ + tt) * ZP; y += bf1(zr[Z_CA + c]) * sigm(bf1(zr[Z_CG + c])) * w[k * 512 + c]; }
+    for (int k = 0; k < 31; ++k) { const int tt = t - 30 + k; if (tt < 0) continue; const bf16* zr = Z + (size_t)(b * SEQ + tt) * ZP; y += bf1(zr[Z_CU + 256 * (c >> 7) + (c & 127)]) * w[k * 512 + c]; }
     y += bias[c];
     float s1 = wave_sum(y); if ((c & 63) == 0) red[c >> 6] = s1; __syncthreads();
     float mu = 0.f; for (int i = 0; i < 8; ++i) mu += red[i]; mu *= (1.f / 512.f);
```

Result: faster. 4.442 ms (-11.0%).
